# Optimization experiments

Measured on AMD Instinct MI355X. Metric: run time of the kernel, lower is better.

## Reference

```python
"""Hybrid autoregressive decoder layer.

Layer = x + 1/2 SwiGLU(RMSNorm x)                       (macaron first half-step)
      -> x + W_out[ sig(g_nsa) * Y_nsa + sig(g_ssm) * Y_ssm ]   (parallel gated token mixers)
      -> x + 1/2 SwiGLU(RMSNorm x)                       (macaron second half-step)
Y_nsa: native sparse attention (compressed / selected top-k / sliding window, per-head gates, QK-norm, NoPE).
Y_ssm: S5 complex-diagonal MIMO state space (ZOH, associative scan) + D skip, GELU, GLU to D_MODEL.
Inputs: x (BATCH, SEQ, D_MODEL) float32; all parameters stacked with a leading DEPTH axis.
Output: (BATCH, SEQ, D_MODEL).
"""
import math
import jax, jax.numpy as jnp
from jax import lax

D_MODEL = 1024
BATCH = 8
SEQ = 4096
DEPTH = 1

NSA_HEADS = 8
NSA_KV_GROUPS = 2
HEAD_DIM = 64
Q_PER_KV = NSA_HEADS // NSA_KV_GROUPS
NSA_WIDTH = NSA_HEADS * HEAD_DIM
KV_WIDTH = NSA_KV_GROUPS * HEAD_DIM
CMP_BLOCK = 32
CMP_STRIDE = 16
CMP_HIDDEN = 256
SLC_BLOCK = 64
SLC_TOPK = 16
SLC_QBLOCK = 64
WINDOW = 512
WIN_BLOCK = 128
FORCE_BONUS = 1000.0
SSM_GROUP = 16
SSM_GROUPS = 32
SSM_STATE = 64
SSM_WIDTH = SSM_GROUPS * SSM_GROUP
D_FF = 2816
RMS_EPS = 1e-6
IN_WIDTH = NSA_WIDTH + 6 * KV_WIDTH + 3 * NSA_HEADS + SSM_WIDTH + 2 * D_MODEL


def _rmsnorm(x, g):
    xf = x.astype(jnp.float32)
    return xf * lax.rsqrt(jnp.mean(xf * xf, axis=-1, keepdims=True) + RMS_EPS) * g.astype(jnp.float32)


def _swiglu(x, g, w_gate, w_up, w_down):
    h = _rmsnorm(x, g)
    return (jax.nn.silu(h @ w_gate) * (h @ w_up)) @ w_down


def _masked_softmax(s, mask):
    s = jnp.where(mask, s.astype(jnp.float32), -1e30)
    m = jnp.max(s, axis=-1, keepdims=True)
    e = jnp.where(mask, jnp.exp(s - m), 0.0)
    den = jnp.sum(e, axis=-1, keepdims=True)
    return e / jnp.where(den > 0, den, 1.0)


def _compress(kv, pos, w1, w2):
    b, s, g, d = kv.shape
    chunks = kv.reshape(b, s // CMP_STRIDE, CMP_STRIDE, g, d)
    blocks = jnp.concatenate([chunks[:, :-1], chunks[:, 1:]], axis=2) + pos[:, None, :]
    flat = blocks.transpose(0, 1, 3, 2, 4).reshape(b, s // CMP_STRIDE - 1, g, CMP_BLOCK * d)
    return jax.nn.gelu(flat @ w1) @ w2


def _selected_attention(q, k, v, sel, scale):
    b, s, g, r, d = q.shape
    n = sel.shape[-1]
    ns = s // SLC_BLOCK
    nq = s // SLC_QBLOCK
    kb = k.reshape(b, ns, SLC_BLOCK, g, d).transpose(0, 3, 1, 2, 4)
    vb = v.reshape(b, ns, SLC_BLOCK, g, d).transpose(0, 3, 1, 2, 4)
    qc = q.reshape(b, nq, SLC_QBLOCK, g, r, d).transpose(1, 0, 2, 3, 4, 5)
    ic = sel.reshape(b, g, nq, SLC_QBLOCK, n).transpose(2, 0, 1, 3, 4)
    tc = jnp.arange(s).reshape(nq, SLC_QBLOCK)
    bi = jnp.arange(b)[:, None, None, None]
    gi = jnp.arange(g)[None, :, None, None]
    offs = jnp.arange(SLC_BLOCK)

    def step(args):
        qb, ib, tb = args
        kg = kb[bi, gi, ib]
        vg = vb[bi, gi, ib]
        sc = jnp.einsum('bqgrd,bgqnkd->bgrqnk', qb, kg) * scale
        kpos = ib[..., None] * SLC_BLOCK + offs
        mask = (kpos <= tb[:, None, None])[:, :, None]
        p = _masked_softmax(sc.reshape(b, g, r, SLC_QBLOCK, n * SLC_BLOCK),
                            mask.reshape(b, g, 1, SLC_QBLOCK, n * SLC_BLOCK))
        return jnp.einsum('bgrqk,bgqkd->bqgrd', p,
                          vg.reshape(b, g, SLC_QBLOCK, n * SLC_BLOCK, d).astype(jnp.float32))

    o = lax.map(step, (qc, ic, tc))
    return o.transpose(1, 0, 2, 3, 4, 5).reshape(b, s, g, r, d)


def _window_attention(q, k, v, scale):
    b, s, g, r, d = q.shape
    nb = s // WIN_BLOCK
    nprev = WINDOW // WIN_BLOCK
    pad = ((0, 0), (WINDOW, 0), (0, 0), (0, 0))
    kp = jnp.pad(k, pad).reshape(b, nb + nprev, WIN_BLOCK, g, d)
    vp = jnp.pad(v, pad).reshape(b, nb + nprev, WIN_BLOCK, g, d)
    band_k = jnp.concatenate([kp[:, i:i + nb] for i in range(nprev + 1)], axis=2)
    band_v = jnp.concatenate([vp[:, i:i + nb] for i in range(nprev + 1)], axis=2)
    qw = q.reshape(b, nb, WIN_BLOCK, g, r, d)
    sc = jnp.einsum('bnqgrd,bnkgd->bgrnqk', qw, band_k) * scale
    blk = jnp.arange(nb)[:, None] * WIN_BLOCK
    qpos = blk + jnp.arange(WIN_BLOCK)[None, :]
    kpos = blk - WINDOW + jnp.arange((nprev + 1) * WIN_BLOCK)[None, :]
    diff = qpos[:, :, None] - kpos[:, None, :]
    mask = (diff >= 0) & (diff < WINDOW) & (kpos[:, None, :] >= 0)
    p = _masked_softmax(sc, mask)
    o = jnp.einsum('bgrnqk,bnkgd->bnqgrd', p, band_v.astype(jnp.float32))
    return o.reshape(b, s, g, r, d)


def _nsa(q, k_cmp, v_cmp, k_slc, v_slc, k_win, v_win, gate_logits, q_norm,
         k_norm_cmp, k_norm_slc, k_norm_win, cmp_pos_k, cmp_pos_v,
         cmp_k_w1, cmp_k_w2, cmp_v_w1, cmp_v_w2):
    b, s, g, r, d = q.shape
    scale = HEAD_DIM ** -0.5
    t = jnp.arange(s)
    q = _rmsnorm(q, q_norm)
    kc = _rmsnorm(_compress(k_cmp, cmp_pos_k, cmp_k_w1, cmp_k_w2), k_norm_cmp)
    vc = _compress(v_cmp, cmp_pos_v, cmp_v_w1, cmp_v_w2).astype(jnp.float32)
    nc = kc.shape[1]
    ci = jnp.arange(nc)
    sc = jnp.einsum('bsgrd,bcgd->bgrsc', q, kc) * scale
    cmp_mask = (ci * CMP_STRIDE + CMP_BLOCK - 1)[None, :] <= t[:, None]
    p_cmp = _masked_softmax(sc, cmp_mask)
    o_cmp = jnp.einsum('bgrsc,bcgd->bsgrd', p_cmp, vc)
    ns = s // SLC_BLOCK
    j = jnp.arange(ns)
    overlap = ((ci[:, None] * CMP_STRIDE < (j[None, :] + 1) * SLC_BLOCK) &
               (ci[:, None] * CMP_STRIDE + CMP_BLOCK > j[None, :] * SLC_BLOCK)).astype(jnp.float32)
    imp = jnp.einsum('bgrsc,cj->bgsj', p_cmp, overlap)
    qblk = t // SLC_BLOCK
    force = (j[None, :] == 0) | (j[None, :] == qblk[:, None]) | (j[None, :] == qblk[:, None] - 1)
    score = jnp.where(j[None, :] <= qblk[:, None], imp + FORCE_BONUS * force.astype(jnp.float32), -1e30)
    _, sel = lax.top_k(score, min(SLC_TOPK, ns))
    o_slc = _selected_attention(q, _rmsnorm(k_slc, k_norm_slc), v_slc, sel, scale)
    o_win = _window_attention(q, _rmsnorm(k_win, k_norm_win), v_win, scale)
    gates = jax.nn.sigmoid(gate_logits.astype(jnp.float32)).reshape(b, s, 3, g, r, 1)
    o = gates[:, :, 0] * o_cmp + gates[:, :, 1] * o_slc + gates[:, :, 2] * o_win
    return o.reshape(b, s, NSA_WIDTH)


def _complex_affine_combine(e1, e2):
    a1r, a1i, b1r, b1i = e1
    a2r, a2i, b2r, b2i = e2
    return (a2r * a1r - a2i * a1i,
            a2r * a1i + a2i * a1r,
            a2r * b1r - a2i * b1i + b2r,
            a2r * b1i + a2i * b1r + b2i)


def _s5_glu(u, lambda_re, lambda_im, log_step, b_re, b_im, c_re, c_im, d_skip, glu_w):
    b, s, _ = u.shape
    u = u.astype(jnp.float32).reshape(b, s, SSM_GROUPS, SSM_GROUP)
    lr = lambda_re.astype(jnp.float32)
    li = lambda_im.astype(jnp.float32)
    step = jnp.exp(log_step.astype(jnp.float32))[:, None]
    mag = jnp.exp(lr * step)
    ar = mag * jnp.cos(li * step)
    ai = mag * jnp.sin(li * step)
    den = lr * lr + li * li
    cr = ((ar - 1.0) * lr + ai * li) / den
    cim = (ai * lr - (ar - 1.0) * li) / den
    br = b_re.astype(jnp.float32)
    bim = b_im.astype(jnp.float32)
    bbr = cr[..., None] * br - cim[..., None] * bim
    bbi = cr[..., None] * bim + cim[..., None] * br
    ur = jnp.einsum('bsgc,gpc->bsgp', u, bbr)
    ui = jnp.einsum('bsgc,gpc->bsgp', u, bbi)
    a_r = jnp.broadcast_to(ar[None, None], (1, s, SSM_GROUPS, SSM_STATE))
    a_i = jnp.broadcast_to(ai[None, None], (1, s, SSM_GROUPS, SSM_STATE))
    _, _, xr, xi = lax.associative_scan(_complex_affine_combine, (a_r, a_i, ur, ui), axis=1)
    y = (jnp.einsum('bsgp,gcp->bsgc', xr, c_re.astype(jnp.float32))
         - jnp.einsum('bsgp,gcp->bsgc', xi, c_im.astype(jnp.float32))
         + d_skip.astype(jnp.float32) * u)
    hg = jax.nn.gelu(y.reshape(b, s, SSM_WIDTH)) @ glu_w
    val, gate = jnp.split(hg, 2, axis=-1)
    return val * jax.nn.sigmoid(gate)


def _mixing(x, mix_norm, w_in, q_norm, k_norm_cmp, k_norm_slc, k_norm_win, cmp_pos_k, cmp_pos_v,
            cmp_k_w1, cmp_k_w2, cmp_v_w1, cmp_v_w2, w_nsa_proj, ssm_lambda_re, ssm_lambda_im,
            ssm_log_step, ssm_b_re, ssm_b_im, ssm_c_re, ssm_c_im, ssm_d, ssm_glu_w, w_out):
    b, s, _ = x.shape
    h = _rmsnorm(x, mix_norm)
    proj = h @ w_in
    sizes = [NSA_WIDTH] + [KV_WIDTH] * 6 + [3 * NSA_HEADS, SSM_WIDTH, D_MODEL, D_MODEL]
    cuts = [sum(sizes[:i + 1]) for i in range(len(sizes) - 1)]
    q, kc, vc, ks, vs, kw, vw, nsa_gate, ssm_u, gate_nsa, gate_ssm = jnp.split(proj, cuts, axis=-1)
    kvr = lambda z: z.reshape(b, s, NSA_KV_GROUPS, HEAD_DIM)
    o_nsa = _nsa(q.reshape(b, s, NSA_KV_GROUPS, Q_PER_KV, HEAD_DIM), kvr(kc), kvr(vc), kvr(ks), kvr(vs),
                 kvr(kw), kvr(vw), nsa_gate, q_norm, k_norm_cmp, k_norm_slc, k_norm_win,
                 cmp_pos_k, cmp_pos_v, cmp_k_w1, cmp_k_w2, cmp_v_w1, cmp_v_w2)
    y_nsa = o_nsa @ w_nsa_proj
    y_ssm = _s5_glu(ssm_u, ssm_lambda_re, ssm_lambda_im, ssm_log_step, ssm_b_re, ssm_b_im,
                    ssm_c_re, ssm_c_im, ssm_d, ssm_glu_w)
    merged = jax.nn.sigmoid(gate_nsa) * y_nsa + jax.nn.sigmoid(gate_ssm) * y_ssm
    return merged @ w_out


def setup_inputs(seed: int = 0) -> dict:
    key = jax.random.key(seed)
    ks = jax.random.split(key, 32)
    L = DEPTH
    nrm = lambda k, shape, sc: jax.random.normal(k, shape, jnp.float32) * sc
    gain = lambda k, n: 1.0 + 0.01 * jax.random.normal(k, (L, n), jnp.float32)
    lam_n = jnp.arange(SSM_STATE, dtype=jnp.float32)
    return {
        'x': nrm(ks[0], (BATCH, SEQ, D_MODEL), 1.0),
        'ffn1_norm': gain(ks[1], D_MODEL),
        'ffn1_w_gate': nrm(ks[2], (L, D_MODEL, D_FF), D_MODEL ** -0.5),
        'ffn1_w_up': nrm(ks[3], (L, D_MODEL, D_FF), D_MODEL ** -0.5),
        'ffn1_w_down': nrm(ks[4], (L, D_FF, D_MODEL), D_FF ** -0.5),
        'mix_norm': gain(ks[5], D_MODEL),
        'w_in': nrm(ks[6], (L, D_MODEL, IN_WIDTH), D_MODEL ** -0.5),
        'q_norm': gain(ks[7], HEAD_DIM),
        'k_norm_cmp': gain(ks[8], HEAD_DIM),
        'k_norm_slc': gain(ks[9], HEAD_DIM),
        'k_norm_win': gain(ks[10], HEAD_DIM),
        'cmp_pos_k': nrm(ks[11], (L, CMP_BLOCK, HEAD_DIM), 0.1),
        'cmp_pos_v': nrm(ks[12], (L, CMP_BLOCK, HEAD_DIM), 0.1),
        'cmp_k_w1': nrm(ks[13], (L, CMP_BLOCK * HEAD_DIM, CMP_HIDDEN), (CMP_BLOCK * HEAD_DIM) ** -0.5),
        'cmp_k_w2': nrm(ks[14], (L, CMP_HIDDEN, HEAD_DIM), CMP_HIDDEN ** -0.5),
        'cmp_v_w1': nrm(ks[15], (L, CMP_BLOCK * HEAD_DIM, CMP_HIDDEN), (CMP_BLOCK * HEAD_DIM) ** -0.5),
        'cmp_v_w2': nrm(ks[16], (L, CMP_HIDDEN, HEAD_DIM), CMP_HIDDEN ** -0.5),
        'w_nsa_proj': nrm(ks[17], (L, NSA_WIDTH, D_MODEL), NSA_WIDTH ** -0.5),
        'ssm_lambda_re': -0.5 + nrm(ks[18], (L, SSM_GROUPS, SSM_STATE), 0.01),
        'ssm_lambda_im': math.pi * lam_n + nrm(ks[19], (L, SSM_GROUPS, SSM_STATE), 0.01),
        'ssm_log_step': jax.random.uniform(ks[20], (L, SSM_GROUPS), jnp.float32,
                                           minval=math.log(1e-3), maxval=math.log(1e-1)),
        'ssm_b_re': nrm(ks[21], (L, SSM_GROUPS, SSM_STATE, SSM_GROUP), (2 * SSM_GROUP) ** -0.5),
        'ssm_b_im': nrm(ks[22], (L, SSM_GROUPS, SSM_STATE, SSM_GROUP), (2 * SSM_GROUP) ** -0.5),
        'ssm_c_re': nrm(ks[23], (L, SSM_GROUPS, SSM_GROUP, SSM_STATE), (2 * SSM_STATE) ** -0.5),
        'ssm_c_im': nrm(ks[24], (L, SSM_GROUPS, SSM_GROUP, SSM_STATE), (2 * SSM_STATE) ** -0.5),
        'ssm_d': nrm(ks[25], (L, SSM_GROUPS, SSM_GROUP), 1.0),
        'ssm_glu_w': nrm(ks[26], (L, SSM_WIDTH, 2 * D_MODEL), SSM_WIDTH ** -0.5),
        'w_out': nrm(ks[27], (L, D_MODEL, D_MODEL), D_MODEL ** -0.5),
        'ffn2_norm': gain(ks[28], D_MODEL),
        'ffn2_w_gate': nrm(ks[29], (L, D_MODEL, D_FF), D_MODEL ** -0.5),
        'ffn2_w_up': nrm(ks[30], (L, D_MODEL, D_FF), D_MODEL ** -0.5),
        'ffn2_w_down': nrm(ks[31], (L, D_FF, D_MODEL), D_FF ** -0.5),
    }


def reference(x, ffn1_norm, ffn1_w_gate, ffn1_w_up, ffn1_w_down, mix_norm, w_in, q_norm,
              k_norm_cmp, k_norm_slc, k_norm_win, cmp_pos_k, cmp_pos_v, cmp_k_w1, cmp_k_w2,
              cmp_v_w1, cmp_v_w2, w_nsa_proj, ssm_lambda_re, ssm_lambda_im, ssm_log_step,
              ssm_b_re, ssm_b_im, ssm_c_re, ssm_c_im, ssm_d, ssm_glu_w, w_out,
              ffn2_norm, ffn2_w_gate, ffn2_w_up, ffn2_w_down):
    in_dtype = x.dtype
    h = x.astype(jnp.float32)
    for l in range(DEPTH):
        h = h + 0.5 * _swiglu(h, ffn1_norm[l], ffn1_w_gate[l], ffn1_w_up[l], ffn1_w_down[l])
        h = h + _mixing(h, mix_norm[l], w_in[l], q_norm[l], k_norm_cmp[l], k_norm_slc[l],
                        k_norm_win[l], cmp_pos_k[l], cmp_pos_v[l], cmp_k_w1[l], cmp_k_w2[l],
                        cmp_v_w1[l], cmp_v_w2[l], w_nsa_proj[l], ssm_lambda_re[l],
                        ssm_lambda_im[l], ssm_log_step[l], ssm_b_re[l], ssm_b_im[l],
                        ssm_c_re[l], ssm_c_im[l], ssm_d[l], ssm_glu_w[l], w_out[l])
        h = h + 0.5 * _swiglu(h, ffn2_norm[l], ffn2_w_gate[l], ffn2_w_up[l], ffn2_w_down[l])
    return h.astype(in_dtype)
```

## Files before the change

### kernel.hip

```cpp
#include <hip/hip_runtime.h>
#include <cstdint>
#include <cstdio>

typedef unsigned short bf16_t;
constexpr int BATCH = 8, SEQ = 4096, DM = 1024, T = BATCH * SEQ;
constexpr int FF = 2816, NH = 8, NG = 2, HD = 64;
constexpr int INW = 3864, NCMP = 255;
constexpr int SSM_G = 32, SSM_C = 16, SSM_P = 64;
constexpr float RMS_EPS = 1e-6f;
constexpr float C2 = 0.125f * 1.4426950408889634f;

__device__ __forceinline__ float bf2f(bf16_t v) { return __uint_as_float(((unsigned)v) << 16); }
__device__ __forceinline__ bf16_t f2bf(float f) { unsigned u = __float_as_uint(f); return (bf16_t)((u + 0x7fffu + ((u >> 16) & 1u)) >> 16); }
__device__ __forceinline__ unsigned pk2(float lo, float hi) { return (unsigned)f2bf(lo) | ((unsigned)f2bf(hi) << 16); }
__device__ __forceinline__ float sigmoidf_(float x) { return 1.f / (1.f + __expf(-x)); }
__device__ __forceinline__ float gelu_tanh(float x) { const float u = 0.7978845608028654f * (x + 0.044715f * x * x * x); return 0.5f * x * (1.f + tanhf(u)); }
__device__ __forceinline__ float fsigmoid(float x) { return __builtin_amdgcn_rcpf(1.f + __builtin_amdgcn_exp2f(-1.4426950408889634f * x)); }
__device__ __forceinline__ float fgelu_tanh(float x) { const float u = 0.7978845608028654f * (x + 0.044715f * x * x * x); return x * fsigmoid(2.f * u); }
__device__ __forceinline__ float wave_sum(float v) {
#pragma unroll
    for (int o = 1; o < 64; o <<= 1) v += __shfl_xor(v, o);
    return v;
}
__device__ __forceinline__ float wave_max(float v) {
#pragma unroll
    for (int o = 1; o < 64; o <<= 1) v = fmaxf(v, __shfl_xor(v, o));
    return v;
}

constexpr size_t MiB = 1u << 20;
constexpr size_t WS_CTL = 0, CTL_ZERO_BYTES = 32 * 1024;
constexpr size_t WS_W1GU = 1 * MiB;
constexpr size_t WS_W1D = 12 * MiB;
constexpr size_t WS_WIN = 18 * MiB;
constexpr size_t WS_WC1K = 26 * MiB;
constexpr size_t WS_WC1V = 27 * MiB;
constexpr size_t WS_MISC = 28 * MiB;
constexpr size_t WS_WNSA = 29 * MiB;
constexpr size_t WS_WGLU = 30 * MiB;
constexpr size_t WS_WOUT = 32 * MiB;
constexpr size_t WS_W2GU = 34 * MiB;
constexpr size_t WS_W2D = 45 * MiB;
constexpr size_t WS_W1S = 51 * MiB;
constexpr size_t WS_WTOEP = 60 * MiB;
constexpr size_t WS_KTAB = 132 * MiB;
constexpr size_t WS_SSQ = 134 * MiB;
constexpr size_t WS_G3 = 136 * MiB;
constexpr size_t WS_HID = 139 * MiB;
constexpr size_t WS_KCMP = 143 * MiB;
constexpr size_t WS_VCMP = 143 * MiB + 512 * 1024;
constexpr size_t WS_SSMP = 144 * MiB;
constexpr size_t WS_SST = 145 * MiB;
constexpr size_t WS_XN = 161 * MiB;
constexpr size_t WS_BIG = 225 * MiB;
constexpr size_t WS_ACT = WS_BIG;
constexpr size_t WS_SGN = WS_BIG;
constexpr size_t WS_SGS = WS_BIG + 64 * MiB;
constexpr size_t WS_Q = WS_BIG + 128 * MiB;
constexpr size_t WS_KS = WS_BIG + 160 * MiB;
constexpr size_t WS_VS = WS_BIG + 168 * MiB;
constexpr size_t WS_KW = WS_BIG + 176 * MiB;
constexpr size_t WS_VW = WS_BIG + 184 * MiB;
constexpr size_t WS_KCR = WS_BIG + 192 * MiB;
constexpr size_t WS_VCR = WS_BIG + 201 * MiB;
constexpr size_t WS_ACAT = WS_BIG + 210 * MiB;
constexpr size_t WS_OWIN = WS_BIG + 246 * MiB;
constexpr size_t WS_M1 = WS_BIG + 128 * MiB;
constexpr size_t WS_MERGED = WS_BIG + 192 * MiB;
constexpr size_t WS_ONSA = WS_XN;
constexpr size_t WS_GELUY = WS_XN + 32 * MiB;
constexpr size_t WS_END = 512 * MiB;
constexpr int ACAT_LD = 1152;

namespace pg8 {
#define PG8_LAS __attribute__((address_space(3)))
typedef short bf16x8 __attribute__((ext_vector_type(8)));
typedef float f32x4 __attribute__((ext_vector_type(4)));
typedef float f32x2 __attribute__((ext_vector_type(2)));
typedef unsigned u32x4 __attribute__((ext_vector_type(4)));
typedef unsigned u32x2 __attribute__((ext_vector_type(2)));
constexpr int BM = 256, BK = 64, HALF = 128, HTB = HALF * BK * 2  , STAGE_BYTES = 8 * HTB, NXCD = 8, WGM = 8;

__host__ __device__ __forceinline__ int lds_byte(int r, int c) { const int st = (r >> 4) * 2 + (c >> 5), rr = r & 15, cc = c & 31, ob = rr * 64 + cc * 2; return st * 1024 + (ob ^ (((ob >> 9) & 1) << 5)); }
__host__ __device__ __forceinline__ void stage_rc(int b, int& R, int& C) { const int st = b / 1024, sb = b % 1024, swz = sb ^ (((sb >> 9) & 1) << 5); R = (st >> 1) * 16 + swz / 64; C = (st & 1) * 32 + (swz % 64) / 2; }
__host__ __device__ __forceinline__ int perm32(int rho) { const int n = rho >> 4, i = rho & 15; return 8 * (i >> 2) + 4 * n + (i & 3); }

struct Unit { int pm, pn, pg; };
struct Gemm { const bf16_t* A; const bf16_t* Bt; int lda, ldb, K; size_t gsA, gsB; };

struct StaticOrder {
    int nM, nN, nwg, G, c;
    __host__ __device__ __forceinline__ void init(int M, int N, int G_, int c_) { nM = M / BM; nN = N / BM; nwg = nM * nN; G = G_; c = c_; }
    __host__ __device__ __forceinline__ bool next(int i, Unit& u) const {
        const long L = (long)i * G + c; if (L >= nwg) return false;
        int wgid = (int)L; { const int q = nwg / NXCD, r = nwg % NXCD, xcd = wgid % NXCD, off = wgid / NXCD; wgid = (xcd < r ? xcd * (q + 1) : r * (q + 1) + (xcd - r) * q) + off; }
        const int nig = WGM * nN, gid = wgid / nig, fm = gid * WGM, gsz = (nM - fm) < WGM ? (nM - fm) : WGM;
        u.pm = fm + ((wgid % nig) % gsz); u.pn = (wgid % nig) / gsz; u.pg = 0; return true;
    }
};
struct GroupOrder {
    int nM, nN, ng, G, c;
    __host__ __device__ __forceinline__ void init(int nM_, int nN_, int ng_, int G_, int c_) { nM = nM_; nN = nN_; ng = ng_; G = G_; c = c_; }
    __host__ __device__ __forceinline__ bool next(int i, Unit& u) const {
        if (c < 0) return false;
        const long L = (long)i * G + c; if (L >= (long)ng * nM * nN) return false;
        const int per = nM * nN, r = (int)(L % per); u.pg = (int)(L / per); u.pm = r % nM; u.pn = r / nM; return true;
    }
};

struct SplitOrder {
    StaticOrder S;
    __host__ __device__ __forceinline__ bool next(int i, Unit& u) const { Unit t; if (!S.next(i >> 1, t)) return false; u.pm = t.pm; u.pn = 2 * t.pn + (i & 1); u.pg = 0; return true; }
};
typedef __bf16 bf16x2_t __attribute__((ext_vector_type(2)));
__device__ __forceinline__ unsigned cvt_pk_bf16(float lo, float hi) { f32x2 v = {lo, hi}; bf16x2_t b = __builtin_convertvector(v, bf16x2_t); return __builtin_bit_cast(unsigned, b); }

template <class Epi, class Sched, bool ALIGN_EPI = false, bool SP2 = false>
__device__ __forceinline__ void gemm_phase(PG8_LAS unsigned char* lds, const Gemm g, const Sched& S, const Epi& E) {
    const int tid = threadIdx.x, wid = __builtin_amdgcn_readfirstlane(tid >> 6), lane = tid & 63, wr = wid >> 2, wc = wid & 3, fr = lane & 15, fq = lane >> 4;
    const int K = g.K, nt = K / BK;
    unsigned voffA[2], voffB[2];
#pragma unroll
    for (int i = 0; i < 2; ++i) { int R, C; stage_rc(tid * 16 + i * 8192, R, C); const int Rb = Epi::PERM ? ((R & ~31) + perm32(R & 31)) : R;
        voffA[i] = (unsigned)(R * g.lda + C) * 2u; voffB[i] = (unsigned)(Rb * g.ldb + C) * 2u; }
    const size_t kstep = (size_t)(BK * 2);
    const size_t hstepA = (size_t)HALF * g.lda * 2, hstepB = (size_t)HALF * g.ldb * 2;
    const size_t tstepA = 2 * hstepA, tstepB = 2 * hstepB;
    const unsigned ldsw = (unsigned)wid * 1024u;
    const int aoff = lds_byte(wr * 64 + fr, fq * 8), boff = lds_byte(wc * 32 + fr, fq * 8);
#define PG8_SA(b, h) (((b) * 2 + (h)) * HTB)
#define PG8_SB(b, h) ((4 + (b) * 2 + (h)) * HTB)
#define PG8_STAGE(bufoff, gbase, voff) do { _Pragma("unroll") for (int _i = 0; _i < 2; ++_i) \
        __builtin_amdgcn_global_load_lds((const unsigned*)((const char*)(gbase) + (voff)[_i]), (PG8_LAS unsigned*)(lds + (bufoff) + ldsw + _i * 8192), 16, 0, 0); } while (0)
#define PG8_LDA(dst, b, h) do { _Pragma("unroll") for (int m = 0; m < 4; ++m) _Pragma("unroll") for (int k = 0; k < 2; ++k) dst[m][k] = *(const PG8_LAS bf16x8*)(lds + PG8_SA(b, h) + aoff + m * 2048 + k * 1024); } while (0)
#define PG8_LDB(dst, b, h) do { _Pragma("unroll") for (int n = 0; n < 2; ++n) _Pragma("unroll") for (int k = 0; k < 2; ++k) dst[n][k] = *(const PG8_LAS bf16x8*)(lds + PG8_SB(b, h) + boff + n * 2048 + k * 1024); } while (0)
#define PG8_MMA(ai, bj, At, Bt) do { __builtin_amdgcn_s_setprio(1); _Pragma("unroll") for (int m = 0; m < 4; ++m) _Pragma("unroll") for (int n = 0; n < 2; ++n) _Pragma("unroll") for (int k = 0; k < 2; ++k) \
        acc[ai][bj][m][n] = __builtin_amdgcn_mfma_f32_16x16x32_bf16(Bt[n][k], At[m][k], acc[ai][bj][m][n], 0, 0, 0); __builtin_amdgcn_s_setprio(0); } while (0)
#define PG8_WAIT_V(n) asm volatile("s_waitcnt vmcnt(" #n ")" ::: "memory")
#define PG8_WAIT_L(n) asm volatile("s_waitcnt lgkmcnt(" #n ")" ::: "memory")
#define PG8_BAR __builtin_amdgcn_s_barrier()
#define PG8_SCHED __builtin_amdgcn_sched_barrier(0)
    Unit cur, nxt; int ui = 0;
    if (!S.next(0, cur)) return;
    f32x4 acc[2][2][4][2];
    if constexpr (Epi::HAS_INIT) E.init(acc, cur, wr, wc, fr, fq);
    else {
#pragma unroll
    for (int a = 0; a < 2; ++a)
#pragma unroll
        for (int b = 0; b < 2; ++b)
#pragma unroll
            for (int m = 0; m < 4; ++m)
#pragma unroll
                for (int n = 0; n < 2; ++n) acc[a][b][m][n] = (f32x4){0.f, 0.f, 0.f, 0.f};
    }
    bf16x8 At[4][2], B0[2][2], B1[2][2];
    const char* cA = (const char*)g.A + (size_t)cur.pg * g.gsA + (size_t)cur.pm * tstepA; const char* cB = (const char*)g.Bt + (size_t)cur.pg * g.gsB + (size_t)cur.pn * tstepB;
    if constexpr (SP2) {
        PG8_STAGE(PG8_SB(0, 0), cB, voffB); PG8_STAGE(PG8_SB(0, 1), cB + hstepB, voffB); PG8_STAGE(PG8_SA(0, 0), cA, voffA); PG8_STAGE(PG8_SA(0, 1), cA + hstepA, voffA);
        if (wr == 1) PG8_BAR;
        PG8_WAIT_V(2); PG8_BAR;
        PG8_STAGE(PG8_SB(1, 0), cB + kstep, voffB); PG8_STAGE(PG8_SA(1, 0), cA + kstep, voffA); PG8_STAGE(PG8_SB(1, 1), cB + hstepB + kstep, voffB);
        PG8_WAIT_V(6); PG8_BAR;
    } else {
        PG8_STAGE(PG8_SB(0, 0), cB, voffB); PG8_STAGE(PG8_SA(0, 0), cA, voffA); PG8_STAGE(PG8_SB(0, 1), cB + hstepB, voffB); PG8_STAGE(PG8_SA(0, 1), cA + hstepA, voffA);
        if (wr == 1) PG8_BAR;
        PG8_WAIT_V(4); PG8_BAR;
        PG8_STAGE(PG8_SB(1, 0), cB + kstep, voffB); PG8_STAGE(PG8_SA(1, 0), cA + kstep, voffA); PG8_STAGE(PG8_SB(1, 1), cB + hstepB + kstep, voffB);
        PG8_WAIT_V(6); PG8_BAR;
    }
    for (;;) {
        const bool has_next = S.next(ui + 1, nxt);
        const char* nA = has_next ? (const char*)g.A + (size_t)nxt.pg * g.gsA + (size_t)nxt.pm * tstepA : cA; const char* nB = has_next ? (const char*)g.Bt + (size_t)nxt.pg * g.gsB + (size_t)nxt.pn * tstepB : cB;
        for (int t = 0; t < nt; t += 2) {
            const bool last = (t == nt - 2);
            const char* a1 = cA + (size_t)(t + 1) * kstep;
            const char* a2 = last ? nA : cA + (size_t)(t + 2) * kstep; const char* b2 = last ? nB : cB + (size_t)(t + 2) * kstep;
            const char* a3 = a2 + kstep; const char* b3 = b2 + kstep;
            if constexpr (SP2) {
            PG8_LDB(B0, 0, 0); PG8_LDB(B1, 0, 1); PG8_SCHED; PG8_LDA(At, 0, 0); PG8_STAGE(PG8_SA(1, 1), a1 + hstepA, voffA);
            PG8_WAIT_V(8); PG8_WAIT_L(0); PG8_BAR; PG8_MMA(0, 0, At, B0); PG8_MMA(0, 1, At, B1); PG8_BAR; PG8_SCHED;
            PG8_LDA(At, 0, 1); PG8_STAGE(PG8_SB(0, 0), b2, voffB); PG8_STAGE(PG8_SB(0, 1), b2 + hstepB, voffB); PG8_STAGE(PG8_SA(0, 0), a2, voffA);
            PG8_WAIT_V(8); PG8_WAIT_L(0); PG8_BAR; PG8_MMA(1, 0, At, B0); PG8_MMA(1, 1, At, B1); PG8_BAR; PG8_SCHED;
            PG8_LDB(B0, 1, 0); PG8_LDB(B1, 1, 1); PG8_SCHED; PG8_LDA(At, 1, 0); PG8_STAGE(PG8_SA(0, 1), a2 + hstepA, voffA);
            PG8_WAIT_V(8); PG8_WAIT_L(0); PG8_BAR; PG8_MMA(0, 0, At, B0); PG8_MMA(0, 1, At, B1); PG8_BAR; PG8_SCHED;
            PG8_LDA(At, 1, 1); PG8_STAGE(PG8_SB(1, 0), b3, voffB); PG8_STAGE(PG8_SB(1, 1), b3 + hstepB, voffB); PG8_STAGE(PG8_SA(1, 0), a3, voffA);
            PG8_WAIT_V(8); PG8_WAIT_L(0); PG8_BAR; PG8_MMA(1, 0, At, B0); PG8_MMA(1, 1, At, B1); PG8_BAR; PG8_SCHED;
            } else {
            PG8_LDB(B0, 0, 0); PG8_SCHED; PG8_LDA(At, 0, 0); PG8_STAGE(PG8_SA(1, 1), a1 + hstepA, voffA);
            PG8_WAIT_L(8); PG8_BAR; PG8_WAIT_L(0); PG8_MMA(0, 0, At, B0); PG8_BAR; PG8_SCHED;
            PG8_LDB(B1, 0, 1); PG8_STAGE(PG8_SB(0, 0), b2, voffB);
            PG8_BAR; PG8_WAIT_L(0); PG8_MMA(0, 1, At, B1); PG8_BAR;
            PG8_LDA(At, 0, 1); PG8_STAGE(PG8_SA(0, 0), a2, voffA);
            PG8_BAR; PG8_WAIT_L(0); PG8_MMA(1, 0, At, B0); PG8_BAR; PG8_SCHED;
            PG8_STAGE(PG8_SB(0, 1), b2 + hstepB, voffB);
            PG8_WAIT_V(6); PG8_BAR; PG8_MMA(1, 1, At, B1); PG8_BAR;
            PG8_LDB(B0, 1, 0); PG8_SCHED; PG8_LDA(At, 1, 0); PG8_STAGE(PG8_SA(0, 1), a2 + hstepA, voffA);
            PG8_WAIT_L(8); PG8_BAR; PG8_WAIT_L(0); PG8_MMA(0, 0, At, B0); PG8_BAR; PG8_SCHED;
            PG8_LDB(B1, 1, 1); PG8_STAGE(PG8_SB(1, 0), b3, voffB);
            PG8_BAR; PG8_WAIT_L(0); PG8_MMA(0, 1, At, B1); PG8_BAR;
            PG8_LDA(At, 1, 1); PG8_STAGE(PG8_SA(1, 0), a3, voffA);
            PG8_BAR; PG8_WAIT_L(0); PG8_MMA(1, 0, At, B0); PG8_BAR; PG8_SCHED;
            PG8_STAGE(PG8_SB(1, 1), b3 + hstepB, voffB);
            PG8_WAIT_V(6); PG8_BAR; PG8_MMA(1, 1, At, B1); PG8_BAR;
            }
        }
        if constexpr (ALIGN_EPI) { if (wr == 0) PG8_BAR; }
        if constexpr (!Epi::AFTER_DRAIN) { E(acc, cur, wr, wc, fr, fq); }
        if (!has_next) break;
        if constexpr (Epi::HAS_INIT) E.init(acc, nxt, wr, wc, fr, fq);
        else {
#pragma unroll
        for (int a = 0; a < 2; ++a)
#pragma unroll
            for (int b = 0; b < 2; ++b)
#pragma unroll
                for (int m = 0; m < 4; ++m)
#pragma unroll
                    for (int n = 0; n < 2; ++n) acc[a][b][m][n] = (f32x4){0.f, 0.f, 0.f, 0.f};
        }
        cur = nxt; cA = nA; cB = nB; ++ui;
        if constexpr (ALIGN_EPI) { if (wr == 1) PG8_BAR; }
    }
    PG8_WAIT_V(0);
    if constexpr (!ALIGN_EPI) { if (wr == 0) PG8_BAR; }
    PG8_BAR;
    if constexpr (Epi::AFTER_DRAIN) { E.fused(acc, cur, wr, wc, fr, fq, lds, wid, lane); }
#undef PG8_SA
#undef PG8_SB
#undef PG8_STAGE
#undef PG8_LDA
#undef PG8_LDB
#undef PG8_MMA
#undef PG8_WAIT_V
#undef PG8_WAIT_L
#undef PG8_BAR
#undef PG8_SCHED
}
}
#define PG8_SP2 true
#define PG8_ALIGN true

namespace epi {
using pg8::f32x4; using pg8::u32x4; using pg8::u32x2; using pg8::Unit; using pg8::cvt_pk_bf16;
constexpr int HALF = 128, BM = 256;

__device__ __forceinline__ float rstd_row(const float* ssq, int row, int fq) {
    const f32x4 p = *(const f32x4*)(ssq + (size_t)row * 16 + 4 * fq);
    float s = (p[0] + p[1]) + (p[2] + p[3]);
    s += __shfl_xor(s, 16); s += __shfl_xor(s, 32);
    return rsqrtf(s * (1.f / DM) + RMS_EPS);
}
__device__ __forceinline__ void rstd8(const float* ssq, int row0, int fq, float (&rs)[8]) {
    f32x4 p[8];
#pragma unroll
    for (int i = 0; i < 8; ++i) p[i] = *(const f32x4*)(ssq + (size_t)(row0 + (i >> 2) * HALF + (i & 3) * 16) * 16 + 4 * fq);
#pragma unroll
    for (int i = 0; i < 8; ++i) { float s = (p[i][0] + p[i][1]) + (p[i][2] + p[i][3]); s += __shfl_xor(s, 16); s += __shfl_xor(s, 32); rs[i] = rsqrtf(s * (1.f / DM) + RMS_EPS); }
}
__device__ __forceinline__ void rstd8_cached(const float* ssq, int pm, int& cached_pm, PG8_LAS float* tab, int row0, int wr, int wc, int fr, int fq, float (&rs)[8]) {
    PG8_LAS f32x4* mine = (PG8_LAS f32x4*)(tab + (((wr * 4 + wc) * 64 + fq * 16 + fr) * 8));
    if (pm != cached_pm) { rstd8(ssq, row0, fq, rs); mine[0] = (f32x4){rs[0], rs[1], rs[2], rs[3]}; mine[1] = (f32x4){rs[4], rs[5], rs[6], rs[7]}; cached_pm = pm; }
    else { const f32x4 a = mine[0], b = mine[1]; rs[0] = a[0]; rs[1] = a[1]; rs[2] = a[2]; rs[3] = a[3]; rs[4] = b[0]; rs[5] = b[1]; rs[6] = b[2]; rs[7] = b[3]; }
}
__device__ __forceinline__ u32x4 pack8(const f32x4& a, const f32x4& b) { u32x4 w; w.x = cvt_pk_bf16(a[0], a[1]); w.y = cvt_pk_bf16(a[2], a[3]); w.z = cvt_pk_bf16(b[0], b[1]); w.w = cvt_pk_bf16(b[2], b[3]); return w; }

struct EpiSwiGLU {
    static constexpr bool PERM = true, AFTER_DRAIN = false, HAS_INIT = false;
    bf16_t* act; const float* ssq; PG8_LAS float* rs_tab; mutable int cached_pm;
    __device__ __forceinline__ void operator()(const f32x4 (&acc)[2][2][4][2], const Unit& u, int wr, int wc, int fr, int fq) const {
        const int row0 = u.pm * BM + wr * 64 + fr, col0 = u.pn * HALF + wc * 32 + 8 * fq;
        float rs8[8]; rstd8_cached(ssq, u.pm, cached_pm, rs_tab, row0, wr, wc, fr, fq, rs8);
#pragma unroll
        for (int ai = 0; ai < 2; ++ai)
#pragma unroll
            for (int m = 0; m < 4; ++m) { const int row = row0 + ai * HALF + m * 16; const float rs = rs8[ai * 4 + m];
                f32x4 o[2];
#pragma unroll
                for (int n = 0; n < 2; ++n)
#pragma unroll
                    for (int j = 0; j < 4; ++j) { const float gv = acc[ai][0][m][n][j] * rs, uv = acc[ai][1][m][n][j] * rs; o[n][j] = gv * fsigmoid(gv) * uv; }
                *(u32x4*)(act + (size_t)row * FF + col0) = pack8(o[0], o[1]); }
    }
};

__device__ __forceinline__ void unpack8(const u32x4& w, f32x4& a, f32x4& b) {
    a[0] = __uint_as_float(w.x << 16); a[1] = __uint_as_float(w.x & 0xffff0000u); a[2] = __uint_as_float(w.y << 16); a[3] = __uint_as_float(w.y & 0xffff0000u);
    b[0] = __uint_as_float(w.z << 16); b[1] = __uint_as_float(w.z & 0xffff0000u); b[2] = __uint_as_float(w.w << 16); b[3] = __uint_as_float(w.w & 0xffff0000u);
}
template <bool IN_BF16, bool OUT_F32>
struct EpiResid {
    static constexpr bool PERM = true, AFTER_DRAIN = false, HAS_INIT = true;
    const float* xin; const bf16_t* xb_in; float* out; float alpha; bf16_t* xb_out; float* ssq;
    __device__ __forceinline__ void init(f32x4 (&acc)[2][2][4][2], const Unit& u, int wr, int wc, int fr, int fq) const {
        const int row0 = u.pm * BM + wr * 64 + fr, col0 = u.pn * BM + wc * 32 + 8 * fq; const float ia = 1.f / alpha;
        if constexpr (IN_BF16) {
            u32x4 t[2][4][2];
#pragma unroll
            for (int ai = 0; ai < 2; ++ai)
#pragma unroll
                for (int m = 0; m < 4; ++m)
#pragma unroll
                    for (int bj = 0; bj < 2; ++bj) t[ai][m][bj] = *(const u32x4*)(xb_in + (size_t)(row0 + ai * HALF + m * 16) * DM + col0 + bj * HALF);
#pragma unroll
            for (int ai = 0; ai < 2; ++ai)
#pragma unroll
                for (int m = 0; m < 4; ++m)
#pragma unroll
                    for (int bj = 0; bj < 2; ++bj) { f32x4 a, b; unpack8(t[ai][m][bj], a, b); acc[ai][bj][m][0] = a * ia; acc[ai][bj][m][1] = b * ia; }
        } else {
#pragma unroll
            for (int ai = 0; ai < 2; ++ai)
#pragma unroll
                for (int m = 0; m < 4; ++m)
#pragma unroll
                    for (int bj = 0; bj < 2; ++bj) { const size_t ix = (size_t)(row0 + ai * HALF + m * 16) * DM + col0 + bj * HALF;
                        acc[ai][bj][m][0] = *(const f32x4*)(xin + ix); acc[ai][bj][m][1] = *(const f32x4*)(xin + ix + 4); }
#pragma unroll
            for (int ai = 0; ai < 2; ++ai)
#pragma unroll
                for (int m = 0; m < 4; ++m)
#pragma unroll
                    for (int bj = 0; bj < 2; ++bj) { acc[ai][bj][m][0] *= ia; acc[ai][bj][m][1] *= ia; }
        }
    }
    __device__ __forceinline__ void operator()(const f32x4 (&acc)[2][2][4][2], const Unit& u, int wr, int wc, int fr, int fq) const {
        const int row0 = u.pm * BM + wr * 64 + fr, col0 = u.pn * BM + wc * 32 + 8 * fq;
#pragma unroll
        for (int ai = 0; ai < 2; ++ai)
#pragma unroll
            for (int m = 0; m < 4; ++m) { const int row = row0 + ai * HALF + m * 16; float ss = 0.f;
#pragma unroll
                for (int bj = 0; bj < 2; ++bj) { const size_t ix = (size_t)row * DM + col0 + bj * HALF;
                    const f32x4 o0 = acc[ai][bj][m][0] * alpha, o1 = acc[ai][bj][m][1] * alpha;
                    if constexpr (OUT_F32) { *(f32x4*)(out + ix) = o0; *(f32x4*)(out + ix + 4) = o1; }
                    else { *(u32x4*)(xb_out + ix) = pack8(o0, o1);
                        ss += (o0[0] * o0[0] + o0[1] * o0[1]) + (o0[2] * o0[2] + o0[3] * o0[3]) + (o1[0] * o1[0] + o1[1] * o1[1]) + (o1[2] * o1[2] + o1[3] * o1[3]); } }
                if constexpr (!OUT_F32) { ss += __shfl_xor(ss, 16); ss += __shfl_xor(ss, 32); if (fq == 0) ssq[(size_t)row * 16 + u.pn * 4 + wc] = ss; } }
    }
};

__device__ __forceinline__ void unpack8u(const u32x2& w, f32x4& a, f32x4& b) {
    const float k = 1.f / 255.f;
    a[0] = (float)(w.x & 255u) * k; a[1] = (float)((w.x >> 8) & 255u) * k; a[2] = (float)((w.x >> 16) & 255u) * k; a[3] = (float)(w.x >> 24) * k;
    b[0] = (float)(w.y & 255u) * k; b[1] = (float)((w.y >> 8) & 255u) * k; b[2] = (float)((w.y >> 16) & 255u) * k; b[3] = (float)(w.y >> 24) * k;
}
struct EpiWin {
    static constexpr bool PERM = true, AFTER_DRAIN = false, HAS_INIT = false;
    const float* ssq; bf16_t *q, *ks, *vs, *kw, *vw, *kcr, *vcr, *acat, *sgn, *sgs; float* g3; const float *q_norm, *k_norm_slc, *k_norm_win; PG8_LAS float* rs_tab; mutable int cached_pm;
    __device__ __forceinline__ void operator()(const f32x4 (&acc)[2][2][4][2], const Unit& u, int wr, int wc, int fr, int fq) const {
        const int row0 = u.pm * BM + wr * 64 + fr, pn = u.pn;
        float rs8[8]; rstd8_cached(ssq, u.pm, cached_pm, rs_tab, row0, wr, wc, fr, fq, rs8);
        if (pn < 5) {
            const int slot = 4 * pn + wc;
            bf16_t* base; int nh, idx; const float* gain = nullptr; float scale = 1.f;
            if (slot < 8) { base = q; nh = NH; idx = slot; gain = q_norm; scale = C2; }
            else if (slot < 10) { base = kcr; nh = NG; idx = slot - 8; }
            else if (slot < 12) { base = vcr; nh = NG; idx = slot - 10; }
            else if (slot < 14) { base = ks; nh = NG; idx = slot - 12; gain = k_norm_slc; }
            else if (slot < 16) { base = vs; nh = NG; idx = slot - 14; }
            else if (slot < 18) { base = kw; nh = NG; idx = slot - 16; gain = k_norm_win; }
            else { base = vw; nh = NG; idx = slot - 18; }
            f32x4 gv[2][2];
#pragma unroll
            for (int bj = 0; bj < 2; ++bj)
#pragma unroll
                for (int n = 0; n < 2; ++n) gv[bj][n] = gain ? *(const f32x4*)(gain + 32 * bj + 8 * fq + 4 * n) * scale : (f32x4){1.f, 1.f, 1.f, 1.f};
#pragma unroll
            for (int ai = 0; ai < 2; ++ai)
#pragma unroll
                for (int m = 0; m < 4; ++m) { const int row = row0 + ai * HALF + m * 16; const float rs = rs8[ai * 4 + m]; const int b = row / SEQ, s = row % SEQ;
                    f32x4 v[2][2]; float ss = 0.f;
#pragma unroll
                    for (int bj = 0; bj < 2; ++bj)
#pragma unroll
                        for (int n = 0; n < 2; ++n) { v[bj][n] = acc[ai][bj][m][n] * rs; ss += (v[bj][n][0] * v[bj][n][0] + v[bj][n][1] * v[bj][n][1]) + (v[bj][n][2] * v[bj][n][2] + v[bj][n][3] * v[bj][n][3]); }
                    float rn = 1.f;
                    if (gain) { ss += __shfl_xor(ss, 16); ss += __shfl_xor(ss, 32); rn = rsqrtf(ss * (1.f / 64.f) + RMS_EPS); }
                    bf16_t* dst = base + (((size_t)b * nh + idx) * SEQ + s) * 64 + 8 * fq;
#pragma unroll
                    for (int bj = 0; bj < 2; ++bj) *(u32x4*)(dst + 32 * bj) = pack8(v[bj][0] * gv[bj][0] * rn, v[bj][1] * gv[bj][1] * rn); }
        } else if (pn < 7) {
#pragma unroll
            for (int ai = 0; ai < 2; ++ai)
#pragma unroll
                for (int m = 0; m < 4; ++m) { const int row = row0 + ai * HALF + m * 16; const float rs = rs8[ai * 4 + m]; const int b = row / SEQ, s = row % SEQ;
#pragma unroll
                    for (int bj = 0; bj < 2; ++bj) { const int ch0 = 256 * (pn - 5) + 128 * bj + 32 * wc + 8 * fq, g = ch0 >> 4, ci0 = ch0 & 15;
                        *(u32x4*)(acat + ((size_t)g * 512 + b * 64 + (s >> 6)) * ACAT_LD + (s & 63) * 16 + ci0) = pack8(acc[ai][bj][m][0] * rs, acc[ai][bj][m][1] * rs); } }
        } else if (pn < 15) {
            unsigned char* dstb = (unsigned char*)(pn < 11 ? sgn : sgs) + 256 * (pn - (pn < 11 ? 7 : 11)) + 32 * wc + 8 * fq;
#pragma unroll
            for (int ai = 0; ai < 2; ++ai)
#pragma unroll
                for (int m = 0; m < 4; ++m) { const int row = row0 + ai * HALF + m * 16; const float rs = rs8[ai * 4 + m];
#pragma unroll
                    for (int bj = 0; bj < 2; ++bj) { f32x4 a, b2;
#pragma unroll
                        for (int j = 0; j < 4; ++j) { a[j] = fsigmoid(acc[ai][bj][m][0][j] * rs) * 255.f + 0.5f; b2[j] = fsigmoid(acc[ai][bj][m][1][j] * rs) * 255.f + 0.5f; }
                        u32x2 w; w.x = (unsigned)a[0] | ((unsigned)a[1] << 8) | ((unsigned)a[2] << 16) | ((unsigned)a[3] << 24); w.y = (unsigned)b2[0] | ((unsigned)b2[1] << 8) | ((unsigned)b2[2] << 16) | ((unsigned)b2[3] << 24);
                        *(u32x2*)(dstb + (size_t)row * DM + 128 * bj) = w; } }
        } else {
#pragma unroll
            for (int ai = 0; ai < 2; ++ai)
#pragma unroll
                for (int m = 0; m < 4; ++m) { const int row = row0 + ai * HALF + m * 16; const float rs = rs8[ai * 4 + m];
                    if (wc == 0 && fq < 3) {
#pragma unroll
                        for (int n = 0; n < 2; ++n) { f32x4 a;
#pragma unroll
                            for (int j = 0; j < 4; ++j) a[j] = fsigmoid(acc[ai][0][m][n][j] * rs);
                            *(f32x4*)(g3 + (size_t)row * 24 + 8 * fq + 4 * n) = a; } } }
        }
    }
};
struct EpiNsa {
    static constexpr bool PERM = true, AFTER_DRAIN = false, HAS_INIT = false;
    const bf16_t* sgn; bf16_t* m1;
    __device__ __forceinline__ void operator()(const f32x4 (&acc)[2][2][4][2], const Unit& u, int wr, int wc, int fr, int fq) const {
        const int row0 = u.pm * BM + wr * 64 + fr, col0 = u.pn * BM + wc * 32 + 8 * fq;
#pragma unroll
        for (int ai = 0; ai < 2; ++ai) {
            u32x2 g[4][2];
#pragma unroll
            for (int m = 0; m < 4; ++m)
#pragma unroll
                for (int bj = 0; bj < 2; ++bj) g[m][bj] = *(const u32x2*)((const unsigned char*)sgn + (size_t)(row0 + ai * HALF + m * 16) * DM + col0 + bj * HALF);
#pragma unroll
            for (int m = 0; m < 4; ++m)
#pragma unroll
                for (int bj = 0; bj < 2; ++bj) { const size_t ix = (size_t)(row0 + ai * HALF + m * 16) * DM + col0 + bj * HALF; f32x4 ga, gb; unpack8u(g[m][bj], ga, gb);
                    *(u32x4*)(m1 + ix) = pack8(ga * acc[ai][bj][m][0], gb * acc[ai][bj][m][1]); }
        }
    }
};
struct EpiGlu {
    static constexpr bool PERM = true, AFTER_DRAIN = false, HAS_INIT = false;
    const bf16_t* sgs; const bf16_t* m1; bf16_t* merged;
    __device__ __forceinline__ void operator()(const f32x4 (&acc)[2][2][4][2], const Unit& u, int wr, int wc, int fr, int fq) const {
        const int row0 = u.pm * BM + wr * 64 + fr, col0 = u.pn * HALF + wc * 32 + 8 * fq;
#pragma unroll
        for (int ai = 0; ai < 2; ++ai) {
            u32x2 gs[4]; u32x4 mm[4];
#pragma unroll
            for (int m = 0; m < 4; ++m) { const size_t ix = (size_t)(row0 + ai * HALF + m * 16) * DM + col0; gs[m] = *(const u32x2*)((const unsigned char*)sgs + ix); mm[m] = *(const u32x4*)(m1 + ix); }
#pragma unroll
            for (int m = 0; m < 4; ++m) { const size_t ix = (size_t)(row0 + ai * HALF + m * 16) * DM + col0;
                f32x4 ga, gb, ma, mb; unpack8u(gs[m], ga, gb); unpack8(mm[m], ma, mb);
                f32x4 oa, ob;
#pragma unroll
                for (int j = 0; j < 4; ++j) { oa[j] = ma[j] + ga[j] * acc[ai][0][m][0][j] * fsigmoid(acc[ai][1][m][0][j]); ob[j] = mb[j] + gb[j] * acc[ai][0][m][1][j] * fsigmoid(acc[ai][1][m][1][j]); }
                *(u32x4*)(merged + ix) = pack8(oa, ob); }
        }
    }
};
struct EpiCmp1 {
    static constexpr bool PERM = true, AFTER_DRAIN = false, HAS_INIT = false;
    bf16_t* hid; const float* biasp;
    __device__ __forceinline__ void operator()(const f32x4 (&acc)[2][2][4][2], const Unit& u, int wr, int wc, int fr, int fq) const {
        const int row0 = u.pm * BM + wr * 64 + fr, col0 = wc * 32 + 8 * fq;
        f32x4 bv[2][2];
#pragma unroll
        for (int bj = 0; bj < 2; ++bj)
#pragma unroll
            for (int n = 0; n < 2; ++n) { f32x4 s = {0.f, 0.f, 0.f, 0.f};
#pragma unroll
                for (int k = 0; k < 8; ++k) s += *(const f32x4*)(biasp + ((size_t)u.pg * 8 + k) * 256 + col0 + bj * HALF + 4 * n);
                bv[bj][n] = s; }
#pragma unroll
        for (int ai = 0; ai < 2; ++ai)
#pragma unroll
            for (int m = 0; m < 4; ++m) { const int row = row0 + ai * HALF + m * 16;
#pragma unroll
                for (int bj = 0; bj < 2; ++bj) { f32x4 a, b2;
#pragma unroll
                    for (int j = 0; j < 4; ++j) { a[j] = fgelu_tanh(acc[ai][bj][m][0][j] + bv[bj][0][j]); b2[j] = fgelu_tanh(acc[ai][bj][m][1][j] + bv[bj][1][j]); }
                    *(u32x4*)(hid + ((size_t)u.pg * 4096 + row) * 256 + col0 + bj * HALF) = pack8(a, b2); } }
    }
};
struct EpiSst {
    static constexpr bool PERM = false, AFTER_DRAIN = false, HAS_INIT = false;
    float* S;
    __device__ __forceinline__ void operator()(const f32x4 (&acc)[2][2][4][2], const Unit& u, int wr, int wc, int fr, int fq) const {
        const int row0 = u.pm * BM + wr * 64 + fr, col0 = wc * 32 + 4 * fq;
#pragma unroll
        for (int ai = 0; ai < 2; ++ai)
#pragma unroll
            for (int m = 0; m < 4; ++m) { float* rp = S + ((size_t)u.pg * 512 + row0 + ai * HALF + m * 16) * 128 + col0;
#pragma unroll
                for (int n = 0; n < 2; ++n) *(f32x4*)(rp + 16 * n) = acc[ai][0][m][n]; }
    }
};
struct EpiSsmOut {
    static constexpr bool PERM = true, AFTER_DRAIN = false, HAS_INIT = false;
    const bf16_t* acat; const float* dskip; bf16_t* geluy;
    __device__ __forceinline__ void operator()(const f32x4 (&acc)[2][2][4][2], const Unit& u, int wr, int wc, int fr, int fq) const {
        const int g = u.pg, row0 = u.pm * BM + wr * 64 + fr;
        f32x4 dv[2];
#pragma unroll
        for (int bj = 0; bj < 2; ++bj) { }
        const int co0 = 8 * (fq & 1);
        dv[0] = *(const f32x4*)(dskip + g * 16 + co0); dv[1] = *(const f32x4*)(dskip + g * 16 + co0 + 4);
#pragma unroll
        for (int ai = 0; ai < 2; ++ai) {
            u32x4 uu[4][2];
#pragma unroll
            for (int m = 0; m < 4; ++m)
#pragma unroll
                for (int bj = 0; bj < 2; ++bj) uu[m][bj] = *(const u32x4*)(acat + ((size_t)g * 512 + row0 + ai * HALF + m * 16) * ACAT_LD + u.pn * BM + bj * HALF + wc * 32 + 8 * fq);
#pragma unroll
            for (int m = 0; m < 4; ++m) { const int rr = row0 + ai * HALF + m * 16, b = rr >> 6, c = rr & 63;
#pragma unroll
                for (int bj = 0; bj < 2; ++bj) { const int col = u.pn * BM + bj * HALF + wc * 32 + 8 * fq, i = col >> 4;
                    f32x4 ua, ub; unpack8(uu[m][bj], ua, ub);
                    f32x4 ya = acc[ai][bj][m][0] + dv[0] * ua, yb = acc[ai][bj][m][1] + dv[1] * ub;
#pragma unroll
                    for (int j = 0; j < 4; ++j) { ya[j] = fgelu_tanh(ya[j]); yb[j] = fgelu_tanh(yb[j]); }
                    *(u32x4*)(geluy + ((size_t)b * SEQ + 64 * c + i) * 512 + 16 * g + co0) = pack8(ya, yb); } }
        }
    }
};
}

constexpr int NWAVES = 8;
constexpr int RING_OFF = 0, RING_BYTES = 131072;
constexpr int LDS_BYTES = 163840;
constexpr int LDSCTL_OFF = LDS_BYTES - 512, MISC_OFF = LDSCTL_OFF + 320;
constexpr int CW_TMO = 0, CW_CODE = 1, CW_TOEP = 64, CW_BAR = 4096;

#define GAS __attribute__((address_space(1)))
#define LAS __attribute__((address_space(3)))
typedef unsigned v4u __attribute__((ext_vector_type(4)));
typedef float f32x4 __attribute__((ext_vector_type(4)));
typedef GAS unsigned gu32;
#define RLX_AGENT __ATOMIC_RELAXED, __HIP_MEMORY_SCOPE_AGENT
#define LDS_WAIT() asm volatile("s_waitcnt lgkmcnt(0)" ::: "memory")
#define VM_WAIT() asm volatile("s_waitcnt vmcnt(0)" ::: "memory")

#define XB_TMO      128
#define XB_XCNT(j)  (256  + 64 * (j))
#define XB_XSUB(j)  (1280 + 64 * (j))
#define XB_XGEN(j)  (2304 + 64 * (j))
#define XB_TOP      3328
#define XB_TOPGEN   3392
#define XCD_BAR_WORDS 3456
#define XB_SPIN_CAP (1u << 18)
__device__ __forceinline__ unsigned xb_ld(unsigned* p)              { return __hip_atomic_load(p, __ATOMIC_RELAXED, __HIP_MEMORY_SCOPE_AGENT); }
__device__ __forceinline__ unsigned xb_add(unsigned* p, unsigned v) { return __hip_atomic_fetch_add(p, v, __ATOMIC_RELAXED, __HIP_MEMORY_SCOPE_AGENT); }
__device__ __forceinline__ unsigned xb_xcc_id() { return (unsigned)__builtin_amdgcn_s_getreg((3 << 11) | 20) & 0xFu; }
#define XB_SPIN(cond, bar) do { unsigned _sp = 0; while (cond) { __builtin_amdgcn_s_sleep(1); \
    if ((++_sp & 255u) == 0u) { if (xb_ld(&(bar)[XB_TMO])) break; if (_sp > XB_SPIN_CAP) { atomicAdd(&(bar)[XB_TMO], 1u); break; } } } } while (0)
struct XcdBarrier { unsigned* bar; unsigned x; volatile LAS unsigned* st; };
__device__ __forceinline__ XcdBarrier xcd_barrier_post(unsigned* bar, volatile LAS unsigned* st) {
    XcdBarrier b; b.bar = bar; b.x = xb_xcc_id(); b.st = st;
    if (threadIdx.x == 0) (void)xb_add(&bar[XB_XCNT(b.x)], 1u);
    return b;
}
__device__ __forceinline__ void xcd_barrier_complete(unsigned* bar, unsigned x, unsigned& nloc, unsigned& nx) {
    const unsigned G = gridDim.x * gridDim.y * gridDim.z;
    unsigned sum, cnt, mine, sp = 0u;
    for (;;) {
        sum = 0u; cnt = 0u; mine = 0u;
#pragma unroll
        for (unsigned j = 0; j < 16; ++j) { const unsigned c = xb_ld(&bar[XB_XCNT(j)]); sum += c; cnt += (c > 0u) ? 1u : 0u; mine = (j == x) ? c : mine; }
        if (sum == G) break;
        __builtin_amdgcn_s_sleep(1);
        if ((++sp & 255u) == 0u) { if (xb_ld(&bar[XB_TMO])) break; if (sp > XB_SPIN_CAP) { atomicAdd(&bar[XB_TMO], 1u); break; } }
    }
    nloc = mine > 0u ? mine : 1u; nx = cnt > 0u ? cnt : 1u;
}
__device__ __forceinline__ void xcd_barrier(const XcdBarrier& b) {
    asm volatile("s_waitcnt vmcnt(0)" ::: "memory");
    __syncthreads();
    if (threadIdx.x == 0) {
        unsigned* bar = b.bar;
        __builtin_amdgcn_s_waitcnt(0);
        unsigned nloc = b.st[0], nx = b.st[1];
        if (nloc == 0u) { xcd_barrier_complete(bar, b.x, nloc, nx); b.st[0] = nloc; b.st[1] = nx; }
        const unsigned old = xb_add(&bar[XB_XSUB(b.x)], 1u);
        const unsigned gen = old / nloc;
        if (old + 1u == (gen + 1u) * nloc) {
            __builtin_amdgcn_fence(__ATOMIC_RELEASE, "agent");
            asm volatile("s_waitcnt vmcnt(0)" ::: "memory");
            const unsigned og = xb_add(&bar[XB_TOP], 1u);
            const unsigned tg = og / nx;
            if (og + 1u == (tg + 1u) * nx) xb_add(&bar[XB_TOPGEN], 1u);
            else XB_SPIN(xb_ld(&bar[XB_TOPGEN]) == tg, bar);
            __builtin_amdgcn_fence(__ATOMIC_ACQUIRE, "agent");
            xb_add(&bar[XB_XGEN(b.x)], 1u);
            asm volatile("s_waitcnt vmcnt(0)" ::: "memory");
        } else {
            XB_SPIN(xb_ld(&bar[XB_XGEN(b.x)]) == gen, bar);
            __builtin_amdgcn_fence(__ATOMIC_ACQUIRE, "agent");
            asm volatile("s_waitcnt vmcnt(0)" ::: "memory");
        }
    }
    __syncthreads();
}

struct Args { const float* in[32]; float* out; unsigned char* ws; int ph_lo, ph_hi, fused, pad; };
struct Frame {
    LAS unsigned char* lds; volatile LAS unsigned* MISC; gu32* ctl;
    int tid, lane, wave, vcu, G;
};
enum Phase { PH_PRO = 0, PH_F1GU, PH_F1D, PH_WIN, PH_MIDA, PH_MIDB, PH_NSA, PH_GLU, PH_WOUT, PH_F2GU, PH_F2D, NPH };

template <class MAP>
__device__ __forceinline__ void transpose_item(const float* W, int ldw, bf16_t* WT, int ldt, int k0, int n0, const MAP& srccol, LAS float* scr, int lane, const float* rowscale = nullptr) {
    const int n4 = (lane & 7) * 4, sc = srccol(n0 + n4), kr = lane >> 3;
    f32x4 v[8];
#pragma unroll
    for (int i = 0; i < 8; ++i) v[i] = sc >= 0 ? *(const f32x4*)(W + (size_t)(k0 + kr + 8 * i) * ldw + sc) : (f32x4){0.f, 0.f, 0.f, 0.f};
    if (rowscale) {
#pragma unroll
        for (int i = 0; i < 8; ++i) v[i] = v[i] * rowscale[k0 + kr + 8 * i];
    }
#pragma unroll
    for (int i = 0; i < 8; ++i) { LAS float* d = scr + (kr + 8 * i) * 33 + n4; d[0] = v[i][0]; d[1] = v[i][1]; d[2] = v[i][2]; d[3] = v[i][3]; }
    LDS_WAIT(); asm volatile("" ::: "memory");
    const int c = lane & 7;
#pragma unroll
    for (int j = 0; j < 4; ++j) { const int n = (lane >> 3) + 8 * j; const LAS float* s = scr + (8 * c) * 33 + n;
        v4u o; o.x = pk2(s[0 * 33], s[1 * 33]); o.y = pk2(s[2 * 33], s[3 * 33]); o.z = pk2(s[4 * 33], s[5 * 33]); o.w = pk2(s[6 * 33], s[7 * 33]);
        *(GAS v4u*)(WT + (size_t)(n0 + n) * ldt + k0 + 8 * c) = o; }
    LDS_WAIT(); asm volatile("" ::: "memory");
}
__device__ __forceinline__ void prep_row2(const float* x0, const float* x1, const float* g, bf16_t* o0, bf16_t* o1, float* q0, float* q1, int lane) {
    const GAS f32x4* xa = (const GAS f32x4*)x0 + lane; const GAS f32x4* xb = (const GAS f32x4*)x1 + lane; (void)g;
    f32x4 va[4], vb[4];
#pragma unroll
    for (int j = 0; j < 4; ++j) { va[j] = xa[64 * j]; vb[j] = xb[64 * j]; }
    GAS unsigned long long* oa = (GAS unsigned long long*)o0 + lane; GAS unsigned long long* ob = (GAS unsigned long long*)o1 + lane;
    float sa = 0.f, sb = 0.f;
#pragma unroll
    for (int j = 0; j < 4; ++j) { const f32x4 a = va[j], b = vb[j];
        sa += (a.x * a.x + a.y * a.y) + (a.z * a.z + a.w * a.w); sb += (b.x * b.x + b.y * b.y) + (b.z * b.z + b.w * b.w);
        oa[64 * j] = (unsigned long long)pk2(a.x, a.y) | ((unsigned long long)pk2(a.z, a.w) << 32);
        ob[64 * j] = (unsigned long long)pk2(b.x, b.y) | ((unsigned long long)pk2(b.z, b.w) << 32); }
    sa = wave_sum(sa); sb = wave_sum(sb);
    if (lane < 16) { q0[lane] = (lane == 0) ? sa : 0.f; q1[lane] = (lane == 0) ? sb : 0.f; }
}
__device__ __forceinline__ void prep_row(const float* xrow, const float* g, bf16_t* orow, float* ssqrow, int lane) {
    const GAS f32x4* xr = (const GAS f32x4*)xrow + lane; const GAS f32x4* gr = (const GAS f32x4*)g + lane;
    GAS unsigned long long* o8 = (GAS unsigned long long*)orow + lane;
    float s = 0.f;
#pragma unroll
    for (int j = 0; j < 4; ++j) { const f32x4 v = xr[64 * j], gg = gr[64 * j]; s += (v.x * v.x + v.y * v.y) + (v.z * v.z + v.w * v.w);
        o8[64 * j] = (unsigned long long)pk2(v.x * gg.x, v.y * gg.y) | ((unsigned long long)pk2(v.z * gg.z, v.w * gg.w) << 32); }
    s = wave_sum(s);
    if (lane < 16) ssqrow[lane] = (lane == 0) ? s : 0.f;
}

struct Cplx { double r, i; };
__device__ __forceinline__ Cplx cmul(Cplx a, Cplx b) { return Cplx{a.r * b.r - a.i * b.i, a.r * b.i + a.i * b.r}; }
__device__ __forceinline__ Cplx apow(double lr, double li, double step, double e) { const double m = exp(lr * step * e), ang = li * step * e; return Cplx{m * cos(ang), m * sin(ang)}; }

__device__ __forceinline__ void ssm_weights_task(const Args& a, int g, int i, int lane, LAS float* scr) {
    unsigned char* ws = a.ws;
    const int p = lane;
    const double lr = a.in[18][g * 64 + p], li = a.in[19][g * 64 + p], step = exp((double)a.in[20][g]);
    const Cplx a1 = apow(lr, li, step, 1.0);
    const double den = lr * lr + li * li;
    const Cplx coef{((a1.r - 1.0) * lr + a1.i * li) / den, (a1.i * lr - (a1.r - 1.0) * li) / den};
    const Cplx ab = apow(lr, li, step, (double)(63 - i)), ac = apow(lr, li, step, (double)i), ad = apow(lr, li, step, (double)(i + 1));
    float zr[16], zi[16];
    bf16_t* w1s = (bf16_t*)(ws + WS_W1S) + ((size_t)g * 128) * 1024;
    {
        unsigned pr[8], pi[8];
#pragma unroll
        for (int c = 0; c < 16; ++c) { const Cplx bb = cmul(coef, Cplx{(double)a.in[21][(g * 64 + p) * 16 + c], (double)a.in[22][(g * 64 + p) * 16 + c]});
            const Cplx zb = cmul(ab, bb), zc = cmul(ac, bb); zr[c] = (float)zc.r; zi[c] = (float)zc.i;
            const unsigned br = f2bf((float)zb.r), bi = f2bf((float)zb.i);
            if (c & 1) { pr[c >> 1] |= br << 16; pi[c >> 1] |= bi << 16; } else { pr[c >> 1] = br; pi[c >> 1] = bi; } }
        v4u* dr = (v4u*)(w1s + (size_t)p * 1024 + i * 16); v4u* di = (v4u*)(w1s + (size_t)(64 + p) * 1024 + i * 16);
        dr[0] = (v4u){pr[0], pr[1], pr[2], pr[3]}; dr[1] = (v4u){pr[4], pr[5], pr[6], pr[7]};
        di[0] = (v4u){pi[0], pi[1], pi[2], pi[3]}; di[1] = (v4u){pi[4], pi[5], pi[6], pi[7]};
    }
#pragma unroll
    for (int c = 0; c < 16; ++c) { scr[p * 16 + c] = zr[c]; scr[1024 + p * 16 + c] = zi[c]; }
    LDS_WAIT(); asm volatile("" ::: "memory");
    {
        const int co = lane >> 2, c4 = (lane & 3) * 4;
        f32x4 acc = {0.f, 0.f, 0.f, 0.f};
        for (int pp = 0; pp < 64; ++pp) { const float cr = a.in[23][(g * 16 + co) * 64 + pp], cm = a.in[24][(g * 16 + co) * 64 + pp];
            const f32x4 r4 = *(const LAS f32x4*)(scr + pp * 16 + c4), i4 = *(const LAS f32x4*)(scr + 1024 + pp * 16 + c4);
            acc += r4 * cr - i4 * cm; }
        *(f32x4*)((float*)(ws + WS_KTAB) + (((size_t)g * 64 + i) * 16 + co) * 16 + c4) = acc;
    }
    LDS_WAIT(); asm volatile("" ::: "memory");
    bf16_t* wt = (bf16_t*)(ws + WS_WTOEP) + ((size_t)g * 1024 + i * 16) * ACAT_LD + 1024;
#pragma unroll 4
    for (int co = 0; co < 16; ++co) { const Cplx z = cmul(Cplx{(double)a.in[23][(g * 16 + co) * 64 + p], (double)a.in[24][(g * 16 + co) * 64 + p]}, ad);
        wt[(size_t)co * ACAT_LD + p] = f2bf((float)z.r); wt[(size_t)co * ACAT_LD + 64 + p] = f2bf((float)(-z.i)); }
}
__device__ __forceinline__ void toep_row(unsigned char* ws, int row, int lane) {
    const int g = row >> 10, i = (row >> 4) & 63, co = row & 15, ip = lane;
    bf16_t* dst = (bf16_t*)(ws + WS_WTOEP) + (size_t)row * ACAT_LD + ip * 16;
    v4u o0 = {0u, 0u, 0u, 0u}, o1 = {0u, 0u, 0u, 0u};
    if (ip <= i) { const f32x4* k = (const f32x4*)((const float*)(ws + WS_KTAB) + (((size_t)g * 64 + (i - ip)) * 16 + co) * 16);
        const f32x4 k0 = k[0], k1 = k[1], k2 = k[2], k3 = k[3];
        o0 = (v4u){pk2(k0[0], k0[1]), pk2(k0[2], k0[3]), pk2(k1[0], k1[1]), pk2(k1[2], k1[3])};
        o1 = (v4u){pk2(k2[0], k2[1]), pk2(k2[2], k2[3]), pk2(k3[0], k3[1]), pk2(k3[2], k3[3])}; }
    ((v4u*)dst)[0] = o0; ((v4u*)dst)[1] = o1;
}
__device__ __forceinline__ void ssm_carry_scan(const Args& a, int g, int pm, int tid) {
    if (tid >= 256) return;
    unsigned char* ws = a.ws;
    const int bl = tid >> 6, p = tid & 63, b = 4 * pm + bl;
    const double lr = a.in[18][g * 64 + p], li = a.in[19][g * 64 + p], step = exp((double)a.in[20][g]);
    const Cplx a64 = apow(lr, li, step, 64.0); const float ar = (float)a64.r, ai = (float)a64.i;
    const float* S = (const float*)(ws + WS_SST) + ((size_t)g * 512 + b * 64) * 128;
    bf16_t* X = (bf16_t*)(ws + WS_ACAT) + ((size_t)g * 512 + b * 64) * ACAT_LD + 1024;
    float xr = 0.f, xi = 0.f;
#pragma unroll 8
    for (int c = 0; c < 64; ++c) {
        X[(size_t)c * ACAT_LD + p] = f2bf(xr); X[(size_t)c * ACAT_LD + 64 + p] = f2bf(xi);
        const float sr = S[c * 128 + p], si = S[c * 128 + 64 + p];
        const float nr = ar * xr - ai * xi + sr, ni = ar * xi + ai * xr + si; xr = nr; xi = ni;
    }
}
namespace nsa {
typedef short bf16x8 __attribute__((ext_vector_type(8)));
typedef short s16x4 __attribute__((ext_vector_type(4)));
typedef float f32x16 __attribute__((ext_vector_type(16)));
typedef unsigned u32x4 __attribute__((ext_vector_type(4)));
typedef LAS const char* lds_cptr;
constexpr int SLOTB = 8192;
constexpr int L_K = 0, L_V = 2 * SLOTB, L_WSF = 4 * SLOTB, L_IMP = L_WSF + 8 * 256, L_SEL = L_IMP + 64 * 65 * 4, L_UNI = L_SEL + 64 * 8, L_TL = L_UNI + 64, L_OACC = L_TL + 512, L_QF = L_OACC + 8 * 8192, L_GT = L_QF + 8 * 4096, L_DUMP = L_GT + 8 * 3 * 64 * 4, L_END = L_DUMP + 1024;
static_assert(L_END <= LDSCTL_OFF && L_QF % 16 == 0, "attention LDS map");
__device__ __forceinline__ int crow(int r, int hi) { return (r & 3) + 8 * (r >> 2) + 4 * hi; }
#define NSA_MFMA(a, b, c) __builtin_amdgcn_mfma_f32_32x32x16_bf16(a, b, c, 0, 0, 0)
enum { M_NONE = 0, M_CAUSAL = 1, M_WINLO = 2, M_CMP = 3, M_SEL = 4, M_SELCAUSAL = 5 };

struct Ctx {
    LAS unsigned char* lds; int wid, lane, r32, hi, th, hh;
};
__device__ __forceinline__ void glds16(const void* gsrc, unsigned lds_dst) { unsigned keep;
    asm volatile("s_mov_b32 %0, m0\n\ts_mov_b32 m0, %2\n\ts_nop 0\n\tglobal_load_lds_dwordx4 %1, off\n\ts_mov_b32 m0, %0" : "=&s"(keep) : "v"(gsrc), "s"(lds_dst) : "memory"); }
__device__ __forceinline__ unsigned lds_addr(const Ctx& c, int off) { return (unsigned)__builtin_amdgcn_readfirstlane((int)(unsigned)(uintptr_t)c.lds + off); }
__device__ __forceinline__ int koff(int i) { return i < 2 ? L_K + i * SLOTB : L_IMP; }
__device__ __forceinline__ int voff(int i) { return i < 2 ? L_V + i * SLOTB : L_IMP + SLOTB; }
__device__ __forceinline__ void dma_kv(const Ctx& c, const bf16_t* Kt, const bf16_t* Vt, int s) {
    const int krow_ = c.wid * 8 + (c.lane >> 3);
    const bf16_t* ks = Kt + krow_ * 64 + ((c.lane & 7) ^ ((krow_ >> 1) & 7)) * 8;
    const bf16_t* vs = Vt + (16 * (c.wid & 3) + (c.lane >> 2)) * 64 + (c.wid >> 2) * 32 + (c.lane & 3) * 8;
    glds16(ks, lds_addr(c, koff(s) + c.wid * 1024));
    glds16(vs, lds_addr(c, voff(s) + c.wid * 1024));
}
__device__ __forceinline__ void dma_v(const Ctx& c, const bf16_t* Vt, int s) {
    const bf16_t* vs = Vt + (16 * (c.wid & 3) + (c.lane >> 2)) * 64 + (c.wid >> 2) * 32 + (c.lane & 3) * 8;
    glds16(vs, lds_addr(c, voff(s) + c.wid * 1024));
}
__device__ __forceinline__ void dma_k(const Ctx& c, const bf16_t* Kt, int s) {
    const int krow_ = c.wid * 8 + (c.lane >> 3);
    const bf16_t* ks = Kt + krow_ * 64 + ((c.lane & 7) ^ ((krow_ >> 1) & 7)) * 8;
    glds16(ks, lds_addr(c, koff(s) + c.wid * 1024));
}
__device__ __forceinline__ void prefetch_tile(const Ctx& c, const bf16_t* t) { glds16(t + c.wid * 512 + c.lane * 8, lds_addr(c, L_DUMP)); }
#define NSA_WAITBAR2() asm volatile("s_waitcnt vmcnt(2) lgkmcnt(0)\n\ts_barrier" ::: "memory")
#define NSA_WAITBAR() asm volatile("s_waitcnt vmcnt(0) lgkmcnt(0)\n\ts_barrier" ::: "memory")

__device__ __forceinline__ int kfrag_off(const Ctx& c, int d0) { return c.r32 * 128 + (((2 * d0 + c.hi) ^ ((c.r32 >> 1) & 7)) << 4); }
__device__ __forceinline__ void qkt(f32x16& p0, f32x16& p1, const Ctx& c, int s, const bf16x8 (&qr)[4]) {
    const lds_cptr kb = (lds_cptr)(c.lds + koff(s));
    p0 = f32x16{}; p1 = f32x16{};
#pragma unroll
    for (int d0 = 0; d0 < 4; ++d0) {
        const int ko = kfrag_off(c, d0);
        const bf16x8 b0 = *(const LAS bf16x8*)(kb + ko), b1 = *(const LAS bf16x8*)(kb + ko + 4096);
        p0 = NSA_MFMA(b0, qr[d0], p0); p1 = NSA_MFMA(b1, qr[d0], p1);
    }
}
__device__ __forceinline__ s16x4 vtr(lds_cptr p) { typedef short v4i16_t __attribute__((ext_vector_type(4))); return __builtin_bit_cast(s16x4, __builtin_amdgcn_ds_read_tr16_b64_v4i16((LAS v4i16_t*)p)); }
__device__ __forceinline__ void pv(f32x16 (&o)[2], const Ctx& c, int s, const bf16x8 (&pa)[4]) {
    const lds_cptr vp = (lds_cptr)(c.lds + voff(s)) + ((c.lane >> 4) & 1) * 32 + (c.lane & 3) * 8 + (4 * c.hi + ((c.lane & 15) >> 2)) * 64;
#pragma unroll
    for (int d0 = 0; d0 < 2; ++d0) {
        s16x4 lo[4], hh[4];
#pragma unroll
        for (int ks = 0; ks < 4; ++ks) { lo[ks] = vtr(vp + d0 * 4096 + ks * 1024); hh[ks] = vtr(vp + d0 * 4096 + ks * 1024 + 512); }
        __builtin_amdgcn_sched_barrier(0);
#pragma unroll
        for (int ks = 0; ks < 4; ++ks) { const bf16x8 vf = {lo[ks][0], lo[ks][1], lo[ks][2], lo[ks][3], hh[ks][0], hh[ks][1], hh[ks][2], hh[ks][3]}; o[d0] = NSA_MFMA(pa[ks], vf, o[d0]); }
        __builtin_amdgcn_sched_barrier(0);
    }
}
__device__ __forceinline__ float rowmax32(const f32x16& p0, const f32x16& p1) {
    float a = fmaxf(p0[0], p1[0]);
#pragma unroll
    for (int r = 1; r < 16; ++r) a = fmaxf(a, fmaxf(p0[r], p1[r]));
    return fmaxf(a, __shfl_xor(a, 32));
}
__device__ __forceinline__ unsigned cvtpk(float lo, float hi) { return pg8::cvt_pk_bf16(lo, hi); }
__device__ __forceinline__ void pack_p(bf16x8 (&pa)[4], const f32x16& p0, const f32x16& p1) {
    pa[0] = __builtin_bit_cast(bf16x8, (u32x4){cvtpk(p0[0], p0[1]), cvtpk(p0[2], p0[3]), cvtpk(p0[4], p0[5]), cvtpk(p0[6], p0[7])});
    pa[1] = __builtin_bit_cast(bf16x8, (u32x4){cvtpk(p0[8], p0[9]), cvtpk(p0[10], p0[11]), cvtpk(p0[12], p0[13]), cvtpk(p0[14], p0[15])});
    pa[2] = __builtin_bit_cast(bf16x8, (u32x4){cvtpk(p1[0], p1[1]), cvtpk(p1[2], p1[3]), cvtpk(p1[4], p1[5]), cvtpk(p1[6], p1[7])});
    pa[3] = __builtin_bit_cast(bf16x8, (u32x4){cvtpk(p1[8], p1[9]), cvtpk(p1[10], p1[11]), cvtpk(p1[12], p1[13]), cvtpk(p1[14], p1[15])});
}
template <int MODE>
__device__ __forceinline__ void apply_mask(f32x16& p0, f32x16& p1, int hi, int ql, int lim, bool rowsel) {
    if (MODE == M_NONE) return;
    const float NEG = -INFINITY;
    const int qh = ql - 4 * hi, lh = lim - 4 * hi;
#pragma unroll
    for (int r = 0; r < 16; ++r) {
        const int kc = (r & 3) + 8 * (r >> 2);
        bool v0 = true, v1 = true;
        if (MODE == M_CAUSAL || MODE == M_SELCAUSAL) { v0 = kc <= qh; v1 = kc + 32 <= qh; }
        if (MODE == M_WINLO) { v0 = kc > qh; v1 = kc + 32 > qh; }
        if (MODE == M_CMP) { v0 = kc <= lh; v1 = kc + 32 <= lh; }
        if (MODE == M_SEL || MODE == M_SELCAUSAL) { v0 = v0 && rowsel; v1 = v1 && rowsel; }
        if (!v0) p0[r] = NEG; if (!v1) p1[r] = NEG;
    }
}
struct Sm { float m, l; };
__device__ __forceinline__ float rowmax32_3(const f32x16& p0, const f32x16& p1) {
    float a = __builtin_fmaxf(__builtin_fmaxf(p0[0], p0[1]), p1[0]), b = __builtin_fmaxf(__builtin_fmaxf(p0[2], p0[3]), p1[1]);
    a = __builtin_fmaxf(__builtin_fmaxf(a, p1[2]), p1[3]);
#pragma unroll
    for (int r = 4; r < 16; r += 4) { a = __builtin_fmaxf(__builtin_fmaxf(a, p0[r]), p0[r + 1]); b = __builtin_fmaxf(__builtin_fmaxf(b, p0[r + 2]), p0[r + 3]);
        a = __builtin_fmaxf(__builtin_fmaxf(a, p1[r]), p1[r + 1]); b = __builtin_fmaxf(__builtin_fmaxf(b, p1[r + 2]), p1[r + 3]); }
    a = __builtin_fmaxf(a, b);
    return __builtin_fmaxf(a, __shfl_xor(a, 32));
}
constexpr float RESCALE_THR = 8.0f;
#define SGB(mask, n) __builtin_amdgcn_sched_group_barrier(mask, n, 0)
__device__ __forceinline__ void rescale_rows(Sm& st, f32x16 (&o)[2], f32x16& p0, f32x16& p1, const Ctx& c, float rm, bool first) {
    const float dl = first ? (rm > -INFINITY ? rm : 0.f) : __builtin_fmaxf(rm, 0.f), f = __builtin_amdgcn_exp2f(-dl);
    st.m += dl; st.l *= f;
#pragma unroll
    for (int r = 0; r < 16; ++r) { p0[r] -= dl; p1[r] -= dl; }
    LAS float* wsf = (LAS float*)(c.lds + L_WSF) + c.wid * 64;
    if (c.hi == 0) wsf[c.r32] = f;
    const LAS float* wsh = wsf + 4 * c.hi;
#pragma unroll
    for (int r = 0; r < 16; ++r) { const float fr_ = wsh[(r & 3) + 8 * (r >> 2)]; o[0][r] *= fr_; o[1][r] *= fr_; }
}
template <int DBG = 0>
__device__ __forceinline__ void exp_sum_pack(Sm& st, f32x16& p0, f32x16& p1, bf16x8 (&pa)[4]) {
    float sum = 0.f;
#pragma unroll
    for (int r = 0; r < 16; ++r) { if (!(DBG & 1)) { p0[r] = __builtin_amdgcn_exp2f(p0[r]); p1[r] = __builtin_amdgcn_exp2f(p1[r]); } sum += p0[r] + p1[r]; }
    st.l += sum;
    pack_p(pa, p0, p1);
}
__device__ __forceinline__ void read_kf(bf16x8 (&kf)[8], const Ctx& c, int ks) {
    const lds_cptr kb = (lds_cptr)(c.lds + koff(ks));
#pragma unroll
    for (int d0 = 0; d0 < 4; ++d0) { const int ko = kfrag_off(c, d0); kf[2 * d0] = *(const LAS bf16x8*)(kb + ko); kf[2 * d0 + 1] = *(const LAS bf16x8*)(kb + ko + 4096); }
}
__device__ __forceinline__ void read_vf(s16x4 (&vf)[16], const Ctx& c, int vs) {
    const lds_cptr vp = (lds_cptr)(c.lds + voff(vs)) + ((c.lane >> 4) & 1) * 32 + (c.lane & 3) * 8 + (4 * c.hi + ((c.lane & 15) >> 2)) * 64;
#pragma unroll
    for (int i = 0; i < 8; ++i) { vf[2 * i] = vtr(vp + (i >> 2) * 4096 + (i & 3) * 1024); vf[2 * i + 1] = vtr(vp + (i >> 2) * 4096 + (i & 3) * 1024 + 512); }
}
template <int DBG = 0>
__device__ __forceinline__ void block_b(f32x16& n0, f32x16& n1, const Ctx& c, const bf16x8 (&kf)[8], const bf16x8 (&qr)[4], s16x4 (&vf)[16], int vs, float cinit, Sm& st, f32x16& p0, f32x16& p1, bf16x8 (&pa)[4]) {
    read_vf(vf, c, vs);
    f32x16 cv;
#pragma unroll
    for (int r = 0; r < 16; ++r) cv[r] = cinit;
#pragma unroll
    for (int d0 = 0; d0 < 4; ++d0) { n0 = NSA_MFMA(kf[2 * d0], qr[d0], d0 == 0 ? cv : n0); n1 = NSA_MFMA(kf[2 * d0 + 1], qr[d0], d0 == 0 ? cv : n1); }
    exp_sum_pack<DBG>(st, p0, p1, pa);
}
template <bool HASN, int DBG = 0, bool NORESC = false>
__device__ __forceinline__ float block_c(f32x16 (&o)[2], const Ctx& c, const s16x4 (&vf)[16], const bf16x8 (&pa)[4], const f32x16& n0, const f32x16& n1, bf16x8 (&kf)[8], int ks2) {
    if (HASN) { if (ks2 >= 0) read_kf(kf, c, ks2); }
    float rm = -INFINITY;
#pragma unroll
    for (int i = 0; i < 8; ++i) { const bf16x8 v8 = {vf[2 * i][0], vf[2 * i][1], vf[2 * i][2], vf[2 * i][3], vf[2 * i + 1][0], vf[2 * i + 1][1], vf[2 * i + 1][2], vf[2 * i + 1][3]}; o[i >> 2] = NSA_MFMA(pa[i & 3], v8, o[i >> 2]); }
    if (HASN && !NORESC) rm = rowmax32_3(n0, n1);
    return rm;
}
#undef SGB
__device__ __forceinline__ void qk_first(f32x16& p0, f32x16& p1, const Ctx& c, int s, float cinit, int mode, int ql) {
    const lds_cptr kb = (lds_cptr)(c.lds + koff(s));
    const lds_cptr qb_ = (lds_cptr)(c.lds + L_QF + c.wid * 4096) + c.hi * 512 + c.r32 * 16;
    bf16x8 qr[4];
#pragma unroll
    for (int d0 = 0; d0 < 4; ++d0) qr[d0] = *(const LAS bf16x8*)(qb_ + d0 * 1024);
#pragma unroll
    for (int r = 0; r < 16; ++r) { p0[r] = cinit; p1[r] = cinit; }
#pragma unroll
    for (int d0 = 0; d0 < 4; ++d0) { const int ko = kfrag_off(c, d0); const bf16x8 b0 = *(const LAS bf16x8*)(kb + ko), b1 = *(const LAS bf16x8*)(kb + ko + 4096); p0 = NSA_MFMA(b0, qr[d0], p0); p1 = NSA_MFMA(b1, qr[d0], p1); }
    if (mode == M_CAUSAL) apply_mask<M_CAUSAL>(p0, p1, c.hi, ql, 0, true); else if (mode == M_WINLO) apply_mask<M_WINLO>(p0, p1, c.hi, ql, 0, true);
}
__device__ __forceinline__ void sm_stats(Sm& st, const Ctx& c, int s, const bf16x8 (&qr)[4], int lim) {
    f32x16 p0, p1; qkt(p0, p1, c, s, qr);
    apply_mask<M_CMP>(p0, p1, c.hi, 0, lim, true);
    const float rm = rowmax32(p0, p1), mn = fmaxf(st.m, rm), f = __builtin_amdgcn_exp2f(st.m - mn);
    st.m = mn;
    float sum = 0.f;
#pragma unroll
    for (int r = 0; r < 16; ++r) sum += __builtin_amdgcn_exp2f(p0[r] - mn) + __builtin_amdgcn_exp2f(p1[r] - mn);
    st.l = st.l * f + sum;
}
__device__ __forceinline__ void acc_scaled(const f32x16 (&o)[2], const Ctx& c, float fac_row) {
    LAS float* wsf = (LAS float*)(c.lds + L_WSF) + c.wid * 64;
    LAS float* oacc = (LAS float*)(c.lds + L_OACC) + c.wid * 2048;
    if (c.hi == 0) wsf[c.r32] = fac_row;
    const LAS float* wsh = wsf + 4 * c.hi; LAS float* oah = oacc + 4 * c.hi * 64 + c.r32;
#pragma unroll
    for (int r = 0; r < 16; ++r) { const int kc = (r & 3) + 8 * (r >> 2); const float fr_ = wsh[kc]; oah[kc * 64] += o[0][r] * fr_; oah[kc * 64 + 32] += o[1][r] * fr_; }
}

struct Tensors { const bf16_t *q, *kcmp, *vcmp, *ks, *vs, *kw, *vw; const float* g3; bf16_t* onsa; bf16_t* owin; bool bounded_slc, bounded_win; };
template <int DBG>
__device__ __forceinline__ void unit(const Tensors& T_, LAS unsigned char* lds, int b, int g, int qb, int flags) {
    int tid_ = threadIdx.x; asm volatile("" : "+v"(tid_));
    Ctx c; c.lds = lds; c.wid = __builtin_amdgcn_readfirstlane(tid_ >> 6); c.lane = tid_ & 63; c.r32 = c.lane & 31; c.hi = c.lane >> 5; c.th = c.wid & 1; c.hh = c.wid >> 1;
    const int tid = tid_, h = 4 * g + c.hh, t0 = qb * 64, ql = 32 * c.th + c.r32, tq = t0 + ql;
    const size_t tok = (size_t)b * SEQ + tq;
    const bf16_t* Qw = T_.q + (((size_t)b * NH + h) * SEQ + t0 + 32 * c.th) * 64;
    bf16x8 qr[4];
#pragma unroll
    for (int d0 = 0; d0 < 4; ++d0) qr[d0] = *(const bf16x8*)(Qw + (size_t)c.r32 * 64 + d0 * 16 + c.hi * 8);
    { LAS bf16x8* qf = (LAS bf16x8*)(lds + L_QF + c.wid * 4096 + c.hi * 512 + c.r32 * 16);
#pragma unroll
      for (int d0 = 0; d0 < 4; ++d0) qf[d0 * 64] = qr[d0]; }
    asm volatile("" :: "v"(qr[0]), "v"(qr[1]), "v"(qr[2]), "v"(qr[3]));
    const size_t bg = (size_t)b * NG + g;
    {
        if (flags & 1) { prefetch_tile(c, T_.kcmp + bg * 256 * 64); prefetch_tile(c, T_.vcmp + bg * 256 * 64);
            prefetch_tile(c, T_.ks + (bg * SEQ + (size_t)qb * 64) * 64); prefetch_tile(c, T_.vs + (bg * SEQ + (size_t)qb * 64) * 64); }
        if (flags & 2) { prefetch_tile(c, T_.kw + (bg * SEQ + (size_t)qb * 64) * 64); prefetch_tile(c, T_.vw + (bg * SEQ + (size_t)qb * 64) * 64);
            if (qb >= 8) { prefetch_tile(c, T_.kw + (bg * SEQ + (size_t)(qb - 8) * 64) * 64); prefetch_tile(c, T_.vw + (bg * SEQ + (size_t)(qb - 8) * 64) * 64); } }
        LAS float* gt = (LAS float*)(lds + L_GT) + c.wid * 192 + c.lane;
        gt[0] = T_.g3[tok * 24 + h]; gt[64] = T_.g3[tok * 24 + 8 + h]; gt[128] = T_.g3[tok * 24 + 16 + h];
    }
    { LAS f32x4* z = (LAS f32x4*)(lds + L_OACC) + c.wid * 512 + c.lane;
#pragma unroll
      for (int i = 0; i < 8; ++i) z[64 * i] = (f32x4){0.f, 0.f, 0.f, 0.f}; }

    if (flags & 1) {
        const bf16_t* KC = T_.kcmp + bg * 256 * 64; const bf16_t* VC = T_.vcmp + bg * 256 * 64;
        const int nct = ((t0 + 63 - 31) >> 4) / 64 + 1;
        const int cmax = (tq >= 31) ? ((tq - 31) >> 4) : -1;
        LAS unsigned* imp = (LAS unsigned*)(lds + L_IMP);
        for (int e = tid; e < 64 * 65; e += 512) imp[e] = 0u;
        Sm st{-1e30f, 0.f};
        dma_k(c, KC, 0);
        for (int n = 0; n < nct; ++n) {
            NSA_WAITBAR();
            if (n + 1 < nct) dma_k(c, KC + (size_t)(n + 1) * 4096, (n + 1) & 1);
            sm_stats(st, c, n & 1, qr, cmax - 64 * n);
        }
        const float lt = st.l + __shfl_xor(st.l, 32), inv = lt > 0.f ? 1.f / lt : 0.f;
        __syncthreads();
        f32x16 o[2]; o[0] = f32x16{}; o[1] = f32x16{};
        dma_kv(c, KC, VC, 0);
        for (int n = 0; n < nct; ++n) {
            NSA_WAITBAR();
            if (n + 1 < nct) dma_kv(c, KC + (size_t)(n + 1) * 4096, VC + (size_t)(n + 1) * 4096, (n + 1) & 1);
            f32x16 p0, p1; qkt(p0, p1, c, n & 1, qr);
            apply_mask<M_CMP>(p0, p1, c.hi, 0, cmax - 64 * n, true);
#pragma unroll
            for (int r = 0; r < 16; ++r) { p0[r] = __builtin_amdgcn_exp2f(p0[r] - st.m) * inv; p1[r] = __builtin_amdgcn_exp2f(p1[r] - st.m) * inv; }
#pragma unroll
            for (int rq = 0; rq < 4; ++rq) {
                const float s0 = (p0[4 * rq] + p0[4 * rq + 1]) + (p0[4 * rq + 2] + p0[4 * rq + 3]), s1 = (p1[4 * rq] + p1[4 * rq + 1]) + (p1[4 * rq + 2] + p1[4 * rq + 3]);
                const int j0 = 16 * n + 2 * rq + c.hi, j1 = j0 + 8;
                LAS unsigned* impr = imp + ql * 65 + 16 * n + c.hi;
                __hip_atomic_fetch_add(&impr[2 * rq], (unsigned)(s0 * 16777216.f + 0.5f), __ATOMIC_RELAXED, __HIP_MEMORY_SCOPE_WORKGROUP);
                __hip_atomic_fetch_add(&impr[2 * rq + 8], (unsigned)(s1 * 16777216.f + 0.5f), __ATOMIC_RELAXED, __HIP_MEMORY_SCOPE_WORKGROUP);
                if (j0 + 1 < 64) __hip_atomic_fetch_add(&impr[2 * rq + 1], (unsigned)(p0[4 * rq + 3] * 16777216.f + 0.5f), __ATOMIC_RELAXED, __HIP_MEMORY_SCOPE_WORKGROUP);
                if (j1 + 1 < 64) __hip_atomic_fetch_add(&impr[2 * rq + 9], (unsigned)(p1[4 * rq + 3] * 16777216.f + 0.5f), __ATOMIC_RELAXED, __HIP_MEMORY_SCOPE_WORKGROUP);
            }
            bf16x8 pa[4]; pack_p(pa, p0, p1);
            pv(o, c, n & 1, pa);
        }
        acc_scaled(o, c, ((LAS float*)(lds + L_GT))[c.wid * 192 + c.lane]);
        __syncthreads();
        {
            int t2_ = tid; asm volatile("" : "+v"(t2_));
            const int tk = t2_ >> 3, jb = (t2_ & 7) * 8;
            unsigned sown[8]; int rank[8];
#pragma unroll
            for (int k = 0; k < 8; ++k) { const int j = jb + k; sown[k] = imp[tk * 65 + j] + ((j == 0 || j == qb || j == qb - 1) ? 0x40000000u : 0u); rank[k] = 0; }
            for (int jp = 0; jp <= qb; ++jp) { const unsigned sp = imp[tk * 65 + jp] + ((jp == 0 || jp == qb || jp == qb - 1) ? 0x40000000u : 0u);
#pragma unroll
                for (int k = 0; k < 8; ++k) rank[k] += (sp > sown[k] || (sp == sown[k] && jp < jb + k)) ? 1 : 0; }
            unsigned bits = 0u;
#pragma unroll
            for (int k = 0; k < 8; ++k) if (jb + k <= qb && rank[k] < 16) bits |= 1u << k;
            ((LAS unsigned char*)(lds + L_SEL))[tk * 8 + (t2_ & 7)] = (unsigned char)bits;
        }
        __syncthreads();
        if (tid < 64) {
            const unsigned long long mine = ((LAS unsigned long long*)(lds + L_SEL))[tid];
            unsigned lo = (unsigned)mine, hi2 = (unsigned)(mine >> 32);
#pragma unroll
            for (int o_ = 1; o_ < 64; o_ <<= 1) { lo |= __shfl_xor(lo, o_); hi2 |= __shfl_xor(hi2, o_); }
            if (tid == 0) { ((LAS unsigned*)(lds + L_UNI))[0] = lo; ((LAS unsigned*)(lds + L_UNI))[1] = hi2; }
        }
        __syncthreads();
    }
    for (int sidx = (flags & 1) ? 0 : 1; sidx < ((flags & 2) ? 2 : 1); ++sidx) {
        unsigned long long tm;
        if (sidx == 0) { const unsigned ul = (unsigned)__builtin_amdgcn_readfirstlane((int)((LAS unsigned*)(lds + L_UNI))[0]), uh = (unsigned)__builtin_amdgcn_readfirstlane((int)((LAS unsigned*)(lds + L_UNI))[1]);
            tm = ((((unsigned long long)uh << 32) | ul) & ((2ull << qb) - 1ull)) | (1ull << qb); }
        else { const int jlo = qb - 7 < 0 ? 0 : qb - 7; tm = ((2ull << qb) - 1ull) & ~((1ull << jlo) - 1ull); }
        if (DBG & 32) tm = 1ull << qb;
        const int NT = __builtin_popcountll(tm);
        unsigned long long selm = ~0ull;
        if (sidx == 0) selm = ((LAS unsigned long long*)(lds + L_SEL))[ql];
        const bool bounded = sidx ? T_.bounded_win : T_.bounded_slc;
        const bf16_t* KB = (sidx ? T_.kw : T_.ks) + bg * SEQ * 64; const bf16_t* VB = (sidx ? T_.vw : T_.vs) + bg * SEQ * 64;
#define TM_TOP(m) (63 - __builtin_clzll(m))
#define TL_RS(j) ((bool)((selm >> (j)) & 1ull))
        Sm st{0.f, 0.f}; f32x16 o[2]; o[0] = f32x16{}; o[1] = f32x16{};
        f32x16 sA0, sA1, sB0, sB1;
        bool first = true;
        if (sidx == 1 && qb >= 8 && !(DBG & 64)) {
            dma_kv(c, KB + (size_t)(qb - 8) * 4096, VB + (size_t)(qb - 8) * 4096, 0);
            NSA_WAITBAR();
            qk_first(sA0, sA1, c, 0, 0.f, M_WINLO, ql);
            const float rm = rowmax32_3(sA0, sA1);
            if (!bounded && __builtin_expect(__any(rm > RESCALE_THR || (rm < -RESCALE_THR && rm > -INFINITY)), 0)) rescale_rows(st, o, sA0, sA1, c, rm, true);
            bf16x8 pa_[4]; exp_sum_pack(st, sA0, sA1, pa_);
            { s16x4 vf0[16]; bf16x8 kfd[8]; read_vf(vf0, c, 0); (void)block_c<false>(o, c, vf0, pa_, sA0, sA1, kfd, -1); }
            first = false;
            asm volatile("s_waitcnt lgkmcnt(0)\n\ts_barrier" ::: "memory");
        }
        unsigned long long tw = tm;
        int jc0 = TM_TOP(tw); tw &= ~(1ull << jc0);
        int jc1 = tw ? TM_TOP(tw) : -1; if (jc1 >= 0) tw &= ~(1ull << jc1);
        int jc2 = tw ? TM_TOP(tw) : -1; if (jc2 >= 0) tw &= ~(1ull << jc2);
        int jc3 = tw ? TM_TOP(tw) : -1; if (jc3 >= 0) tw &= ~(1ull << jc3);
        int jc4 = tw ? TM_TOP(tw) : -1; if (jc4 >= 0) tw &= ~(1ull << jc4);
        dma_k(c, KB + (size_t)jc0 * 4096, 0);
        if (jc1 >= 0) dma_k(c, KB + (size_t)jc1 * 4096, 1);
        dma_v(c, VB + (size_t)jc0 * 4096, 0);
        if (jc2 >= 0) dma_k(c, KB + (size_t)jc2 * 4096, 2);
        NSA_WAITBAR();
        qk_first(sA0, sA1, c, 0, TL_RS(jc0) ? -st.m : -INFINITY, M_CAUSAL, ql);
        float rmc = rowmax32_3(sA0, sA1);
        bf16x8 kf[8];
        if (jc1 >= 0) read_kf(kf, c, 1);
        asm volatile("s_waitcnt lgkmcnt(0)\n\ts_barrier" ::: "memory");
        if (jc3 >= 0) dma_k(c, KB + (size_t)jc3 * 4096, 0);
        if (jc1 >= 0) dma_v(c, VB + (size_t)jc1 * 4096, 1);
        bf16x8 qs[4];
        { const lds_cptr qb_ = (lds_cptr)(lds + L_QF + c.wid * 4096) + c.hi * 512 + c.r32 * 16;
#pragma unroll
          for (int d0 = 0; d0 < 4; ++d0) qs[d0] = *(const LAS bf16x8*)(qb_ + d0 * 1024); }
        int r0 = 0, r1 = 1, r2 = 2;
        s16x4 vf[16];
#define NSA_STEP(n, C0, C1, N0, N1, NR) do { \
            if (jc3 >= 0 && (n) > 0) NSA_WAITBAR2(); else NSA_WAITBAR(); \
            if (jc4 >= 0) dma_k(c, KB + (size_t)jc4 * 4096, r1); \
            if (jc2 >= 0) dma_v(c, VB + (size_t)jc2 * 4096, r2); \
            if (!(NR)) { if (__builtin_expect(__any(rmc > RESCALE_THR || (first && rmc < -RESCALE_THR && rmc > -INFINITY)), 0)) rescale_rows(st, o, C0, C1, c, rmc, first); } \
            first = false; \
            bf16x8 pa_[4]; \
            block_b<DBG>(N0, N1, c, kf, qs, vf, r0, TL_RS(jc1) ? -st.m : -INFINITY, st, C0, C1, pa_); \
            rmc = block_c<true, DBG, NR>(o, c, vf, pa_, N0, N1, kf, jc2 >= 0 ? r2 : -1); \
            { const int t_ = r0; r0 = r1; r1 = r2; r2 = t_; } \
            jc0 = jc1; jc1 = jc2; jc2 = jc3; jc3 = jc4; jc4 = tw ? TM_TOP(tw) : -1; if (jc4 >= 0) tw &= ~(1ull << jc4); \
        } while (0)
        int n = 0;
        bool inA = true;
        if (bounded) {
            rmc = 0.f;
            while (jc1 >= 0) {
                NSA_STEP(n, sA0, sA1, sB0, sB1, true); ++n; inA = false;
                if (jc1 >= 0) { NSA_STEP(n, sB0, sB1, sA0, sA1, true); ++n; inA = true; }
            }
        } else {
            while (jc1 >= 0) {
                NSA_STEP(n, sA0, sA1, sB0, sB1, false); ++n; inA = false;
                if (jc1 >= 0) { NSA_STEP(n, sB0, sB1, sA0, sA1, false); ++n; inA = true; }
            }
        }
        if (!inA) { sA0 = sB0; sA1 = sB1; }
        {
            NSA_WAITBAR();
            if (__builtin_expect(__any(rmc > RESCALE_THR || (first && rmc < -RESCALE_THR && rmc > -INFINITY)), 0)) rescale_rows(st, o, sA0, sA1, c, rmc, first);
            bf16x8 pa_[4]; exp_sum_pack(st, sA0, sA1, pa_);
            read_vf(vf, c, r0);
            (void)block_c<false>(o, c, vf, pa_, sA0, sA1, kf, -1);
            const float lt = st.l + __shfl_xor(st.l, 32);
            acc_scaled(o, c, lt > 0.f ? ((LAS float*)(lds + L_GT))[c.wid * 192 + (sidx ? 128 : 64) + c.lane] / lt : 0.f);
        }
#undef NSA_STEP
#undef TM_TOP
#undef TL_RS
        asm volatile("s_waitcnt lgkmcnt(0)\n\ts_barrier" ::: "memory");
    }
    {
        const LAS float* oacc = (const LAS float*)(lds + L_OACC) + c.wid * 2048;
        const bool to_owin = !(flags & 1);
        bf16_t* dstb = (to_owin ? T_.owin : T_.onsa) + ((size_t)b * SEQ + t0 + 32 * c.th) * 512 + h * 64;
        asm volatile("s_waitcnt lgkmcnt(0)" ::: "memory");
#pragma unroll
        for (int i = 0; i < 4; ++i) { const int row = i * 8 + (c.lane >> 3), ch = c.lane & 7;
            f32x4 a = *(const LAS f32x4*)(oacc + row * 64 + ch * 8), b2 = *(const LAS f32x4*)(oacc + row * 64 + ch * 8 + 4);
            if (!(flags & 2)) { f32x4 wa, wb; epi::unpack8(*(const u32x4*)(T_.owin + ((size_t)b * SEQ + t0 + 32 * c.th + row) * 512 + h * 64 + ch * 8), wa, wb); a += wa; b2 += wb; }
            *(u32x4*)(dstb + (size_t)row * 512 + ch * 8) = epi::pack8(a, b2); }
    }
    __syncthreads();
}
#undef NSA_MFMA
#undef NSA_WAITBAR
}

enum { MAP_ID = 0, MAP_GU = 1, MAP_WIN = 2, MAP_GLU = 3 };
__device__ __forceinline__ int map_col(int mapid, int n) {
    if (mapid == MAP_ID) return n;
    if (mapid == MAP_GU) return ((n >> 8) << 7) + (n & 127);
    if (mapid == MAP_GLU) return (((n >> 7) & 1) << 10) + ((n >> 8) << 7) + (n & 127);
    const int pn = n >> 8, r = n & 255;
    if (pn < 5) { const int bj = r >> 7, wc = (r >> 5) & 3, i = r & 31; return 64 * (4 * pn + wc) + 32 * bj + i; }
    if (pn < 7) return 1304 + 256 * (pn - 5) + r;
    if (pn < 11) return 1816 + 256 * (pn - 7) + r;
    if (pn < 15) return 2840 + 256 * (pn - 11) + r;
    return r < 24 ? 1280 + r : -1;
}
struct TDesc { const float* W; const float* W2; int K, ldw, Nt, mapid; size_t off; const float* gain; };
__device__ __forceinline__ TDesc tdesc(const Args& a, int id) {
    switch (id) {
    case 0: return TDesc{a.in[2], a.in[3], DM, FF, 2 * FF, MAP_GU, WS_W1GU, a.in[1]};
    case 1: return TDesc{a.in[29], a.in[30], DM, FF, 2 * FF, MAP_GU, WS_W2GU, a.in[28]};
    case 2: return TDesc{a.in[4], nullptr, FF, DM, DM, MAP_ID, WS_W1D, nullptr};
    case 3: return TDesc{a.in[31], nullptr, FF, DM, DM, MAP_ID, WS_W2D, nullptr};
    case 4: return TDesc{a.in[6], nullptr, DM, INW, 4096, MAP_WIN, WS_WIN, a.in[5]};
    case 5: return TDesc{a.in[17], nullptr, 512, DM, DM, MAP_ID, WS_WNSA, nullptr};
    case 6: return TDesc{a.in[26], nullptr, 512, 2048, 2048, MAP_GLU, WS_WGLU, nullptr};
    case 7: return TDesc{a.in[27], nullptr, DM, DM, DM, MAP_ID, WS_WOUT, nullptr};
    case 8: return TDesc{a.in[13], nullptr, 2048, 256, 256, MAP_ID, WS_WC1K, nullptr};
    default: return TDesc{a.in[15], nullptr, 2048, 256, 256, MAP_ID, WS_WC1V, nullptr};
    }
}
constexpr int N_TMAT = 10;
__device__ __forceinline__ bool tmat_early(int id) { return id == 0 || id == 2 || id == 4 || id == 8 || id == 9; }
__device__ __forceinline__ int tmat_items(const TDesc& d) { return (d.K / 64) * (d.Nt / 32); }
__device__ __forceinline__ void tmat_item(const Args& a, const TDesc& d, int r, LAS float* scr, int lane) {
    const int nblk = d.Nt / 32, kb = r / nblk, nb = r % nblk, n0 = 32 * nb;
    const float* W = (d.mapid == MAP_GU && ((n0 >> 7) & 1)) ? d.W2 : d.W;
    const int mapid = d.mapid;
    transpose_item(W, d.ldw, (bf16_t*)(a.ws + d.off), d.K, 64 * kb, n0, [mapid](int n) { return map_col(mapid, n); }, scr, lane, d.gain);
}
constexpr int LATE_ITEMS = (DM / 64) * (2 * FF / 32) + (FF / 64) * (DM / 32) + (512 / 64) * (DM / 32) + (512 / 64) * (2048 / 32) + (DM / 64) * (DM / 32);
__device__ __forceinline__ void late_item(const Args& a, int v, LAS float* scr, int lane) {
    const int ids[5] = {1, 3, 5, 6, 7};
    int base = 0;
#pragma unroll
    for (int q = 0; q < 5; ++q) { const TDesc d = tdesc(a, ids[q]); const int n = tmat_items(d); if (v < base + n) { tmat_item(a, d, v - base, scr, lane); return; } base += n; }
}
__device__ __forceinline__ void p0_prologue(Frame& F, const Args& a) {
    LAS float* scr = (LAS float*)(F.lds + RING_OFF + F.wave * 16384);
    const int gw = F.vcu * NWAVES + F.wave, NGW = F.G * NWAVES;
    unsigned char* ws = a.ws;
    { bf16_t* xn = (bf16_t*)(ws + WS_XN); float* ssq = (float*)(ws + WS_SSQ);
      const int per_x = F.G / 8, xcd = F.vcu / per_x, wl = (F.vcu % per_x) * NWAVES + F.wave, nwl = per_x * NWAVES, rows_x = T / 8;
      for (int r = wl; r < rows_x / 2; r += nwl) { const int m = xcd * rows_x + r, m1 = m + rows_x / 2;
          prep_row2(a.in[0] + (size_t)m * DM, a.in[0] + (size_t)m1 * DM, a.in[1], xn + (size_t)m * DM, xn + (size_t)m1 * DM, ssq + (size_t)m * 16, ssq + (size_t)m1 * 16, F.lane); } }
    int base = 0;
    for (int id = 0; id < N_TMAT; ++id) {
        if (!tmat_early(id)) continue;
        const TDesc d = tdesc(a, id);
        const int nitems = tmat_items(d);
        int first = gw - (base % NGW); if (first < 0) first += NGW;
        for (int r = first; r < nitems; r += NGW) tmat_item(a, d, r, scr, F.lane);
        base += nitems;
    }
    for (int wt = gw; wt < SSM_G * 64; wt += NGW) ssm_weights_task(a, wt >> 6, wt & 63, F.lane, scr);
    for (int wt = gw; wt < 64; wt += NGW) { const int kv = wt >> 5, kc = (wt >> 2) & 7, n = (wt & 3) * 64 + F.lane;
        const float* pos = a.in[kv ? 12 : 11]; const float* w1 = a.in[kv ? 15 : 13]; float acc = 0.f;
        for (int k = kc * 256; k < kc * 256 + 256; ++k) acc += pos[k] * w1[(size_t)k * 256 + n];
        ((float*)(ws + WS_MISC))[(kv * 8 + kc) * 256 + n] = acc; }
}

typedef short bf16x8_t __attribute__((ext_vector_type(8)));
typedef float f32x16_t __attribute__((ext_vector_type(16)));
__device__ __forceinline__ void cmp_l2_wave(const bf16_t* hidrows, const float* w2, const float* knorm, bf16_t* outrows, int mrow0, int lane) {
    const int r32 = lane & 31, hi = lane >> 5;
    f32x16_t acc0 = {}, acc1 = {};
    for (int k4 = 0; k4 < 16; k4 += 4) {
        bf16x8_t af[4]; float wv[4][16];
#pragma unroll
        for (int q = 0; q < 4; ++q) { const int ks = k4 + q; af[q] = *(const bf16x8_t*)(hidrows + (size_t)r32 * 256 + 16 * ks + 8 * hi);
#pragma unroll
            for (int j = 0; j < 4; ++j) { const float* wp = w2 + (size_t)(16 * ks + 8 * hi + 2 * j) * 64 + r32; wv[q][4 * j] = wp[0]; wv[q][4 * j + 1] = wp[64]; wv[q][4 * j + 2] = wp[32]; wv[q][4 * j + 3] = wp[64 + 32]; } }
#pragma unroll
        for (int q = 0; q < 4; ++q) {
            const bf16x8_t bf0 = __builtin_bit_cast(bf16x8_t, (v4u){pk2(wv[q][0], wv[q][1]), pk2(wv[q][4], wv[q][5]), pk2(wv[q][8], wv[q][9]), pk2(wv[q][12], wv[q][13])});
            const bf16x8_t bf1 = __builtin_bit_cast(bf16x8_t, (v4u){pk2(wv[q][2], wv[q][3]), pk2(wv[q][6], wv[q][7]), pk2(wv[q][10], wv[q][11]), pk2(wv[q][14], wv[q][15])});
            acc0 = __builtin_amdgcn_mfma_f32_32x32x16_bf16(af[q], bf0, acc0, 0, 0, 0);
            acc1 = __builtin_amdgcn_mfma_f32_32x32x16_bf16(af[q], bf1, acc1, 0, 0, 0);
        }
    }
    const float g0 = knorm ? knorm[r32] : 1.f, g1 = knorm ? knorm[32 + r32] : 1.f;
#pragma unroll
    for (int r = 0; r < 16; ++r) {
        const int row = (r & 3) + 8 * (r >> 2) + 4 * hi;
        float v0 = acc0[r], v1 = acc1[r];
        if (knorm) { float ss = v0 * v0 + v1 * v1;
            ss += __shfl_xor(ss, 1); ss += __shfl_xor(ss, 2); ss += __shfl_xor(ss, 4); ss += __shfl_xor(ss, 8); ss += __shfl_xor(ss, 16);
            const float rn = rsqrtf(ss * (1.f / 64.f) + RMS_EPS); v0 *= rn * g0; v1 *= rn * g1; }
        if (((mrow0 + row) & 255) == 255) { v0 = 0.f; v1 = 0.f; }
        outrows[(size_t)row * 64 + r32] = f2bf(v0); outrows[(size_t)row * 64 + 32 + r32] = f2bf(v1);
    }
}

__global__ void __launch_bounds__(NWAVES * 64, 2) mega(Args args) {
    extern __shared__ __attribute__((aligned(16))) unsigned char lds[];
    Frame F;
    F.lds = (LAS unsigned char*)lds;
    F.MISC = (volatile LAS unsigned*)(F.lds + MISC_OFF);
    F.tid = threadIdx.x; F.lane = F.tid & 63; F.wave = __builtin_amdgcn_readfirstlane(F.tid >> 6);
    F.G = gridDim.x; { const int bx = blockIdx.x; F.vcu = (F.G % 8 == 0) ? (bx % 8) * (F.G / 8) + bx / 8 : bx; }
    unsigned char* ws = args.ws;
    F.ctl = (gu32*)(ws + WS_CTL);
    for (int u = F.tid; u < (LDS_BYTES - LDSCTL_OFF) / 4; u += NWAVES * 64) ((LAS unsigned*)(F.lds + LDSCTL_OFF))[u] = 0u;
    __syncthreads();
    XcdBarrier bar; bar.bar = (unsigned*)(F.ctl + CW_BAR); bar.x = 0; bar.st = nullptr;
    if (args.fused) bar = xcd_barrier_post((unsigned*)(F.ctl + CW_BAR), F.MISC + 8);
    const int lo = args.ph_lo, hi = args.ph_hi;
#define SELF_HANDOFF() do { asm volatile("s_waitcnt vmcnt(0)" ::: "memory"); __syncthreads(); } while (0)
#define IN(k) (lo <= (k) && (k) < hi)
#define SEAM(k) do { if (IN(k) && IN((k) + 1)) xcd_barrier(bar); } while (0)
    float* out = args.out;
    bf16_t* xn = (bf16_t*)(ws + WS_XN); float* ssq = (float*)(ws + WS_SSQ); bf16_t* act = (bf16_t*)(ws + WS_ACT);

    if (IN(PH_PRO)) { p0_prologue(F, args); } SEAM(PH_PRO);

    if (IN(PH_F1GU)) {
        pg8::Gemm g{xn, (const bf16_t*)(ws + WS_W1GU), DM, DM, DM, 0, 0}; pg8::StaticOrder S; S.init(T, 2 * FF, F.G, (int)blockIdx.x);
        epi::EpiSwiGLU E{act, ssq, (LAS float*)(F.lds + RING_BYTES), -1};
        pg8::gemm_phase<epi::EpiSwiGLU, pg8::StaticOrder, PG8_ALIGN, PG8_SP2>(F.lds + RING_OFF, g, S, E);
    } SEAM(PH_F1GU);

    if (IN(PH_F1D)) {
        pg8::Gemm g{act, (const bf16_t*)(ws + WS_W1D), FF, FF, FF, 0, 0}; pg8::StaticOrder S; S.init(T, DM, F.G, (int)blockIdx.x);
        epi::EpiResid<true, false> E{nullptr, xn, nullptr, 0.5f, xn, ssq};
        pg8::gemm_phase<epi::EpiResid<true, false>, pg8::StaticOrder, PG8_ALIGN, PG8_SP2>(F.lds + RING_OFF, g, S, E);
    } SEAM(PH_F1D);

    if (IN(PH_WIN)) {
        pg8::Gemm g{xn, (const bf16_t*)(ws + WS_WIN), DM, DM, DM, 0, 0}; pg8::StaticOrder S; S.init(T, 4096, F.G, (int)blockIdx.x);
        epi::EpiWin E; E.ssq = ssq; E.q = (bf16_t*)(ws + WS_Q); E.ks = (bf16_t*)(ws + WS_KS); E.vs = (bf16_t*)(ws + WS_VS); E.kw = (bf16_t*)(ws + WS_KW); E.vw = (bf16_t*)(ws + WS_VW);
        E.kcr = (bf16_t*)(ws + WS_KCR); E.vcr = (bf16_t*)(ws + WS_VCR); E.acat = (bf16_t*)(ws + WS_ACAT); E.sgn = (bf16_t*)(ws + WS_SGN); E.sgs = (bf16_t*)(ws + WS_SGS); E.g3 = (float*)(ws + WS_G3);
        E.q_norm = args.in[7]; E.k_norm_slc = args.in[9]; E.k_norm_win = args.in[10]; E.rs_tab = (LAS float*)(F.lds + RING_BYTES); E.cached_pm = -1;
        pg8::gemm_phase<epi::EpiWin, pg8::StaticOrder, PG8_ALIGN, PG8_SP2>(F.lds + RING_OFF, g, S, E);
    } SEAM(PH_WIN);

    if (IN(PH_MIDA)) {
        const int vcu = F.vcu;
        {
            const int cu = (vcu & 7) == 0 ? (vcu >> 3) : -1;
            pg8::Gemm g{(const bf16_t*)(ws + WS_KCR), (const bf16_t*)(ws + WS_WC1K), 1024, 2048, 2048, WS_VCR - WS_KCR, WS_WC1V - WS_WC1K};
            pg8::GroupOrder S; S.init(16, 1, 2, F.G, cu);
            epi::EpiCmp1 E{(bf16_t*)(ws + WS_HID), (const float*)(ws + WS_MISC)};
            pg8::gemm_phase<epi::EpiCmp1, pg8::GroupOrder, false, PG8_SP2>(F.lds + RING_OFF, g, S, E);
            if (cu >= 0) {
                SELF_HANDOFF();
                const int pg = cu >> 4, pm = cu & 15, r0 = pm * 256 + F.wave * 32;
                cmp_l2_wave((const bf16_t*)(ws + WS_HID) + ((size_t)pg * 4096 + r0) * 256, args.in[pg ? 16 : 14], pg ? nullptr : args.in[8],
                            (bf16_t*)(ws + (pg ? WS_VCMP : WS_KCMP)) + (size_t)r0 * 64, r0, F.lane);
            }
        }
        {
            const int cu = (vcu & 3) == 1 ? (vcu >> 2) : -1;
            pg8::Gemm g{(const bf16_t*)(ws + WS_ACAT), (const bf16_t*)(ws + WS_W1S), ACAT_LD, 1024, 1024, (size_t)512 * ACAT_LD * 2, (size_t)128 * 1024 * 2};
            pg8::GroupOrder S; S.init(2, 1, SSM_G, F.G, cu);
            epi::EpiSst E{(float*)(ws + WS_SST)};
            pg8::gemm_phase<epi::EpiSst, pg8::GroupOrder, false, PG8_SP2>(F.lds + RING_OFF, g, S, E);
            if (cu >= 0) {
                SELF_HANDOFF();
                ssm_carry_scan(args, cu >> 1, cu & 1, F.tid);
            }
        }
        {
            unsigned* ctr = (unsigned*)(F.ctl + CW_TOEP);
            LAS float* scr = (LAS float*)(F.lds + RING_OFF + F.wave * 16384);
            for (;;) { int v = 0; if (F.lane == 0) v = (int)__hip_atomic_fetch_add(ctr, 1u, RLX_AGENT); v = __builtin_amdgcn_readfirstlane(v);
                if (v >= LATE_ITEMS + SSM_G * 128) break;
                if (v < LATE_ITEMS) late_item(args, v, scr, F.lane);
                else { const int r0 = (v - LATE_ITEMS) * 8; for (int r = 0; r < 8; ++r) toep_row(ws, r0 + r, F.lane); } }
        }
    } SEAM(PH_MIDA);

    if (IN(PH_MIDB)) {
        if (args.pad & 4) {
            pg8::GroupOrder S; S.init(2, 4, SSM_G, F.G, F.vcu);
            pg8::Unit u0;
            (void)u0;
            pg8::Gemm g{(const bf16_t*)(ws + WS_ACAT), (const bf16_t*)(ws + WS_WTOEP), ACAT_LD, ACAT_LD, ACAT_LD, (size_t)512 * ACAT_LD * 2, (size_t)1024 * ACAT_LD * 2};
            epi::EpiSsmOut E{(const bf16_t*)(ws + WS_ACAT), args.in[25], ((bf16_t*)out + (size_t)T * 512)};
            pg8::gemm_phase<epi::EpiSsmOut, pg8::GroupOrder, false, PG8_SP2>(F.lds + RING_OFF, g, S, E);
        }
        if (args.pad & 3) {
            nsa::Tensors AT{(const bf16_t*)(ws + WS_Q), (const bf16_t*)(ws + WS_KCMP), (const bf16_t*)(ws + WS_VCMP), (const bf16_t*)(ws + WS_KS), (const bf16_t*)(ws + WS_VS),
                            (const bf16_t*)(ws + WS_KW), (const bf16_t*)(ws + WS_VW), (const float*)(ws + WS_G3), ((bf16_t*)out), (bf16_t*)(ws + WS_OWIN), false, false};
            {
                const float gq = wave_max(fabsf(args.in[7][F.lane])), gks = wave_max(fabsf(args.in[9][F.lane])), gkw = wave_max(fabsf(args.in[10][F.lane]));
                AT.bounded_slc = C2 * 64.f * gq * gks < 24.f; AT.bounded_win = C2 * 64.f * gq * gkw < 24.f;
            }
            const int bgi = F.vcu >> 4, sidx = F.vcu & 15;
            for (int i = 0; i < 4; ++i) { const int qb = (i == 0) ? sidx : (i == 1) ? 31 - sidx : (i == 2) ? 32 + sidx : 63 - sidx;

#if defined(PROBE_ATT)
                if (args.pad & 16) nsa::unit<PROBE_ATT>(AT, F.lds + RING_OFF, bgi >> 1, bgi & 1, qb, args.pad & 3); else
#endif
                nsa::unit<0>(AT, F.lds + RING_OFF, bgi >> 1, bgi & 1, qb, args.pad & 3); }
        }
    } SEAM(PH_MIDB);

    if (IN(PH_NSA)) {
        pg8::StaticOrder S; S.init(T, DM, F.G, (int)blockIdx.x);
        { pg8::Gemm g{((const bf16_t*)out), (const bf16_t*)(ws + WS_WNSA), 512, 512, 512, 0, 0};
          epi::EpiNsa E{(const bf16_t*)(ws + WS_SGN), (bf16_t*)(ws + WS_M1)};
          pg8::gemm_phase<epi::EpiNsa, pg8::StaticOrder, PG8_ALIGN, PG8_SP2>(F.lds + RING_OFF, g, S, E); }
        SELF_HANDOFF();
        { pg8::Gemm g{((const bf16_t*)out + (size_t)T * 512), (const bf16_t*)(ws + WS_WGLU), 512, 512, 512, 0, 0}; pg8::SplitOrder L{S};
          epi::EpiGlu E{(const bf16_t*)(ws + WS_SGS), (const bf16_t*)(ws + WS_M1), (bf16_t*)(ws + WS_MERGED)};
          pg8::gemm_phase<epi::EpiGlu, pg8::SplitOrder, PG8_ALIGN, PG8_SP2>(F.lds + RING_OFF, g, L, E); }
    } SEAM(PH_NSA);

    if (IN(PH_WOUT)) {
        pg8::Gemm g{(const bf16_t*)(ws + WS_MERGED), (const bf16_t*)(ws + WS_WOUT), DM, DM, DM, 0, 0}; pg8::StaticOrder S; S.init(T, DM, F.G, (int)blockIdx.x);
        epi::EpiResid<true, false> E{nullptr, xn, nullptr, 1.0f, xn, ssq};
        pg8::gemm_phase<epi::EpiResid<true, false>, pg8::StaticOrder, PG8_ALIGN, PG8_SP2>(F.lds + RING_OFF, g, S, E);
    } SEAM(PH_WOUT);

    if (IN(PH_F2GU)) {
        pg8::Gemm g{xn, (const bf16_t*)(ws + WS_W2GU), DM, DM, DM, 0, 0}; pg8::StaticOrder S; S.init(T, 2 * FF, F.G, (int)blockIdx.x);
        epi::EpiSwiGLU E{act, ssq, (LAS float*)(F.lds + RING_BYTES), -1};
        pg8::gemm_phase<epi::EpiSwiGLU, pg8::StaticOrder, PG8_ALIGN, PG8_SP2>(F.lds + RING_OFF, g, S, E);
    } SEAM(PH_F2GU);

    if (IN(PH_F2D)) {
        pg8::Gemm g{act, (const bf16_t*)(ws + WS_W2D), FF, FF, FF, 0, 0}; pg8::StaticOrder S; S.init(T, DM, F.G, (int)blockIdx.x);
        epi::EpiResid<true, true> E{nullptr, xn, out, 0.5f, nullptr, nullptr};
        pg8::gemm_phase<epi::EpiResid<true, true>, pg8::StaticOrder, PG8_ALIGN, PG8_SP2>(F.lds + RING_OFF, g, S, E);
    }
#undef IN
#undef SEAM
}

template <int NB, class AL, class BL, class EPI>
__device__ __forceinline__ void tgemm(int m0, int n0, int K, const AL& al, const BL& bl, const EPI& epi) {
    __shared__ float As[16][64 + 4];
    __shared__ float Bs[NB][16][64 + 4];
    __shared__ float Cs[NB][64][65];
    const int tid = threadIdx.x, ty = tid >> 4, tx = tid & 15;
    float acc[NB][4][4];
#pragma unroll
    for (int b = 0; b < NB; ++b)
#pragma unroll
        for (int i = 0; i < 4; ++i)
#pragma unroll
            for (int j = 0; j < 4; ++j) acc[b][i][j] = 0.f;
    for (int k0 = 0; k0 < K; k0 += 16) {
        {
            const int m = tid >> 2, kk = (tid & 3) * 4;
#pragma unroll
            for (int i = 0; i < 4; ++i) As[kk + i][m] = al(m0 + m, k0 + kk + i);
        }
        {
            const int kk = tid >> 4, nn = (tid & 15) * 4;
#pragma unroll
            for (int b = 0; b < NB; ++b)
#pragma unroll
                for (int j = 0; j < 4; ++j) Bs[b][kk][nn + j] = bl(b, k0 + kk, n0 + nn + j);
        }
        __syncthreads();
#pragma unroll
        for (int kk = 0; kk < 16; ++kk) {
            float a[4];
#pragma unroll
            for (int i = 0; i < 4; ++i) a[i] = As[kk][ty * 4 + i];
#pragma unroll
            for (int b = 0; b < NB; ++b) {
                float bv[4];
#pragma unroll
                for (int j = 0; j < 4; ++j) bv[j] = Bs[b][kk][tx * 4 + j];
#pragma unroll
                for (int i = 0; i < 4; ++i)
#pragma unroll
                    for (int j = 0; j < 4; ++j) acc[b][i][j] += a[i] * bv[j];
            }
        }
        __syncthreads();
    }
#pragma unroll
    for (int b = 0; b < NB; ++b)
#pragma unroll
        for (int i = 0; i < 4; ++i)
#pragma unroll
            for (int j = 0; j < 4; ++j) Cs[b][ty * 4 + i][tx * 4 + j] = acc[b][i][j];
    __syncthreads();
    epi(Cs, m0, n0);
}

__device__ __forceinline__ float row_rstd(const float* ssq, int t) {
    float s = 0.f;
#pragma unroll
    for (int i = 0; i < 16; ++i) s += ssq[(size_t)t * 16 + i];
    return rsqrtf(s * (1.f / DM) + RMS_EPS);
}

__global__ void __launch_bounds__(256) k_prep_rows(const float* x, const float* g, bf16_t* xn, float* ssq) {
    const int row = blockIdx.x * 4 + (threadIdx.x >> 6), lane = threadIdx.x & 63;
    const float* xr = x + (size_t)row * DM;
    float s = 0.f;
    for (int c = lane; c < DM; c += 64) { const float v = xr[c]; s += v * v; xn[(size_t)row * DM + c] = f2bf(v * g[c]); }
    s = wave_sum(s);
    if (lane < 16) ssq[(size_t)row * 16 + lane] = (lane == 0) ? s : 0.f;
}
__global__ void __launch_bounds__(256) k_row_ssq(const float* x, float* ssq) {
    const int row = blockIdx.x * 4 + (threadIdx.x >> 6), lane = threadIdx.x & 63;
    const float* xr = x + (size_t)row * DM;
    float s = 0.f;
    for (int c = lane; c < DM; c += 64) { const float v = xr[c]; s += v * v; }
    s = wave_sum(s);
    if (lane < 16) ssq[(size_t)row * 16 + lane] = (lane == 0) ? s : 0.f;
}

__global__ void __launch_bounds__(256) k_ffn_gu(const bf16_t* xn, const float* ssq, const float* wg, const float* wu, bf16_t* act) {
    const int m0 = blockIdx.y * 64, n0 = blockIdx.x * 64;
    auto al = [&](int m, int k) { return bf2f(xn[(size_t)m * DM + k]); };
    auto bl = [&](int b, int k, int n) { return (b == 0 ? wg : wu)[(size_t)k * FF + n]; };
    auto epi = [&](float (*Cs)[64][65], int m0_, int n0_) {
        const int tid = threadIdx.x;
        for (int e = tid; e < 64 * 64; e += 256) {
            const int r = e >> 6, c = e & 63, t = m0_ + r;
            const float rs = row_rstd(ssq, t);
            const float gv = Cs[0][r][c] * rs, uv = Cs[1][r][c] * rs;
            act[(size_t)t * FF + n0_ + c] = f2bf(gv * sigmoidf_(gv) * uv);
        }
    };
    tgemm<2>(m0, n0, DM, al, bl, epi);
}
__global__ void __launch_bounds__(256) k_ffn_down(const bf16_t* act, const float* wd, const float* xin, float* out, const float* gnext, bf16_t* xn) {
    const int m0 = blockIdx.y * 64, n0 = blockIdx.x * 64;
    auto al = [&](int m, int k) { return bf2f(act[(size_t)m * FF + k]); };
    auto bl = [&](int b, int k, int n) { return wd[(size_t)k * DM + n]; };
    auto epi = [&](float (*Cs)[64][65], int m0_, int n0_) {
        for (int e = threadIdx.x; e < 64 * 64; e += 256) {
            const int r = e >> 6, c = e & 63, t = m0_ + r, n = n0_ + c;
            const float o = xin[(size_t)t * DM + n] + 0.5f * Cs[0][r][c];
            out[(size_t)t * DM + n] = o;
            if (xn) xn[(size_t)t * DM + n] = f2bf(o * gnext[n]);
        }
    };
    tgemm<1>(m0, n0, FF, al, bl, epi);
}

__device__ __forceinline__ int win_origcol(int v) {
    if (v < 1280) return v;
    if (v < 1792) return 1304 + (v - 1280);
    if (v < 2816) return 1816 + (v - 1792);
    if (v < 3840) return 2840 + (v - 2816);
    if (v < 3864) return 1280 + (v - 3840);
    return -1;
}
struct WinOut {
    bf16_t *q, *ks, *vs, *kw, *vw, *kcr, *vcr, *acat, *sgn, *sgs; float* g3;
    const float *q_norm, *k_norm_slc, *k_norm_win;
};
__global__ void __launch_bounds__(256) k_win_proj(const bf16_t* xn, const float* ssq, const float* win, WinOut o, int skip_lo, int skip_hi) {
    const int m0 = blockIdx.y * 64, nt = blockIdx.x, n0 = nt * 64;
    if (nt > 60) return;
    if (nt >= skip_lo && nt < skip_hi) return;
    auto al = [&](int m, int k) { return bf2f(xn[(size_t)m * DM + k]); };
    auto bl = [&](int b, int k, int n) { const int oc = win_origcol(n); return oc >= 0 ? win[(size_t)k * INW + oc] : 0.f; };
    auto epi = [&](float (*Cs)[64][65], int m0_, int n0_) {
        const int tid = threadIdx.x;
        if (tid >= 64) return;
        const int r = tid, t = m0_ + r, b = t / SEQ, s = t % SEQ;
        const float rs = row_rstd(ssq, t);
        float v[64];
#pragma unroll
        for (int c = 0; c < 64; ++c) v[c] = Cs[0][r][c] * rs;
        if (nt < 8 || nt == 12 || nt == 13 || nt == 16 || nt == 17) {
            float ss = 0.f;
#pragma unroll
            for (int c = 0; c < 64; ++c) ss += v[c] * v[c];
            const float rn = rsqrtf(ss * (1.f / 64.f) + RMS_EPS);
            if (nt < 8) { bf16_t* dst = o.q + (((size_t)b * NH + nt) * SEQ + s) * 64;
#pragma unroll
                for (int c = 0; c < 64; ++c) dst[c] = f2bf(v[c] * rn * o.q_norm[c] * C2); }
            else { const bool isS = nt < 16; const int g = isS ? nt - 12 : nt - 16; bf16_t* dst = (isS ? o.ks : o.kw) + (((size_t)b * NG + g) * SEQ + s) * 64; const float* gn = isS ? o.k_norm_slc : o.k_norm_win;
#pragma unroll
                for (int c = 0; c < 64; ++c) dst[c] = f2bf(v[c] * rn * gn[c]); }
        } else if (nt < 20) {
            bf16_t* base; int g;
            if (nt < 10) { base = o.kcr; g = nt - 8; } else if (nt < 12) { base = o.vcr; g = nt - 10; } else if (nt < 16) { base = o.vs; g = nt - 14; } else { base = o.vw; g = nt - 18; }
            bf16_t* dst = base + (((size_t)b * NG + g) * SEQ + s) * 64;
#pragma unroll
            for (int c = 0; c < 64; ++c) dst[c] = f2bf(v[c]);
        } else if (nt < 28) {
#pragma unroll
            for (int c = 0; c < 64; ++c) { const int ch = 64 * (nt - 20) + c, g = ch >> 4, ci = ch & 15;
                o.acat[((size_t)g * 512 + b * 64 + (s >> 6)) * ACAT_LD + (s & 63) * 16 + ci] = f2bf(v[c]); }
        } else if (nt < 60) {
            const bool isN = nt < 44; bf16_t* dst = (isN ? o.sgn : o.sgs) + (size_t)t * DM + (isN ? nt - 28 : nt - 44) * 64;
#pragma unroll
            for (int c = 0; c < 64; ++c) dst[c] = f2bf(sigmoidf_(v[c]));
        } else {
#pragma unroll
            for (int c = 0; c < 24; ++c) o.g3[(size_t)t * 24 + c] = sigmoidf_(v[c]);
        }
    };
    tgemm<1>(m0, n0, DM, al, bl, epi);
}

__global__ void __launch_bounds__(256) k_cmp_l1(const bf16_t* kcr, const bf16_t* vcr, const float* posk, const float* posv, const float* w1k, const float* w1v, bf16_t* hid) {
    const int kv = blockIdx.z, m0 = blockIdx.y * 64, n0 = blockIdx.x * 64;
    const bf16_t* src = kv ? vcr : kcr; const float* pos = kv ? posv : posk; const float* w1 = kv ? w1v : w1k;
    auto al = [&](int m, int k) { const int bg = m >> 8, c = m & 255, s = k >> 6, d = k & 63, tok = 16 * c + s;
        if (tok >= SEQ) return 0.f; return bf2f(src[((size_t)bg * SEQ + tok) * 64 + d]) + pos[k]; };
    auto bl = [&](int b, int k, int n) { return w1[(size_t)k * 256 + n]; };
    auto epi = [&](float (*Cs)[64][65], int m0_, int n0_) {
        for (int e = threadIdx.x; e < 64 * 64; e += 256) { const int r = e >> 6, c = e & 63;
            hid[((size_t)kv * 4096 + m0_ + r) * 256 + n0_ + c] = f2bf(gelu_tanh(Cs[0][r][c])); }
    };
    tgemm<1>(m0, n0, 2048, al, bl, epi);
}
__global__ void __launch_bounds__(256) k_cmp_l2(const bf16_t* hid, const float* w2k, const float* w2v, const float* knorm, bf16_t* kcmp, bf16_t* vcmp) {
    const int gw = blockIdx.x * 4 + (threadIdx.x >> 6), lane = threadIdx.x & 63;
    const int kv = gw >> 12, m = gw & 4095;
    const float* w2 = kv ? w2v : w2k; const bf16_t* h = hid + ((size_t)kv * 4096 + m) * 256;
    float acc = 0.f;
    for (int k = 0; k < 256; ++k) acc += bf2f(h[k]) * w2[k * 64 + lane];
    if (!kv) { const float ss = wave_sum(acc * acc); acc = acc * rsqrtf(ss * (1.f / 64.f) + RMS_EPS) * knorm[lane]; }
    if ((m & 255) == 255) acc = 0.f;
    (kv ? vcmp : kcmp)[(size_t)m * 64 + lane] = f2bf(acc);
}

constexpr int SSMP_AB = 0, SSMP_BB = SSM_G * SSM_P * 2;
__global__ void k_ssm_params(const float* lre, const float* lim, const float* lstep, const float* bre, const float* bim, float* sp) {
    const int g = blockIdx.x, p = threadIdx.x;
    const double lr = lre[g * 64 + p], li = lim[g * 64 + p], step = exp((double)lstep[g]);
    const double mag = exp(lr * step), ar = mag * cos(li * step), ai = mag * sin(li * step);
    const double den = lr * lr + li * li, cr = ((ar - 1.0) * lr + ai * li) / den, ci = (ai * lr - (ar - 1.0) * li) / den;
    sp[SSMP_AB + (g * 64 + p) * 2 + 0] = (float)ar; sp[SSMP_AB + (g * 64 + p) * 2 + 1] = (float)ai;
    for (int c = 0; c < 16; ++c) { const double br = bre[(g * 64 + p) * 16 + c], bi = bim[(g * 64 + p) * 16 + c];
        sp[SSMP_BB + ((g * 64 + p) * 16 + c) * 2 + 0] = (float)(cr * br - ci * bi); sp[SSMP_BB + ((g * 64 + p) * 16 + c) * 2 + 1] = (float)(cr * bi + ci * br); }
}
__global__ void __launch_bounds__(64) k_ssm_scan(const bf16_t* acat, const float* sp, const float* cre, const float* cim, const float* dsk, bf16_t* geluy) {
    __shared__ float Cre[16][65], Cim[16][65], U[64][16], XR[64], XI[64];
    const int b = blockIdx.x / SSM_G, g = blockIdx.x % SSM_G, p = threadIdx.x;
    for (int e = p; e < 16 * 64; e += 64) { Cre[e >> 6][e & 63] = cre[(g * 16 + (e >> 6)) * 64 + (e & 63)]; Cim[e >> 6][e & 63] = cim[(g * 16 + (e >> 6)) * 64 + (e & 63)]; }
    const float ar = sp[SSMP_AB + (g * 64 + p) * 2], ai = sp[SSMP_AB + (g * 64 + p) * 2 + 1];
    float br[16], bi[16];
#pragma unroll
    for (int c = 0; c < 16; ++c) { br[c] = sp[SSMP_BB + ((g * 64 + p) * 16 + c) * 2]; bi[c] = sp[SSMP_BB + ((g * 64 + p) * 16 + c) * 2 + 1]; }
    const int co = p & 15, qd = p >> 4; const float dv = dsk[g * 16 + co];
    float xr = 0.f, xi = 0.f;
    for (int ch = 0; ch < 64; ++ch) {
        __syncthreads();
        const bf16_t* urow = acat + ((size_t)g * 512 + b * 64 + ch) * ACAT_LD;
        for (int e = p; e < 1024; e += 64) U[e >> 4][e & 15] = bf2f(urow[e]);
        __syncthreads();
        for (int i = 0; i < 64; ++i) {
            float ur = 0.f, ui = 0.f;
#pragma unroll
            for (int c = 0; c < 16; ++c) { ur += br[c] * U[i][c]; ui += bi[c] * U[i][c]; }
            const float nr = ar * xr - ai * xi + ur, ni = ar * xi + ai * xr + ui; xr = nr; xi = ni;
            XR[p] = xr; XI[p] = xi;
            __syncthreads();
            float y = 0.f;
#pragma unroll
            for (int pp = 0; pp < 16; ++pp) { const int P_ = qd * 16 + pp; y += Cre[co][P_] * XR[P_] - Cim[co][P_] * XI[P_]; }
            y += __shfl_xor(y, 16); y += __shfl_xor(y, 32);
            if (qd == 0) { y += dv * U[i][co]; geluy[((size_t)b * SEQ + ch * 64 + i) * 512 + g * 16 + co] = f2bf(gelu_tanh(y)); }
            __syncthreads();
        }
    }
}

__global__ void __launch_bounds__(256) k_win_attn(const bf16_t* q, const bf16_t* kw, const bf16_t* vw, const float* g3, bf16_t* owin) {
    const int gw = blockIdx.x * 4 + (threadIdx.x >> 6), lane = threadIdx.x & 63;
    const int t = gw >> 3, h = gw & 7, b = t / SEQ, s = t % SEQ, g = h >> 2;
    const float qv = bf2f(q[(((size_t)b * NH + h) * SEQ + s) * 64 + lane]);
    const bf16_t* K = kw + ((size_t)b * NG + g) * SEQ * 64; const bf16_t* V = vw + ((size_t)b * NG + g) * SEQ * 64;
    float m = -1e30f, l = 0.f, acc = 0.f;
    const int k0 = s - 511 < 0 ? 0 : s - 511;
    for (int k = k0; k <= s; ++k) {
        const float sc = wave_sum(qv * bf2f(K[(size_t)k * 64 + lane]));
        const float mn = fmaxf(m, sc), f = exp2f(m - mn), p = exp2f(sc - mn);
        l = l * f + p; acc = acc * f + p * bf2f(V[(size_t)k * 64 + lane]); m = mn;
    }
    owin[(size_t)t * 512 + h * 64 + lane] = f2bf(g3[(size_t)t * 24 + 16 + h] * acc / l);
}

__global__ void __launch_bounds__(256) k_cmp_slc_attn(const bf16_t* q, const bf16_t* kcmp, const bf16_t* vcmp, const bf16_t* ks, const bf16_t* vs, const float* g3, const bf16_t* owin, bf16_t* onsa) {
    __shared__ float Ps[4][4][256];
    __shared__ float Sc[4][1024];
    const int w = threadIdx.x >> 6, lane = threadIdx.x & 63;
    const int gw = blockIdx.x * 4 + w, t = gw >> 1, g = gw & 1, b = t / SEQ, s = t % SEQ, qblk = s >> 6;
    const bf16_t* KC = kcmp + ((size_t)b * NG + g) * 256 * 64; const bf16_t* VC = vcmp + ((size_t)b * NG + g) * 256 * 64;
    const bf16_t* KS = ks + ((size_t)b * NG + g) * SEQ * 64; const bf16_t* VS = vs + ((size_t)b * NG + g) * SEQ * 64;
    const int ncv = (s >= 31) ? ((s - 31) >> 4) + 1 : 0;
    __shared__ float Ocmp[4][4][64];
    for (int r = 0; r < 4; ++r) {
        const bf16_t* qp = q + (((size_t)b * NH + g * 4 + r) * SEQ + s) * 64;
        float sc[4]; float mx = -1e30f;
#pragma unroll
        for (int j = 0; j < 4; ++j) { const int c = lane + 64 * j; float a = -1e30f;
            if (c < ncv) { a = 0.f; for (int d = 0; d < 64; ++d) a += bf2f(qp[d]) * bf2f(KC[(size_t)c * 64 + d]); }
            sc[j] = a; mx = fmaxf(mx, a); }
        mx = wave_max(mx); float den = 0.f;
#pragma unroll
        for (int j = 0; j < 4; ++j) { const int c = lane + 64 * j; sc[j] = (c < ncv) ? exp2f(sc[j] - mx) : 0.f; den += sc[j]; }
        den = wave_sum(den); const float inv = den > 0.f ? 1.f / den : 1.f;
#pragma unroll
        for (int j = 0; j < 4; ++j) Ps[w][r][lane + 64 * j] = sc[j] * inv;
        __syncthreads();
        float a = 0.f;
        for (int c = 0; c < ncv; ++c) a += Ps[w][r][c] * bf2f(VC[(size_t)c * 64 + lane]);
        Ocmp[w][r][lane] = a;
    }
    __syncthreads();
    float imp = 0.f;
    for (int r = 0; r < 4; ++r) for (int c = 4 * lane - 1; c <= 4 * lane + 3; ++c) if (c >= 0 && c < NCMP) imp += Ps[w][r][c];
    const bool force = (lane == 0) || (lane == qblk) || (lane == qblk - 1);
    const float score = (lane <= qblk) ? imp + (force ? 1000.f : 0.f) : -1e30f;
    int rank = 0;
    for (int j = 0; j < 64; ++j) { const float o = __shfl(score, j); rank += (o > score || (o == score && j < lane)) ? 1 : 0; }
    const unsigned long long selmask = __ballot(rank < 16 && lane <= qblk);
    for (int r = 0; r < 4; ++r) {
        const bf16_t* qp = q + (((size_t)b * NH + g * 4 + r) * SEQ + s) * 64;
        int nb = 0; float mx = -1e30f;
        for (int j = 0; j < 64; ++j) if ((selmask >> j) & 1ull) {
            const int key = 64 * j + lane; float a = -1e30f;
            if (key <= s) { a = 0.f; for (int d = 0; d < 64; ++d) a += bf2f(qp[d]) * bf2f(KS[(size_t)key * 64 + d]); }
            Sc[w][nb * 64 + lane] = a; mx = fmaxf(mx, a); ++nb;
        }
        mx = wave_max(mx); float den = 0.f;
        for (int i = 0; i < nb; ++i) { const float a = Sc[w][i * 64 + lane]; const float p = (a > -1e29f) ? exp2f(a - mx) : 0.f; Sc[w][i * 64 + lane] = p; den += p; }
        den = wave_sum(den); const float inv = den > 0.f ? 1.f / den : 1.f;
        __syncthreads();
        float a = 0.f; nb = 0;
        for (int j = 0; j < 64; ++j) if ((selmask >> j) & 1ull) {
            for (int kk = 0; kk < 64; ++kk) { const float p = Sc[w][nb * 64 + kk]; if (p != 0.f) a += p * bf2f(VS[(size_t)(64 * j + kk) * 64 + lane]); }
            ++nb;
        }
        const int h = g * 4 + r;
        const float o = g3[(size_t)t * 24 + h] * Ocmp[w][r][lane] + g3[(size_t)t * 24 + 8 + h] * (a * inv) + bf2f(owin[(size_t)t * 512 + h * 64 + lane]);
        onsa[(size_t)t * 512 + h * 64 + lane] = f2bf(o);
        __syncthreads();
    }
}

__global__ void __launch_bounds__(256) k_nsa_proj(const bf16_t* onsa, const float* w, const bf16_t* sgn, bf16_t* m1) {
    const int m0 = blockIdx.y * 64, n0 = blockIdx.x * 64;
    auto al = [&](int m, int k) { return bf2f(onsa[(size_t)m * 512 + k]); };
    auto bl = [&](int b, int k, int n) { return w[(size_t)k * DM + n]; };
    auto epi = [&](float (*Cs)[64][65], int m0_, int n0_) {
        for (int e = threadIdx.x; e < 64 * 64; e += 256) { const int r = e >> 6, c = e & 63; const size_t ix = (size_t)(m0_ + r) * DM + n0_ + c;
            m1[ix] = f2bf(bf2f(sgn[ix]) * Cs[0][r][c]); }
    };
    tgemm<1>(m0, n0, 512, al, bl, epi);
}
__global__ void __launch_bounds__(256) k_glu(const bf16_t* geluy, const float* w, const bf16_t* sgs, const bf16_t* m1, bf16_t* merged) {
    const int m0 = blockIdx.y * 64, n0 = blockIdx.x * 64;
    auto al = [&](int m, int k) { return bf2f(geluy[(size_t)m * 512 + k]); };
    auto bl = [&](int b, int k, int n) { return w[(size_t)k * 2048 + b * 1024 + n]; };
    auto epi = [&](float (*Cs)[64][65], int m0_, int n0_) {
        for (int e = threadIdx.x; e < 64 * 64; e += 256) { const int r = e >> 6, c = e & 63; const size_t ix = (size_t)(m0_ + r) * DM + n0_ + c;
            merged[ix] = f2bf(bf2f(m1[ix]) + bf2f(sgs[ix]) * Cs[0][r][c] * sigmoidf_(Cs[1][r][c])); }
    };
    tgemm<2>(m0, n0, 512, al, bl, epi);
}
__global__ void __launch_bounds__(256) k_wout(const bf16_t* merged, const float* w, float* out, const float* gnext, bf16_t* xn) {
    const int m0 = blockIdx.y * 64, n0 = blockIdx.x * 64;
    auto al = [&](int m, int k) { return bf2f(merged[(size_t)m * DM + k]); };
    auto bl = [&](int b, int k, int n) { return w[(size_t)k * DM + n]; };
    auto epi = [&](float (*Cs)[64][65], int m0_, int n0_) {
        for (int e = threadIdx.x; e < 64 * 64; e += 256) { const int r = e >> 6, c = e & 63; const size_t ix = (size_t)(m0_ + r) * DM + n0_ + c;
            const float o = out[ix] + Cs[0][r][c]; out[ix] = o; xn[ix] = f2bf(o * gnext[n0_ + c]); }
    };
    tgemm<1>(m0, n0, DM, al, bl, epi);
}

static void launch_mega(const Args& a0, int lo, int hi, int fused, int grid, hipStream_t stream, int aflags = 7) {
    Args a = a0; a.ph_lo = lo; a.ph_hi = hi; a.fused = fused; a.pad = aflags;
    hipLaunchKernelGGL(mega, dim3(grid), dim3(NWAVES * 64), LDS_BYTES, stream, a);
}
extern "C" void kernel_launch(void* const* d_in, const int* in_sizes, int n_in, void* d_out, int out_size, void* d_ws, size_t ws_size, hipStream_t stream) {
    static int grid = 0;
    if (grid == 0) {
        if (n_in != 32 || out_size != T * DM || ws_size < WS_END) { fprintf(stderr, "kernel_launch: unexpected shapes n_in %d out %d ws %zu\n", n_in, out_size, ws_size); grid = -1; return; }
        int dev = 0, cus = 0;
        if (hipGetDevice(&dev) != hipSuccess || hipDeviceGetAttribute(&cus, hipDeviceAttributeMultiprocessorCount, dev) != hipSuccess) { grid = -1; return; }
        if (hipFuncSetAttribute((const void*)mega, hipFuncAttributeMaxDynamicSharedMemorySize, LDS_BYTES) != hipSuccess) { fprintf(stderr, "kernel_launch: hipFuncSetAttribute failed\n"); grid = -1; return; }
        if (cus < 256) { fprintf(stderr, "kernel_launch: this kernel's unit maps need 256 co-resident workgroups (one per CU); the device has %d CUs\n", cus); grid = -1; return; }
        grid = 256;
    }
    if (grid < 0) return;
    const float* in[32]; for (int i = 0; i < 32; ++i) in[i] = (const float*)d_in[i];
    unsigned char* ws = (unsigned char*)d_ws; float* out = (float*)d_out;
    (void)hipMemsetAsync(ws + WS_CTL, 0, CTL_ZERO_BYTES, stream);
    Args a{}; for (int i = 0; i < 32; ++i) a.in[i] = in[i]; a.out = out; a.ws = ws;
    float* ssq = (float*)(ws + WS_SSQ); float* g3 = (float*)(ws + WS_G3); bf16_t* hid = (bf16_t*)(ws + WS_HID);
    bf16_t* kcmp = (bf16_t*)(ws + WS_KCMP); bf16_t* vcmp = (bf16_t*)(ws + WS_VCMP); float* ssmp = (float*)(ws + WS_SSMP);
    bf16_t* xn = (bf16_t*)(ws + WS_XN);
    WinOut wo; wo.q = (bf16_t*)(ws + WS_Q); wo.ks = (bf16_t*)(ws + WS_KS); wo.vs = (bf16_t*)(ws + WS_VS); wo.kw = (bf16_t*)(ws + WS_KW); wo.vw = (bf16_t*)(ws + WS_VW);
    wo.kcr = (bf16_t*)(ws + WS_KCR); wo.vcr = (bf16_t*)(ws + WS_VCR); wo.acat = (bf16_t*)(ws + WS_ACAT); wo.sgn = (bf16_t*)(ws + WS_SGN); wo.sgs = (bf16_t*)(ws + WS_SGS); wo.g3 = g3;
    wo.q_norm = in[7]; wo.k_norm_slc = in[9]; wo.k_norm_win = in[10];
    bf16_t* owin = (bf16_t*)(ws + WS_OWIN); bf16_t* onsa = (bf16_t*)(ws + WS_ONSA); bf16_t* geluy = (bf16_t*)(ws + WS_GELUY);
    bf16_t* m1 = (bf16_t*)(ws + WS_M1); bf16_t* merged = (bf16_t*)(ws + WS_MERGED);

#if defined(PROBE_ATT)
    for (int ph = 0; ph < NPH; ++ph) { launch_mega(a, ph, ph + 1, 0, grid, stream); if (ph == PH_MIDB) for (int r_ = 0; r_ < 4; ++r_) launch_mega(a, ph, ph + 1, 0, grid, stream, 2 | 16); }
#elif defined(PROBE_MIDB)
    for (int ph = 0; ph < NPH; ++ph) {
        if (ph == PH_MIDB && PROBE_MIDB == 4) launch_mega(a, ph, ph + 1, 0, grid, stream, 2);
        launch_mega(a, ph, ph + 1, 0, grid, stream);
        if (ph == PH_MIDB) launch_mega(a, ph, ph + 1, 0, grid, stream, PROBE_MIDB == 1 ? 4 : PROBE_MIDB == 2 ? 3 : PROBE_MIDB == 3 ? 2 : PROBE_MIDB == 5 ? 7 : 1);
    }
#elif defined(PROBE_F1D)
    for (int ph = 0; ph < NPH; ++ph) { launch_mega(a, ph, ph + 1, 0, grid, stream); if (ph == PH_F1D) launch_mega(a, ph, ph + 1, 0, grid, stream, 7 | 8); }
#elif defined(REP_PHASE)
    for (int ph = 0; ph < NPH; ++ph) for (int r = 0; r < (ph == REP_PHASE ? 2 : 1); ++r) launch_mega(a, ph, ph + 1, 0, grid, stream);
#elif defined(MK_PER_PHASE)
    for (int ph = 0; ph < NPH; ++ph) launch_mega(a, ph, ph + 1, 0, grid, stream);
#else
    launch_mega(a, 0, NPH, 1, grid, stream);
#endif
}
```

Baseline: 1.959 ms.

## Split-K compression GEMM, vectorize activations, pad strides, batch late work items

Bundles several independent changes. The compressed-branch first GEMM is split four ways along K: three slices store fp32 partials and bump a per-unit counter, and the owning slice spin-waits, then sums the partials before bias and GELU. Sigmoid and GELU epilogues switch to paired float2 helpers, and epilogue global loads are hoisted ahead of the math. Activation and GLU-input buffers get padded leading dimensions to avoid bank or channel conflicts, and QK-norm gains are staged in LDS. The late and Toeplitz work queue moves from per-wave to per-block chunks with prefetched tickets, and attention waves get a priority bump. The main risks are spin-wait cost, extra partial-sum traffic, and correctness of the relocated workspace offsets.

```diff
diff --git a/kernel.hip b/kernel.hip
--- a/kernel.hip
+++ b/kernel.hip
@@ -17,6 +17,10 @@
 __device__ __forceinline__ float gelu_tanh(float x) { const float u = 0.7978845608028654f * (x + 0.044715f * x * x * x); return 0.5f * x * (1.f + tanhf(u)); }
 __device__ __forceinline__ float fsigmoid(float x) { return __builtin_amdgcn_rcpf(1.f + __builtin_amdgcn_exp2f(-1.4426950408889634f * x)); }
 __device__ __forceinline__ float fgelu_tanh(float x) { const float u = 0.7978845608028654f * (x + 0.044715f * x * x * x); return x * fsigmoid(2.f * u); }
+typedef float f32x2_t __attribute__((ext_vector_type(2)));
+__device__ __forceinline__ f32x2_t sig2_pre(f32x2_t t) { f32x2_t e = {__builtin_amdgcn_exp2f(t.x), __builtin_amdgcn_exp2f(t.y)}; e = e + 1.f; return (f32x2_t){__builtin_amdgcn_rcpf(e.x), __builtin_amdgcn_rcpf(e.y)}; }
+__device__ __forceinline__ f32x2_t fsigmoid2(f32x2_t x) { return sig2_pre(x * -1.4426950408889634f); }
+__device__ __forceinline__ f32x2_t fgelu_tanh2(f32x2_t x) { const float c1 = -2.f * 0.7978845608028654f * 1.4426950408889634f, c2 = c1 * 0.044715f; return x * sig2_pre(x * (x * x * c2 + c1)); }
 __device__ __forceinline__ float wave_sum(float v) {
 #pragma unroll
     for (int o = 1; o < 64; o <<= 1) v += __shfl_xor(v, o);
@@ -36,8 +40,8 @@
 constexpr size_t WS_WC1K = 26 * MiB;
 constexpr size_t WS_WC1V = 27 * MiB;
 constexpr size_t WS_MISC = 28 * MiB;
-constexpr size_t WS_WNSA = 29 * MiB;
-constexpr size_t WS_WGLU = 30 * MiB;
+constexpr size_t WS_WNSA = 153 * MiB;
+constexpr size_t WS_WGLU = 155 * MiB;
 constexpr size_t WS_WOUT = 32 * MiB;
 constexpr size_t WS_W2GU = 34 * MiB;
 constexpr size_t WS_W2D = 45 * MiB;
@@ -65,12 +69,15 @@
 constexpr size_t WS_VCR = WS_BIG + 201 * MiB;
 constexpr size_t WS_ACAT = WS_BIG + 210 * MiB;
 constexpr size_t WS_OWIN = WS_BIG + 246 * MiB;
+constexpr size_t WS_CPART = WS_OWIN;
 constexpr size_t WS_M1 = WS_BIG + 128 * MiB;
 constexpr size_t WS_MERGED = WS_BIG + 192 * MiB;
 constexpr size_t WS_ONSA = WS_XN;
 constexpr size_t WS_GELUY = WS_XN + 32 * MiB;
 constexpr size_t WS_END = 512 * MiB;
 constexpr int ACAT_LD = 1152;
+constexpr int K5_LD = 512 + 64;
+constexpr int ACT_LD = FF + 64;
 
 namespace pg8 {
 #define PG8_LAS __attribute__((address_space(3)))
@@ -275,12 +282,13 @@
         for (int ai = 0; ai < 2; ++ai)
 #pragma unroll
             for (int m = 0; m < 4; ++m) { const int row = row0 + ai * HALF + m * 16; const float rs = rs8[ai * 4 + m];
-                f32x4 o[2];
+                f32x4 o[2]; const float nrs = -1.4426950408889634f * rs, rs2 = rs * rs;
 #pragma unroll
                 for (int n = 0; n < 2; ++n)
 #pragma unroll
-                    for (int j = 0; j < 4; ++j) { const float gv = acc[ai][0][m][n][j] * rs, uv = acc[ai][1][m][n][j] * rs; o[n][j] = gv * fsigmoid(gv) * uv; }
-                *(u32x4*)(act + (size_t)row * FF + col0) = pack8(o[0], o[1]); }
+                    for (int j = 0; j < 4; j += 2) { const f32x2_t g2 = {acc[ai][0][m][n][j], acc[ai][0][m][n][j + 1]}, u2 = {acc[ai][1][m][n][j], acc[ai][1][m][n][j + 1]};
+                        const f32x2_t r2 = (g2 * u2) * (sig2_pre(g2 * nrs) * rs2); o[n][j] = r2.x; o[n][j + 1] = r2.y; }
+                *(u32x4*)(act + (size_t)row * ACT_LD + col0) = pack8(o[0], o[1]); }
     }
 };
 
@@ -347,25 +355,25 @@
 }
 struct EpiWin {
     static constexpr bool PERM = true, AFTER_DRAIN = false, HAS_INIT = false;
-    const float* ssq; bf16_t *q, *ks, *vs, *kw, *vw, *kcr, *vcr, *acat, *sgn, *sgs; float* g3; const float *q_norm, *k_norm_slc, *k_norm_win; PG8_LAS float* rs_tab; mutable int cached_pm;
+    const float* ssq; bf16_t *q, *ks, *vs, *kw, *vw, *kcr, *vcr, *acat, *sgn, *sgs; float* g3; PG8_LAS float* gains  ; PG8_LAS float* rs_tab; mutable int cached_pm;
     __device__ __forceinline__ void operator()(const f32x4 (&acc)[2][2][4][2], const Unit& u, int wr, int wc, int fr, int fq) const {
         const int row0 = u.pm * BM + wr * 64 + fr, pn = u.pn;
         float rs8[8]; rstd8_cached(ssq, u.pm, cached_pm, rs_tab, row0, wr, wc, fr, fq, rs8);
         if (pn < 5) {
             const int slot = 4 * pn + wc;
-            bf16_t* base; int nh, idx; const float* gain = nullptr; float scale = 1.f;
-            if (slot < 8) { base = q; nh = NH; idx = slot; gain = q_norm; scale = C2; }
+            bf16_t* base; int nh, idx; PG8_LAS const float* gain = nullptr; float scale = 1.f;
+            if (slot < 8) { base = q; nh = NH; idx = slot; gain = gains; scale = C2; }
             else if (slot < 10) { base = kcr; nh = NG; idx = slot - 8; }
             else if (slot < 12) { base = vcr; nh = NG; idx = slot - 10; }
-            else if (slot < 14) { base = ks; nh = NG; idx = slot - 12; gain = k_norm_slc; }
+            else if (slot < 14) { base = ks; nh = NG; idx = slot - 12; gain = gains + 64; }
             else if (slot < 16) { base = vs; nh = NG; idx = slot - 14; }
-            else if (slot < 18) { base = kw; nh = NG; idx = slot - 16; gain = k_norm_win; }
+            else if (slot < 18) { base = kw; nh = NG; idx = slot - 16; gain = gains + 128; }
             else { base = vw; nh = NG; idx = slot - 18; }
             f32x4 gv[2][2];
 #pragma unroll
             for (int bj = 0; bj < 2; ++bj)
 #pragma unroll
-                for (int n = 0; n < 2; ++n) gv[bj][n] = gain ? *(const f32x4*)(gain + 32 * bj + 8 * fq + 4 * n) * scale : (f32x4){1.f, 1.f, 1.f, 1.f};
+                for (int n = 0; n < 2; ++n) gv[bj][n] = gain ? *(PG8_LAS const f32x4*)(gain + 32 * bj + 8 * fq + 4 * n) * scale : (f32x4){1.f, 1.f, 1.f, 1.f};
 #pragma unroll
             for (int ai = 0; ai < 2; ++ai)
 #pragma unroll
@@ -395,9 +403,10 @@
 #pragma unroll
                 for (int m = 0; m < 4; ++m) { const int row = row0 + ai * HALF + m * 16; const float rs = rs8[ai * 4 + m];
 #pragma unroll
-                    for (int bj = 0; bj < 2; ++bj) { f32x4 a, b2;
-#pragma unroll
-                        for (int j = 0; j < 4; ++j) { a[j] = fsigmoid(acc[ai][bj][m][0][j] * rs) * 255.f + 0.5f; b2[j] = fsigmoid(acc[ai][bj][m][1][j] * rs) * 255.f + 0.5f; }
+                    for (int bj = 0; bj < 2; ++bj) { f32x4 a, b2; const float nrs = -1.4426950408889634f * rs;
+#pragma unroll
+                        for (int j = 0; j < 4; j += 2) { const f32x2_t x0 = {acc[ai][bj][m][0][j], acc[ai][bj][m][0][j + 1]}, x1 = {acc[ai][bj][m][1][j], acc[ai][bj][m][1][j + 1]};
+                            const f32x2_t s0 = sig2_pre(x0 * nrs) * 255.f + 0.5f, s1 = sig2_pre(x1 * nrs) * 255.f + 0.5f; a[j] = s0.x; a[j + 1] = s0.y; b2[j] = s1.x; b2[j + 1] = s1.y; }
                         u32x2 w; w.x = (unsigned)a[0] | ((unsigned)a[1] << 8) | ((unsigned)a[2] << 16) | ((unsigned)a[3] << 24); w.y = (unsigned)b2[0] | ((unsigned)b2[1] << 8) | ((unsigned)b2[2] << 16) | ((unsigned)b2[3] << 24);
                         *(u32x2*)(dstb + (size_t)row * DM + 128 * bj) = w; } }
         } else {
@@ -419,17 +428,19 @@
     const bf16_t* sgn; bf16_t* m1;
     __device__ __forceinline__ void operator()(const f32x4 (&acc)[2][2][4][2], const Unit& u, int wr, int wc, int fr, int fq) const {
         const int row0 = u.pm * BM + wr * 64 + fr, col0 = u.pn * BM + wc * 32 + 8 * fq;
+        u32x2 g[2][4][2];
+#pragma unroll
+        for (int ai = 0; ai < 2; ++ai)
+#pragma unroll
+            for (int m = 0; m < 4; ++m)
+#pragma unroll
+                for (int bj = 0; bj < 2; ++bj) g[ai][m][bj] = *(const u32x2*)((const unsigned char*)sgn + (size_t)(row0 + ai * HALF + m * 16) * DM + col0 + bj * HALF);
 #pragma unroll
         for (int ai = 0; ai < 2; ++ai) {
-            u32x2 g[4][2];
 #pragma unroll
             for (int m = 0; m < 4; ++m)
 #pragma unroll
-                for (int bj = 0; bj < 2; ++bj) g[m][bj] = *(const u32x2*)((const unsigned char*)sgn + (size_t)(row0 + ai * HALF + m * 16) * DM + col0 + bj * HALF);
-#pragma unroll
-            for (int m = 0; m < 4; ++m)
-#pragma unroll
-                for (int bj = 0; bj < 2; ++bj) { const size_t ix = (size_t)(row0 + ai * HALF + m * 16) * DM + col0 + bj * HALF; f32x4 ga, gb; unpack8u(g[m][bj], ga, gb);
+                for (int bj = 0; bj < 2; ++bj) { const size_t ix = (size_t)(row0 + ai * HALF + m * 16) * DM + col0 + bj * HALF; f32x4 ga, gb; unpack8u(g[ai][m][bj], ga, gb);
                     *(u32x4*)(m1 + ix) = pack8(ga * acc[ai][bj][m][0], gb * acc[ai][bj][m][1]); }
         }
     }
@@ -439,25 +450,52 @@
     const bf16_t* sgs; const bf16_t* m1; bf16_t* merged;
     __device__ __forceinline__ void operator()(const f32x4 (&acc)[2][2][4][2], const Unit& u, int wr, int wc, int fr, int fq) const {
         const int row0 = u.pm * BM + wr * 64 + fr, col0 = u.pn * HALF + wc * 32 + 8 * fq;
+        u32x2 gs[2][4]; u32x4 mm[2][4];
+#pragma unroll
+        for (int ai = 0; ai < 2; ++ai)
+#pragma unroll
+            for (int m = 0; m < 4; ++m) { const size_t ix = (size_t)(row0 + ai * HALF + m * 16) * DM + col0; gs[ai][m] = *(const u32x2*)((const unsigned char*)sgs + ix); mm[ai][m] = *(const u32x4*)(m1 + ix); }
+        f32x4 pv[2][4][2];
+#pragma unroll
+        for (int ai = 0; ai < 2; ++ai)
+#pragma unroll
+            for (int m = 0; m < 4; ++m)
+#pragma unroll
+                for (int n = 0; n < 2; ++n)
+#pragma unroll
+                    for (int j = 0; j < 4; j += 2) { const f32x2_t s2 = fsigmoid2((f32x2_t){acc[ai][1][m][n][j], acc[ai][1][m][n][j + 1]}) * (f32x2_t){acc[ai][0][m][n][j], acc[ai][0][m][n][j + 1]};
+                        pv[ai][m][n][j] = s2.x; pv[ai][m][n][j + 1] = s2.y; }
+        __builtin_amdgcn_sched_barrier(0);
 #pragma unroll
         for (int ai = 0; ai < 2; ++ai) {
-            u32x2 gs[4]; u32x4 mm[4];
-#pragma unroll
-            for (int m = 0; m < 4; ++m) { const size_t ix = (size_t)(row0 + ai * HALF + m * 16) * DM + col0; gs[m] = *(const u32x2*)((const unsigned char*)sgs + ix); mm[m] = *(const u32x4*)(m1 + ix); }
 #pragma unroll
             for (int m = 0; m < 4; ++m) { const size_t ix = (size_t)(row0 + ai * HALF + m * 16) * DM + col0;
-                f32x4 ga, gb, ma, mb; unpack8u(gs[m], ga, gb); unpack8(mm[m], ma, mb);
-                f32x4 oa, ob;
-#pragma unroll
-                for (int j = 0; j < 4; ++j) { oa[j] = ma[j] + ga[j] * acc[ai][0][m][0][j] * fsigmoid(acc[ai][1][m][0][j]); ob[j] = mb[j] + gb[j] * acc[ai][0][m][1][j] * fsigmoid(acc[ai][1][m][1][j]); }
-                *(u32x4*)(merged + ix) = pack8(oa, ob); }
+                f32x4 ga, gb, ma, mb; unpack8u(gs[ai][m], ga, gb); unpack8(mm[ai][m], ma, mb);
+                *(u32x4*)(merged + ix) = pack8(ma + ga * pv[ai][m][0], mb + gb * pv[ai][m][1]); }
         }
     }
 };
-struct EpiCmp1 {
+struct EpiCmp1S {
     static constexpr bool PERM = true, AFTER_DRAIN = false, HAS_INIT = false;
-    bf16_t* hid; const float* biasp;
+    bf16_t* hid; const float* biasp; float* part; unsigned* cnt; int ks;
     __device__ __forceinline__ void operator()(const f32x4 (&acc)[2][2][4][2], const Unit& u, int wr, int wc, int fr, int fq) const {
+        const int unit = u.pg * 16 + u.pm, thr = ((wr * 4 + wc) * 4 + fq) * 16 + fr;
+        if (ks != 0) {
+            float* dst = part + (((size_t)(unit * 3 + ks - 1) * 32) * 512 + thr) * 4;
+#pragma unroll
+            for (int ai = 0; ai < 2; ++ai)
+#pragma unroll
+                for (int bj = 0; bj < 2; ++bj)
+#pragma unroll
+                    for (int m = 0; m < 4; ++m)
+#pragma unroll
+                        for (int n = 0; n < 2; ++n) { const int slot = ((ai * 2 + bj) * 4 + m) * 2 + n;
+                            asm volatile("global_store_dwordx4 %0, %1, off sc0 sc1" :: "v"(dst + (size_t)slot * 2048), "v"(acc[ai][bj][m][n]) : "memory"); }
+            return;
+        }
+        {
+            while (__hip_atomic_load(cnt + 16 * unit, __ATOMIC_ACQUIRE, __HIP_MEMORY_SCOPE_AGENT) < 3u) __builtin_amdgcn_s_sleep(8);
+        }
         const int row0 = u.pm * BM + wr * 64 + fr, col0 = wc * 32 + 8 * fq;
         f32x4 bv[2][2];
 #pragma unroll
@@ -467,14 +505,23 @@
 #pragma unroll
                 for (int k = 0; k < 8; ++k) s += *(const f32x4*)(biasp + ((size_t)u.pg * 8 + k) * 256 + col0 + bj * HALF + 4 * n);
                 bv[bj][n] = s; }
+        const float* src = part + (((size_t)(unit * 3) * 32) * 512 + thr) * 4;
 #pragma unroll
         for (int ai = 0; ai < 2; ++ai)
 #pragma unroll
             for (int m = 0; m < 4; ++m) { const int row = row0 + ai * HALF + m * 16;
+                f32x4 pp[2][2][3];
+#pragma unroll
+                for (int bj = 0; bj < 2; ++bj)
+#pragma unroll
+                    for (int n = 0; n < 2; ++n)
+#pragma unroll
+                        for (int q = 0; q < 3; ++q) pp[bj][n][q] = *(const f32x4*)(src + ((size_t)q * 32 + ((ai * 2 + bj) * 4 + m) * 2 + n) * 2048);
 #pragma unroll
                 for (int bj = 0; bj < 2; ++bj) { f32x4 a, b2;
-#pragma unroll
-                    for (int j = 0; j < 4; ++j) { a[j] = fgelu_tanh(acc[ai][bj][m][0][j] + bv[bj][0][j]); b2[j] = fgelu_tanh(acc[ai][bj][m][1][j] + bv[bj][1][j]); }
+                    const f32x4 va = ((acc[ai][bj][m][0] + pp[bj][0][0]) + (pp[bj][0][1] + pp[bj][0][2])) + bv[bj][0], vb = ((acc[ai][bj][m][1] + pp[bj][1][0]) + (pp[bj][1][1] + pp[bj][1][2])) + bv[bj][1];
+#pragma unroll
+                    for (int j = 0; j < 4; j += 2) { const f32x2_t a2 = fgelu_tanh2((f32x2_t){va[j], va[j + 1]}), c2 = fgelu_tanh2((f32x2_t){vb[j], vb[j + 1]}); a[j] = a2.x; a[j + 1] = a2.y; b2[j] = c2.x; b2[j + 1] = c2.y; }
                     *(u32x4*)(hid + ((size_t)u.pg * 4096 + row) * 256 + col0 + bj * HALF) = pack8(a, b2); } }
     }
 };
@@ -501,22 +548,24 @@
         for (int bj = 0; bj < 2; ++bj) { }
         const int co0 = 8 * (fq & 1);
         dv[0] = *(const f32x4*)(dskip + g * 16 + co0); dv[1] = *(const f32x4*)(dskip + g * 16 + co0 + 4);
+        u32x4 uu[2][4][2];
+#pragma unroll
+        for (int ai = 0; ai < 2; ++ai)
+#pragma unroll
+            for (int m = 0; m < 4; ++m)
+#pragma unroll
+                for (int bj = 0; bj < 2; ++bj) uu[ai][m][bj] = *(const u32x4*)(acat + ((size_t)g * 512 + row0 + ai * HALF + m * 16) * ACAT_LD + u.pn * BM + bj * HALF + wc * 32 + 8 * fq);
 #pragma unroll
         for (int ai = 0; ai < 2; ++ai) {
-            u32x4 uu[4][2];
-#pragma unroll
-            for (int m = 0; m < 4; ++m)
-#pragma unroll
-                for (int bj = 0; bj < 2; ++bj) uu[m][bj] = *(const u32x4*)(acat + ((size_t)g * 512 + row0 + ai * HALF + m * 16) * ACAT_LD + u.pn * BM + bj * HALF + wc * 32 + 8 * fq);
 #pragma unroll
             for (int m = 0; m < 4; ++m) { const int rr = row0 + ai * HALF + m * 16, b = rr >> 6, c = rr & 63;
 #pragma unroll
                 for (int bj = 0; bj < 2; ++bj) { const int col = u.pn * BM + bj * HALF + wc * 32 + 8 * fq, i = col >> 4;
-                    f32x4 ua, ub; unpack8(uu[m][bj], ua, ub);
+                    f32x4 ua, ub; unpack8(uu[ai][m][bj], ua, ub);
                     f32x4 ya = acc[ai][bj][m][0] + dv[0] * ua, yb = acc[ai][bj][m][1] + dv[1] * ub;
 #pragma unroll
-                    for (int j = 0; j < 4; ++j) { ya[j] = fgelu_tanh(ya[j]); yb[j] = fgelu_tanh(yb[j]); }
-                    *(u32x4*)(geluy + ((size_t)b * SEQ + 64 * c + i) * 512 + 16 * g + co0) = pack8(ya, yb); } }
+                    for (int j = 0; j < 4; j += 2) { const f32x2_t a2 = fgelu_tanh2((f32x2_t){ya[j], ya[j + 1]}), b2 = fgelu_tanh2((f32x2_t){yb[j], yb[j + 1]}); ya[j] = a2.x; ya[j + 1] = a2.y; yb[j] = b2.x; yb[j + 1] = b2.y; }
+                    *(u32x4*)(geluy + ((size_t)b * SEQ + 64 * c + i) * K5_LD + 16 * g + co0) = pack8(ya, yb); } }
         }
     }
 };
@@ -526,7 +575,7 @@
 constexpr int RING_OFF = 0, RING_BYTES = 131072;
 constexpr int LDS_BYTES = 163840;
 constexpr int LDSCTL_OFF = LDS_BYTES - 512, MISC_OFF = LDSCTL_OFF + 320;
-constexpr int CW_TMO = 0, CW_CODE = 1, CW_TOEP = 64, CW_BAR = 4096;
+constexpr int CW_TMO = 0, CW_CODE = 1, CW_TOEP = 64, CW_CMP = 1024  , CW_BAR = 4096;
 
 #define GAS __attribute__((address_space(1)))
 #define LAS __attribute__((address_space(3)))
@@ -606,15 +655,17 @@
 enum Phase { PH_PRO = 0, PH_F1GU, PH_F1D, PH_WIN, PH_MIDA, PH_MIDB, PH_NSA, PH_GLU, PH_WOUT, PH_F2GU, PH_F2D, NPH };
 
 template <class MAP>
-__device__ __forceinline__ void transpose_item(const float* W, int ldw, bf16_t* WT, int ldt, int k0, int n0, const MAP& srccol, LAS float* scr, int lane, const float* rowscale = nullptr) {
+__device__ __forceinline__ void transpose_load(const float* W, int ldw, int k0, int n0, const MAP& srccol, int lane, const float* rowscale, f32x4 (&v)[8]) {
     const int n4 = (lane & 7) * 4, sc = srccol(n0 + n4), kr = lane >> 3;
-    f32x4 v[8];
 #pragma unroll
     for (int i = 0; i < 8; ++i) v[i] = sc >= 0 ? *(const f32x4*)(W + (size_t)(k0 + kr + 8 * i) * ldw + sc) : (f32x4){0.f, 0.f, 0.f, 0.f};
     if (rowscale) {
 #pragma unroll
         for (int i = 0; i < 8; ++i) v[i] = v[i] * rowscale[k0 + kr + 8 * i];
     }
+}
+__device__ __forceinline__ void transpose_store(const f32x4 (&v)[8], bf16_t* WT, int ldt, int k0, int n0, LAS float* scr, int lane) {
+    const int n4 = (lane & 7) * 4, kr = lane >> 3;
 #pragma unroll
     for (int i = 0; i < 8; ++i) { LAS float* d = scr + (kr + 8 * i) * 33 + n4; d[0] = v[i][0]; d[1] = v[i][1]; d[2] = v[i][2]; d[3] = v[i][3]; }
     LDS_WAIT(); asm volatile("" ::: "memory");
@@ -624,6 +675,12 @@
         v4u o; o.x = pk2(s[0 * 33], s[1 * 33]); o.y = pk2(s[2 * 33], s[3 * 33]); o.z = pk2(s[4 * 33], s[5 * 33]); o.w = pk2(s[6 * 33], s[7 * 33]);
         *(GAS v4u*)(WT + (size_t)(n0 + n) * ldt + k0 + 8 * c) = o; }
     LDS_WAIT(); asm volatile("" ::: "memory");
+}
+template <class MAP>
+__device__ __forceinline__ void transpose_item(const float* W, int ldw, bf16_t* WT, int ldt, int k0, int n0, const MAP& srccol, LAS float* scr, int lane, const float* rowscale = nullptr) {
+    f32x4 v[8];
+    transpose_load(W, ldw, k0, n0, srccol, lane, rowscale, v);
+    transpose_store(v, WT, ldt, k0, n0, scr, lane);
 }
 __device__ __forceinline__ void prep_row2(const float* x0, const float* x1, const float* g, bf16_t* o0, bf16_t* o1, float* q0, float* q1, int lane) {
     const GAS f32x4* xa = (const GAS f32x4*)x0 + lane; const GAS f32x4* xb = (const GAS f32x4*)x1 + lane; (void)g;
@@ -655,6 +712,9 @@
 __device__ __forceinline__ Cplx cmul(Cplx a, Cplx b) { return Cplx{a.r * b.r - a.i * b.i, a.r * b.i + a.i * b.r}; }
 __device__ __forceinline__ Cplx apow(double lr, double li, double step, double e) { const double m = exp(lr * step * e), ang = li * step * e; return Cplx{m * cos(ang), m * sin(ang)}; }
 
+struct CplxF { float r, i; };
+__device__ __forceinline__ CplxF cmulf(CplxF a, CplxF b) { return CplxF{a.r * b.r - a.i * b.i, a.r * b.i + a.i * b.r}; }
+__device__ __forceinline__ CplxF apowf(double lr, double li, double step, double e) { const float m = expf((float)(lr * step * e)), ang = (float)(li * step * e); float sn, cs; sincosf(ang, &sn, &cs); return CplxF{m * cs, m * sn}; }
 __device__ __forceinline__ void ssm_weights_task(const Args& a, int g, int i, int lane, LAS float* scr) {
     unsigned char* ws = a.ws;
     const int p = lane;
@@ -662,15 +722,16 @@
     const Cplx a1 = apow(lr, li, step, 1.0);
     const double den = lr * lr + li * li;
     const Cplx coef{((a1.r - 1.0) * lr + a1.i * li) / den, (a1.i * lr - (a1.r - 1.0) * li) / den};
-    const Cplx ab = apow(lr, li, step, (double)(63 - i)), ac = apow(lr, li, step, (double)i), ad = apow(lr, li, step, (double)(i + 1));
+    const CplxF ab = apowf(lr, li, step, (double)(63 - i)), ac = apowf(lr, li, step, (double)i), ad = apowf(lr, li, step, (double)(i + 1));
+    const CplxF coeff{(float)coef.r, (float)coef.i};
     float zr[16], zi[16];
     bf16_t* w1s = (bf16_t*)(ws + WS_W1S) + ((size_t)g * 128) * 1024;
     {
         unsigned pr[8], pi[8];
 #pragma unroll
-        for (int c = 0; c < 16; ++c) { const Cplx bb = cmul(coef, Cplx{(double)a.in[21][(g * 64 + p) * 16 + c], (double)a.in[22][(g * 64 + p) * 16 + c]});
-            const Cplx zb = cmul(ab, bb), zc = cmul(ac, bb); zr[c] = (float)zc.r; zi[c] = (float)zc.i;
-            const unsigned br = f2bf((float)zb.r), bi = f2bf((float)zb.i);
+        for (int c = 0; c < 16; ++c) { const CplxF bb = cmulf(coeff, CplxF{a.in[21][(g * 64 + p) * 16 + c], a.in[22][(g * 64 + p) * 16 + c]});
+            const CplxF zb = cmulf(ab, bb), zc = cmulf(ac, bb); zr[c] = zc.r; zi[c] = zc.i;
+            const unsigned br = f2bf(zb.r), bi = f2bf(zb.i);
             if (c & 1) { pr[c >> 1] |= br << 16; pi[c >> 1] |= bi << 16; } else { pr[c >> 1] = br; pi[c >> 1] = bi; } }
         v4u* dr = (v4u*)(w1s + (size_t)p * 1024 + i * 16); v4u* di = (v4u*)(w1s + (size_t)(64 + p) * 1024 + i * 16);
         dr[0] = (v4u){pr[0], pr[1], pr[2], pr[3]}; dr[1] = (v4u){pr[4], pr[5], pr[6], pr[7]};
@@ -682,16 +743,23 @@
     {
         const int co = lane >> 2, c4 = (lane & 3) * 4;
         f32x4 acc = {0.f, 0.f, 0.f, 0.f};
-        for (int pp = 0; pp < 64; ++pp) { const float cr = a.in[23][(g * 16 + co) * 64 + pp], cm = a.in[24][(g * 16 + co) * 64 + pp];
-            const f32x4 r4 = *(const LAS f32x4*)(scr + pp * 16 + c4), i4 = *(const LAS f32x4*)(scr + 1024 + pp * 16 + c4);
-            acc += r4 * cr - i4 * cm; }
+        const f32x4* crp = (const f32x4*)(a.in[23] + (g * 16 + co) * 64); const f32x4* cmp4 = (const f32x4*)(a.in[24] + (g * 16 + co) * 64);
+        f32x4 cr4[16], cm4[16];
+#pragma unroll
+        for (int q = 0; q < 16; ++q) { cr4[q] = crp[q]; cm4[q] = cmp4[q]; }
+#pragma unroll
+        for (int q = 0; q < 16; ++q)
+#pragma unroll
+            for (int j = 0; j < 4; ++j) { const int pp = 4 * q + j;
+                const f32x4 r4 = *(const LAS f32x4*)(scr + pp * 16 + c4), i4 = *(const LAS f32x4*)(scr + 1024 + pp * 16 + c4);
+                acc += r4 * cr4[q][j] - i4 * cm4[q][j]; }
         *(f32x4*)((float*)(ws + WS_KTAB) + (((size_t)g * 64 + i) * 16 + co) * 16 + c4) = acc;
     }
     LDS_WAIT(); asm volatile("" ::: "memory");
     bf16_t* wt = (bf16_t*)(ws + WS_WTOEP) + ((size_t)g * 1024 + i * 16) * ACAT_LD + 1024;
 #pragma unroll 4
-    for (int co = 0; co < 16; ++co) { const Cplx z = cmul(Cplx{(double)a.in[23][(g * 16 + co) * 64 + p], (double)a.in[24][(g * 16 + co) * 64 + p]}, ad);
-        wt[(size_t)co * ACAT_LD + p] = f2bf((float)z.r); wt[(size_t)co * ACAT_LD + 64 + p] = f2bf((float)(-z.i)); }
+    for (int co = 0; co < 16; ++co) { const CplxF z = cmulf(CplxF{a.in[23][(g * 16 + co) * 64 + p], a.in[24][(g * 16 + co) * 64 + p]}, ad);
+        wt[(size_t)co * ACAT_LD + p] = f2bf(z.r); wt[(size_t)co * ACAT_LD + 64 + p] = f2bf(-z.i); }
 }
 __device__ __forceinline__ void toep_row(unsigned char* ws, int row, int lane) {
     const int g = row >> 10, i = (row >> 4) & 63, co = row & 15, ip = lane;
@@ -702,6 +770,24 @@
         o0 = (v4u){pk2(k0[0], k0[1]), pk2(k0[2], k0[3]), pk2(k1[0], k1[1]), pk2(k1[2], k1[3])};
         o1 = (v4u){pk2(k2[0], k2[1]), pk2(k2[2], k2[3]), pk2(k3[0], k3[1]), pk2(k3[2], k3[3])}; }
     ((v4u*)dst)[0] = o0; ((v4u*)dst)[1] = o1;
+}
+__device__ __forceinline__ void toep_rows4(unsigned char* ws, int row0, int lane) {
+    const int g = row0 >> 10, i = (row0 >> 4) & 63, co0 = row0 & 15, ip = lane;
+    bf16_t* dst = (bf16_t*)(ws + WS_WTOEP) + (size_t)row0 * ACAT_LD + ip * 16;
+    f32x4 k[4][4];
+#pragma unroll
+    for (int r = 0; r < 4; ++r)
+#pragma unroll
+        for (int q = 0; q < 4; ++q) k[r][q] = (f32x4){0.f, 0.f, 0.f, 0.f};
+    if (ip <= i) { const f32x4* kp = (const f32x4*)((const float*)(ws + WS_KTAB) + (((size_t)g * 64 + (i - ip)) * 16 + co0) * 16);
+#pragma unroll
+        for (int r = 0; r < 4; ++r)
+#pragma unroll
+            for (int q = 0; q < 4; ++q) k[r][q] = kp[r * 4 + q]; }
+#pragma unroll
+    for (int r = 0; r < 4; ++r) {
+        ((v4u*)(dst + (size_t)r * ACAT_LD))[0] = (v4u){pk2(k[r][0][0], k[r][0][1]), pk2(k[r][0][2], k[r][0][3]), pk2(k[r][1][0], k[r][1][1]), pk2(k[r][1][2], k[r][1][3])};
+        ((v4u*)(dst + (size_t)r * ACAT_LD))[1] = (v4u){pk2(k[r][2][0], k[r][2][1]), pk2(k[r][2][2], k[r][2][3]), pk2(k[r][3][0], k[r][3][1]), pk2(k[r][3][2], k[r][3][3])}; }
 }
 __device__ __forceinline__ void ssm_carry_scan(const Args& a, int g, int pm, int tid) {
     if (tid >= 256) return;
@@ -917,19 +1003,19 @@
     bf16x8 qr[4];
 #pragma unroll
     for (int d0 = 0; d0 < 4; ++d0) qr[d0] = *(const bf16x8*)(Qw + (size_t)c.r32 * 64 + d0 * 16 + c.hi * 8);
-    { LAS bf16x8* qf = (LAS bf16x8*)(lds + L_QF + c.wid * 4096 + c.hi * 512 + c.r32 * 16);
-#pragma unroll
-      for (int d0 = 0; d0 < 4; ++d0) qf[d0 * 64] = qr[d0]; }
-    asm volatile("" :: "v"(qr[0]), "v"(qr[1]), "v"(qr[2]), "v"(qr[3]));
     const size_t bg = (size_t)b * NG + g;
+    const float gv0 = T_.g3[tok * 24 + h], gv1 = T_.g3[tok * 24 + 8 + h], gv2 = T_.g3[tok * 24 + 16 + h];
     {
         if (flags & 1) { prefetch_tile(c, T_.kcmp + bg * 256 * 64); prefetch_tile(c, T_.vcmp + bg * 256 * 64);
             prefetch_tile(c, T_.ks + (bg * SEQ + (size_t)qb * 64) * 64); prefetch_tile(c, T_.vs + (bg * SEQ + (size_t)qb * 64) * 64); }
         if (flags & 2) { prefetch_tile(c, T_.kw + (bg * SEQ + (size_t)qb * 64) * 64); prefetch_tile(c, T_.vw + (bg * SEQ + (size_t)qb * 64) * 64);
             if (qb >= 8) { prefetch_tile(c, T_.kw + (bg * SEQ + (size_t)(qb - 8) * 64) * 64); prefetch_tile(c, T_.vw + (bg * SEQ + (size_t)(qb - 8) * 64) * 64); } }
-        LAS float* gt = (LAS float*)(lds + L_GT) + c.wid * 192 + c.lane;
-        gt[0] = T_.g3[tok * 24 + h]; gt[64] = T_.g3[tok * 24 + 8 + h]; gt[128] = T_.g3[tok * 24 + 16 + h];
-    }
+    }
+    { LAS bf16x8* qf = (LAS bf16x8*)(lds + L_QF + c.wid * 4096 + c.hi * 512 + c.r32 * 16);
+#pragma unroll
+      for (int d0 = 0; d0 < 4; ++d0) qf[d0 * 64] = qr[d0]; }
+    { LAS float* gt = (LAS float*)(lds + L_GT) + c.wid * 192 + c.lane; gt[0] = gv0; gt[64] = gv1; gt[128] = gv2; }
+    asm volatile("" :: "v"(qr[0]), "v"(qr[1]), "v"(qr[2]), "v"(qr[3]), "v"(gv0), "v"(gv1), "v"(gv2));
     { LAS f32x4* z = (LAS f32x4*)(lds + L_OACC) + c.wid * 512 + c.lane;
 #pragma unroll
       for (int i = 0; i < 8; ++i) z[64 * i] = (f32x4){0.f, 0.f, 0.f, 0.f}; }
@@ -974,11 +1060,18 @@
         acc_scaled(o, c, ((LAS float*)(lds + L_GT))[c.wid * 192 + c.lane]);
         __syncthreads();
         {
+            const bf16_t* KS0 = T_.ks + bg * SEQ * 64; const bf16_t* VS0 = T_.vs + bg * SEQ * 64;
+            dma_k(c, KS0 + (size_t)qb * 4096, 0);
+            if (qb >= 1) dma_k(c, KS0 + (size_t)(qb - 1) * 4096, 1);
+            dma_v(c, VS0 + (size_t)qb * 4096, 0);
+        }
+        {
             int t2_ = tid; asm volatile("" : "+v"(t2_));
             const int tk = t2_ >> 3, jb = (t2_ & 7) * 8;
             unsigned sown[8]; int rank[8];
 #pragma unroll
             for (int k = 0; k < 8; ++k) { const int j = jb + k; sown[k] = imp[tk * 65 + j] + ((j == 0 || j == qb || j == qb - 1) ? 0x40000000u : 0u); rank[k] = 0; }
+            if (qb >= 16)
             for (int jp = 0; jp <= qb; ++jp) { const unsigned sp = imp[tk * 65 + jp] + ((jp == 0 || jp == qb || jp == qb - 1) ? 0x40000000u : 0u);
 #pragma unroll
                 for (int k = 0; k < 8; ++k) rank[k] += (sp > sown[k] || (sp == sown[k] && jp < jb + k)) ? 1 : 0; }
@@ -1030,9 +1123,11 @@
         int jc2 = tw ? TM_TOP(tw) : -1; if (jc2 >= 0) tw &= ~(1ull << jc2);
         int jc3 = tw ? TM_TOP(tw) : -1; if (jc3 >= 0) tw &= ~(1ull << jc3);
         int jc4 = tw ? TM_TOP(tw) : -1; if (jc4 >= 0) tw &= ~(1ull << jc4);
-        dma_k(c, KB + (size_t)jc0 * 4096, 0);
-        if (jc1 >= 0) dma_k(c, KB + (size_t)jc1 * 4096, 1);
-        dma_v(c, VB + (size_t)jc0 * 4096, 0);
+        if (!(sidx == 0 && (flags & 1) && jc0 == qb && jc1 == qb - 1)) {
+            dma_k(c, KB + (size_t)jc0 * 4096, 0);
+            if (jc1 >= 0) dma_k(c, KB + (size_t)jc1 * 4096, 1);
+            dma_v(c, VB + (size_t)jc0 * 4096, 0);
+        }
         if (jc2 >= 0) dma_k(c, KB + (size_t)jc2 * 4096, 2);
         NSA_WAITBAR();
         qk_first(sA0, sA1, c, 0, TL_RS(jc0) ? -st.m : -INFINITY, M_CAUSAL, ql);
@@ -1092,13 +1187,14 @@
     {
         const LAS float* oacc = (const LAS float*)(lds + L_OACC) + c.wid * 2048;
         const bool to_owin = !(flags & 1);
-        bf16_t* dstb = (to_owin ? T_.owin : T_.onsa) + ((size_t)b * SEQ + t0 + 32 * c.th) * 512 + h * 64;
+        const int ldo = to_owin ? 512 : K5_LD;
+        bf16_t* dstb = (to_owin ? T_.owin : T_.onsa) + ((size_t)b * SEQ + t0 + 32 * c.th) * ldo + h * 64;
         asm volatile("s_waitcnt lgkmcnt(0)" ::: "memory");
 #pragma unroll
         for (int i = 0; i < 4; ++i) { const int row = i * 8 + (c.lane >> 3), ch = c.lane & 7;
             f32x4 a = *(const LAS f32x4*)(oacc + row * 64 + ch * 8), b2 = *(const LAS f32x4*)(oacc + row * 64 + ch * 8 + 4);
             if (!(flags & 2)) { f32x4 wa, wb; epi::unpack8(*(const u32x4*)(T_.owin + ((size_t)b * SEQ + t0 + 32 * c.th + row) * 512 + h * 64 + ch * 8), wa, wb); a += wa; b2 += wb; }
-            *(u32x4*)(dstb + (size_t)row * 512 + ch * 8) = epi::pack8(a, b2); }
+            *(u32x4*)(dstb + (size_t)row * ldo + ch * 8) = epi::pack8(a, b2); }
     }
     __syncthreads();
 }
@@ -1136,18 +1232,35 @@
 constexpr int N_TMAT = 10;
 __device__ __forceinline__ bool tmat_early(int id) { return id == 0 || id == 2 || id == 4 || id == 8 || id == 9; }
 __device__ __forceinline__ int tmat_items(const TDesc& d) { return (d.K / 64) * (d.Nt / 32); }
+__device__ __forceinline__ int tmat_ldt(const TDesc& d) { return d.K == 512 ? K5_LD : d.K; }
 __device__ __forceinline__ void tmat_item(const Args& a, const TDesc& d, int r, LAS float* scr, int lane) {
     const int nblk = d.Nt / 32, kb = r / nblk, nb = r % nblk, n0 = 32 * nb;
     const float* W = (d.mapid == MAP_GU && ((n0 >> 7) & 1)) ? d.W2 : d.W;
     const int mapid = d.mapid;
-    transpose_item(W, d.ldw, (bf16_t*)(a.ws + d.off), d.K, 64 * kb, n0, [mapid](int n) { return map_col(mapid, n); }, scr, lane, d.gain);
+    transpose_item(W, d.ldw, (bf16_t*)(a.ws + d.off), tmat_ldt(d), 64 * kb, n0, [mapid](int n) { return map_col(mapid, n); }, scr, lane, d.gain);
 }
 constexpr int LATE_ITEMS = (DM / 64) * (2 * FF / 32) + (FF / 64) * (DM / 32) + (512 / 64) * (DM / 32) + (512 / 64) * (2048 / 32) + (DM / 64) * (DM / 32);
-__device__ __forceinline__ void late_item(const Args& a, int v, LAS float* scr, int lane) {
+__device__ __forceinline__ void late_find(const Args& a, int v, TDesc& d, int& r) {
     const int ids[5] = {1, 3, 5, 6, 7};
-    int base = 0;
-#pragma unroll
-    for (int q = 0; q < 5; ++q) { const TDesc d = tdesc(a, ids[q]); const int n = tmat_items(d); if (v < base + n) { tmat_item(a, d, v - base, scr, lane); return; } base += n; }
+    int base = 0; d = tdesc(a, ids[0]); r = 0;
+#pragma unroll
+    for (int q = 0; q < 5; ++q) { const TDesc t = tdesc(a, ids[q]); const int n = tmat_items(t); if (v >= base && v < base + n) { d = t; r = v - base; } base += n; }
+}
+__device__ __forceinline__ void late_load(const TDesc& d, int r, int lane, f32x4 (&v)[8]) {
+    const int nblk = d.Nt / 32, kb = r / nblk, nb = r % nblk, n0 = 32 * nb;
+    const float* W = (d.mapid == MAP_GU && ((n0 >> 7) & 1)) ? d.W2 : d.W;
+    const int mapid = d.mapid;
+    transpose_load(W, d.ldw, 64 * kb, n0, [mapid](int n) { return map_col(mapid, n); }, lane, d.gain, v);
+}
+__device__ __forceinline__ void late_store(const Args& a, const TDesc& d, int r, LAS float* scr, int lane, const f32x4 (&v)[8]) {
+    const int nblk = d.Nt / 32, kb = r / nblk, nb = r % nblk;
+    transpose_store(v, (bf16_t*)(a.ws + d.off), tmat_ldt(d), 64 * kb, 32 * nb, scr, lane);
+}
+__device__ __forceinline__ void late_item2(const Args& a, int v0, int v1, LAS float* scr, int lane) {
+    TDesc d0, d1; int r0, r1; late_find(a, v0, d0, r0); late_find(a, v1, d1, r1);
+    f32x4 x0[8], x1[8];
+    late_load(d0, r0, lane, x0); late_load(d1, r1, lane, x1);
+    late_store(a, d0, r0, scr, lane, x0); late_store(a, d1, r1, scr, lane, x1);
 }
 __device__ __forceinline__ void p0_prologue(Frame& F, const Args& a) {
     LAS float* scr = (LAS float*)(F.lds + RING_OFF + F.wave * 16384);
@@ -1169,7 +1282,12 @@
     for (int wt = gw; wt < SSM_G * 64; wt += NGW) ssm_weights_task(a, wt >> 6, wt & 63, F.lane, scr);
     for (int wt = gw; wt < 64; wt += NGW) { const int kv = wt >> 5, kc = (wt >> 2) & 7, n = (wt & 3) * 64 + F.lane;
         const float* pos = a.in[kv ? 12 : 11]; const float* w1 = a.in[kv ? 15 : 13]; float acc = 0.f;
-        for (int k = kc * 256; k < kc * 256 + 256; ++k) acc += pos[k] * w1[(size_t)k * 256 + n];
+        for (int k0 = kc * 256; k0 < kc * 256 + 256; k0 += 16) {
+            float wv[16], pv[16];
+#pragma unroll
+            for (int j = 0; j < 16; ++j) { wv[j] = w1[(size_t)(k0 + j) * 256 + n]; pv[j] = pos[k0 + j]; }
+#pragma unroll
+            for (int j = 0; j < 16; ++j) acc += pv[j] * wv[j]; }
         ((float*)(ws + WS_MISC))[(kv * 8 + kc) * 256 + n] = acc; }
 }
 
@@ -1234,7 +1352,7 @@
     } SEAM(PH_F1GU);
 
     if (IN(PH_F1D)) {
-        pg8::Gemm g{act, (const bf16_t*)(ws + WS_W1D), FF, FF, FF, 0, 0}; pg8::StaticOrder S; S.init(T, DM, F.G, (int)blockIdx.x);
+        pg8::Gemm g{act, (const bf16_t*)(ws + WS_W1D), ACT_LD, FF, FF, 0, 0}; pg8::StaticOrder S; S.init(T, DM, F.G, (int)blockIdx.x);
         epi::EpiResid<true, false> E{nullptr, xn, nullptr, 0.5f, xn, ssq};
         pg8::gemm_phase<epi::EpiResid<true, false>, pg8::StaticOrder, PG8_ALIGN, PG8_SP2>(F.lds + RING_OFF, g, S, E);
     } SEAM(PH_F1D);
@@ -1243,19 +1361,27 @@
         pg8::Gemm g{xn, (const bf16_t*)(ws + WS_WIN), DM, DM, DM, 0, 0}; pg8::StaticOrder S; S.init(T, 4096, F.G, (int)blockIdx.x);
         epi::EpiWin E; E.ssq = ssq; E.q = (bf16_t*)(ws + WS_Q); E.ks = (bf16_t*)(ws + WS_KS); E.vs = (bf16_t*)(ws + WS_VS); E.kw = (bf16_t*)(ws + WS_KW); E.vw = (bf16_t*)(ws + WS_VW);
         E.kcr = (bf16_t*)(ws + WS_KCR); E.vcr = (bf16_t*)(ws + WS_VCR); E.acat = (bf16_t*)(ws + WS_ACAT); E.sgn = (bf16_t*)(ws + WS_SGN); E.sgs = (bf16_t*)(ws + WS_SGS); E.g3 = (float*)(ws + WS_G3);
-        E.q_norm = args.in[7]; E.k_norm_slc = args.in[9]; E.k_norm_win = args.in[10]; E.rs_tab = (LAS float*)(F.lds + RING_BYTES); E.cached_pm = -1;
+        E.gains = (LAS float*)(F.lds + RING_BYTES + 16384); E.rs_tab = (LAS float*)(F.lds + RING_BYTES); E.cached_pm = -1;
+        if (F.tid < 192) E.gains[F.tid] = (F.tid < 64 ? args.in[7] : F.tid < 128 ? args.in[9] : args.in[10])[F.tid & 63];
+        __syncthreads();
         pg8::gemm_phase<epi::EpiWin, pg8::StaticOrder, PG8_ALIGN, PG8_SP2>(F.lds + RING_OFF, g, S, E);
     } SEAM(PH_WIN);
 
     if (IN(PH_MIDA)) {
         const int vcu = F.vcu;
         {
-            const int cu = (vcu & 7) == 0 ? (vcu >> 3) : -1;
-            pg8::Gemm g{(const bf16_t*)(ws + WS_KCR), (const bf16_t*)(ws + WS_WC1K), 1024, 2048, 2048, WS_VCR - WS_KCR, WS_WC1V - WS_WC1K};
+#if defined(REP_MIDA)
+            const int cu = ((vcu & 1) == 0 && !(args.pad & 32)) ? (vcu >> 3) : -1, ks = (vcu & 7) >> 1;
+#else
+            const int cu = (vcu & 1) == 0 ? (vcu >> 3) : -1, ks = (vcu & 7) >> 1;
+#endif
+            unsigned* cnt = (unsigned*)(F.ctl + CW_CMP);
+            pg8::Gemm g{(const bf16_t*)(ws + WS_KCR) + ks * 512, (const bf16_t*)(ws + WS_WC1K) + ks * 512, 1024, 2048, 512, WS_VCR - WS_KCR, WS_WC1V - WS_WC1K};
             pg8::GroupOrder S; S.init(16, 1, 2, F.G, cu);
-            epi::EpiCmp1 E{(bf16_t*)(ws + WS_HID), (const float*)(ws + WS_MISC)};
-            pg8::gemm_phase<epi::EpiCmp1, pg8::GroupOrder, false, PG8_SP2>(F.lds + RING_OFF, g, S, E);
-            if (cu >= 0) {
+            epi::EpiCmp1S E{(bf16_t*)(ws + WS_HID), (const float*)(ws + WS_MISC), (float*)(ws + WS_CPART), cnt, ks};
+            pg8::gemm_phase<epi::EpiCmp1S, pg8::GroupOrder, false, PG8_SP2>(F.lds + RING_OFF, g, S, E);
+            if (cu >= 0 && ks != 0) { if (F.tid == 0) __hip_atomic_fetch_add(cnt + 16 * cu, 1u, RLX_AGENT); }
+            if (cu >= 0 && ks == 0) {
                 SELF_HANDOFF();
                 const int pg = cu >> 4, pm = cu & 15, r0 = pm * 256 + F.wave * 32;
                 cmp_l2_wave((const bf16_t*)(ws + WS_HID) + ((size_t)pg * 4096 + r0) * 256, args.in[pg ? 16 : 14], pg ? nullptr : args.in[8],
@@ -1263,7 +1389,11 @@
             }
         }
         {
+#if defined(REP_MIDA)
+            const int cu = ((vcu & 3) == 1 && !(args.pad & 64)) ? (vcu >> 2) : -1;
+#else
             const int cu = (vcu & 3) == 1 ? (vcu >> 2) : -1;
+#endif
             pg8::Gemm g{(const bf16_t*)(ws + WS_ACAT), (const bf16_t*)(ws + WS_W1S), ACAT_LD, 1024, 1024, (size_t)512 * ACAT_LD * 2, (size_t)128 * 1024 * 2};
             pg8::GroupOrder S; S.init(2, 1, SSM_G, F.G, cu);
             epi::EpiSst E{(float*)(ws + WS_SST)};
@@ -1276,10 +1406,21 @@
         {
             unsigned* ctr = (unsigned*)(F.ctl + CW_TOEP);
             LAS float* scr = (LAS float*)(F.lds + RING_OFF + F.wave * 16384);
-            for (;;) { int v = 0; if (F.lane == 0) v = (int)__hip_atomic_fetch_add(ctr, 1u, RLX_AGENT); v = __builtin_amdgcn_readfirstlane(v);
-                if (v >= LATE_ITEMS + SSM_G * 128) break;
-                if (v < LATE_ITEMS) late_item(args, v, scr, F.lane);
-                else { const int r0 = (v - LATE_ITEMS) * 8; for (int r = 0; r < 8; ++r) toep_row(ws, r0 + r, F.lane); } }
+            volatile LAS int* qs = (volatile LAS int*)(F.lds + RING_BYTES);
+            constexpr int LATE_CH = LATE_ITEMS / 16, TOEP_CH = SSM_G * 1024 / 32;
+            static_assert(LATE_ITEMS % 16 == 0, "late items come in chunks of 16");
+            if (F.tid == 0) qs[0] = (int)__hip_atomic_fetch_add(ctr, 1u, RLX_AGENT);
+            __syncthreads();
+            int cur = qs[0];
+            for (int it = 0; cur < LATE_CH + TOEP_CH; ++it) {
+                int nxt = 0;
+                if (F.tid == 0) nxt = (int)__hip_atomic_fetch_add(ctr, 1u, RLX_AGENT);
+                if (cur < LATE_CH) late_item2(args, cur * 16 + F.wave, cur * 16 + 8 + F.wave, scr, F.lane);
+                else toep_rows4(ws, ((cur - LATE_CH) * 8 + F.wave) * 4, F.lane);
+                if (F.tid == 0) qs[(it + 1) & 1] = nxt;
+                __syncthreads();
+                cur = qs[(it + 1) & 1];
+            }
         }
     } SEAM(PH_MIDA);
 
@@ -1289,7 +1430,7 @@
             pg8::Unit u0;
             (void)u0;
             pg8::Gemm g{(const bf16_t*)(ws + WS_ACAT), (const bf16_t*)(ws + WS_WTOEP), ACAT_LD, ACAT_LD, ACAT_LD, (size_t)512 * ACAT_LD * 2, (size_t)1024 * ACAT_LD * 2};
-            epi::EpiSsmOut E{(const bf16_t*)(ws + WS_ACAT), args.in[25], ((bf16_t*)out + (size_t)T * 512)};
+            epi::EpiSsmOut E{(const bf16_t*)(ws + WS_ACAT), args.in[25], ((bf16_t*)out + (size_t)T * K5_LD)};
             pg8::gemm_phase<epi::EpiSsmOut, pg8::GroupOrder, false, PG8_SP2>(F.lds + RING_OFF, g, S, E);
         }
         if (args.pad & 3) {
@@ -1300,22 +1441,24 @@
                 AT.bounded_slc = C2 * 64.f * gq * gks < 24.f; AT.bounded_win = C2 * 64.f * gq * gkw < 24.f;
             }
             const int bgi = F.vcu >> 4, sidx = F.vcu & 15;
+            if (F.wave >= 4) __builtin_amdgcn_s_setprio(1);
             for (int i = 0; i < 4; ++i) { const int qb = (i == 0) ? sidx : (i == 1) ? 31 - sidx : (i == 2) ? 32 + sidx : 63 - sidx;
 
 #if defined(PROBE_ATT)
                 if (args.pad & 16) nsa::unit<PROBE_ATT>(AT, F.lds + RING_OFF, bgi >> 1, bgi & 1, qb, args.pad & 3); else
 #endif
                 nsa::unit<0>(AT, F.lds + RING_OFF, bgi >> 1, bgi & 1, qb, args.pad & 3); }
+            __builtin_amdgcn_s_setprio(0);
         }
     } SEAM(PH_MIDB);
 
     if (IN(PH_NSA)) {
         pg8::StaticOrder S; S.init(T, DM, F.G, (int)blockIdx.x);
-        { pg8::Gemm g{((const bf16_t*)out), (const bf16_t*)(ws + WS_WNSA), 512, 512, 512, 0, 0};
+        { pg8::Gemm g{((const bf16_t*)out), (const bf16_t*)(ws + WS_WNSA), K5_LD, K5_LD, 512, 0, 0};
           epi::EpiNsa E{(const bf16_t*)(ws + WS_SGN), (bf16_t*)(ws + WS_M1)};
           pg8::gemm_phase<epi::EpiNsa, pg8::StaticOrder, PG8_ALIGN, PG8_SP2>(F.lds + RING_OFF, g, S, E); }
         SELF_HANDOFF();
-        { pg8::Gemm g{((const bf16_t*)out + (size_t)T * 512), (const bf16_t*)(ws + WS_WGLU), 512, 512, 512, 0, 0}; pg8::SplitOrder L{S};
+        { pg8::Gemm g{((const bf16_t*)out + (size_t)T * K5_LD), (const bf16_t*)(ws + WS_WGLU), K5_LD, K5_LD, 512, 0, 0}; pg8::SplitOrder L{S};
           epi::EpiGlu E{(const bf16_t*)(ws + WS_SGS), (const bf16_t*)(ws + WS_M1), (bf16_t*)(ws + WS_MERGED)};
           pg8::gemm_phase<epi::EpiGlu, pg8::SplitOrder, PG8_ALIGN, PG8_SP2>(F.lds + RING_OFF, g, L, E); }
     } SEAM(PH_NSA);
@@ -1333,7 +1476,7 @@
     } SEAM(PH_F2GU);
 
     if (IN(PH_F2D)) {
-        pg8::Gemm g{act, (const bf16_t*)(ws + WS_W2D), FF, FF, FF, 0, 0}; pg8::StaticOrder S; S.init(T, DM, F.G, (int)blockIdx.x);
+        pg8::Gemm g{act, (const bf16_t*)(ws + WS_W2D), ACT_LD, FF, FF, 0, 0}; pg8::StaticOrder S; S.init(T, DM, F.G, (int)blockIdx.x);
         epi::EpiResid<true, true> E{nullptr, xn, out, 0.5f, nullptr, nullptr};
         pg8::gemm_phase<epi::EpiResid<true, true>, pg8::StaticOrder, PG8_ALIGN, PG8_SP2>(F.lds + RING_OFF, g, S, E);
     }
@@ -1715,6 +1858,8 @@
         launch_mega(a, ph, ph + 1, 0, grid, stream);
         if (ph == PH_MIDB) launch_mega(a, ph, ph + 1, 0, grid, stream, PROBE_MIDB == 1 ? 4 : PROBE_MIDB == 2 ? 3 : PROBE_MIDB == 3 ? 2 : PROBE_MIDB == 5 ? 7 : 1);
     }
+#elif defined(REP_MIDA)
+    for (int ph = 0; ph < NPH; ++ph) { launch_mega(a, ph, ph + 1, 0, grid, stream); if (ph == PH_MIDA) { if (REP_MIDA >= 3) (void)hipMemsetAsync(ws + WS_CTL, 0, CTL_ZERO_BYTES, stream); launch_mega(a, ph, ph + 1, 0, grid, stream, 7 | (REP_MIDA == 1 ? 32 : REP_MIDA == 2 ? 64 : REP_MIDA == 4 ? 96 : 0)); } }
 #elif defined(PROBE_F1D)
     for (int ph = 0; ph < NPH; ++ph) { launch_mega(a, ph, ph + 1, 0, grid, stream); if (ph == PH_F1D) launch_mega(a, ph, ph + 1, 0, grid, stream, 7 | 8); }
 #elif defined(REP_PHASE)
```

Result: faster. 1.856 ms (median of 2 runs) (-5.2%).
